# Kernel tuning notes

Hardware: AMD Instinct MI355X
Metric: run time of the kernel (lower is better)

The kernel has to match this reference:

```python
import math
import jax, jax.numpy as jnp
from jax import lax
import numpy as np

D_MODEL = 4096
BATCH = 2
SEQ = 4096
DEPTH = 1

MIX_WIDTH = D_MODEL
ML_HEADS = 8
ML_DV = MIX_WIDTH // 2 // ML_HEADS
ML_DQK = ML_DV // 2
ML_WIDTH = ML_HEADS * ML_DV
ML_QK_WIDTH = ML_HEADS * ML_DQK
ML_CHUNK = 64
ML_CONV = 4
NSA_HEADS = 16
NSA_HD = (MIX_WIDTH - ML_WIDTH) // NSA_HEADS
NSA_GROUPS = 4
NSA_HPG = NSA_HEADS // NSA_GROUPS
NSA_WIDTH = NSA_HEADS * NSA_HD
NSA_KV_WIDTH = NSA_GROUPS * NSA_HD
CMP_STRIDE = 16
CMP_LEN = 2 * CMP_STRIDE
CMP_HIDDEN = 2 * NSA_HD
SEL_LEN = 64
SEL_TOPK = 16
SEL_QBLOCK = 64
WIN = 512
WIN_QBLOCK = 128
N_BRANCH = 3
REL_BUCKETS = 32
REL_MAX_DIST = 128
PLE_DIM = 256
EPS = 1e-6
NEG_INF = -1e30
FORCE_SCORE = 1e4
IN_SPLITS = (ML_QK_WIDTH, ML_QK_WIDTH, ML_WIDTH, ML_WIDTH, ML_WIDTH, ML_HEADS, ML_HEADS,
             NSA_WIDTH, NSA_KV_WIDTH, NSA_KV_WIDTH, NSA_KV_WIDTH, NSA_KV_WIDTH,
             NSA_KV_WIDTH, NSA_KV_WIDTH, NSA_HEADS * N_BRANCH, NSA_WIDTH)
IN_WIDTH = sum(IN_SPLITS)


def _split(u, widths):
    offs = np.cumsum(widths)[:-1].tolist()
    return jnp.split(u, offs, axis=-1)


def _rmsnorm(x, w):
    xf = x.astype(jnp.float32)
    y = xf * lax.rsqrt(jnp.mean(xf * xf, axis=-1, keepdims=True) + EPS)
    return (y * w.astype(jnp.float32)).astype(x.dtype)


def _causal_conv(x, w):
    K, S = w.shape[0], x.shape[1]
    xp = jnp.pad(x, ((0, 0), (K - 1, 0), (0, 0)))
    return sum(xp[:, j:j + S] * w[j] for j in range(K))


def _rel_bucket(dist):
    n = jnp.maximum(dist, 0)
    max_exact = REL_BUCKETS // 2
    nf = jnp.maximum(n, 1).astype(jnp.float32)
    large = max_exact + (jnp.log(nf / max_exact) / math.log(REL_MAX_DIST / max_exact)
                         * (REL_BUCKETS - max_exact)).astype(jnp.int32)
    large = jnp.minimum(large, REL_BUCKETS - 1)
    return jnp.where(n < max_exact, n, large)


def _masked_softmax(scores, mask):
    s = jnp.where(mask, scores, NEG_INF)
    return jnp.where(mask, jax.nn.softmax(s, axis=-1), 0.0)


def _mlstm(q, k, v, log_i, log_f):
    B, S, NH, _ = q.shape
    nc = S // ML_CHUNK

    def to_chunks(a):
        a = a.astype(jnp.float32).reshape((B, nc, ML_CHUNK) + a.shape[2:])
        return jnp.swapaxes(jnp.moveaxis(a, 1, 0), 2, 3)

    tril = jnp.tril(jnp.ones((ML_CHUNK, ML_CHUNK), dtype=bool))

    def step(carry, xs):
        C, n, m = carry
        qc, kc, vc, li, lf = xs
        b = jnp.cumsum(lf, axis=-1)
        D = jnp.where(tril, b[..., :, None] - b[..., None, :] + li[..., None, :], -jnp.inf)
        a = b + m[..., None]
        m_t = jnp.maximum(a, jnp.max(D, axis=-1))
        Dw = jnp.exp(D - m_t[..., None])
        inter = jnp.exp(a - m_t)
        sc = jnp.einsum('bhtd,bhsd->bhts', qc, kc) * Dw
        num = inter[..., None] * jnp.einsum('bhtd,bhdv->bhtv', qc, C) + jnp.einsum('bhts,bhsv->bhtv', sc, vc)
        den = inter * jnp.einsum('bhtd,bhd->bht', qc, n) + jnp.sum(sc, axis=-1)
        h = num / jnp.maximum(jnp.abs(den), jnp.exp(-m_t))[..., None]
        bL = b[..., -1]
        w = bL[..., None] - b + li
        m_new = jnp.maximum(bL + m, jnp.max(w, axis=-1))
        wk = jnp.exp(w - m_new[..., None])
        decay = jnp.exp(bL + m - m_new)
        C_new = decay[..., None, None] * C + jnp.einsum('bhs,bhsd,bhsv->bhdv', wk, kc, vc)
        n_new = decay[..., None] * n + jnp.einsum('bhs,bhsd->bhd', wk, kc)
        return (C_new, n_new, m_new), h

    init = (jnp.zeros((B, NH, ML_DQK, ML_DV), jnp.float32),
            jnp.zeros((B, NH, ML_DQK), jnp.float32),
            jnp.zeros((B, NH), jnp.float32))
    _, h = lax.scan(step, init, (to_chunks(q), to_chunks(k), to_chunks(v),
                                 to_chunks(log_i), to_chunks(log_f)))
    h = jnp.moveaxis(jnp.swapaxes(h, 2, 3), 0, 1)
    return h.reshape(B, S, NH, ML_DV)


def _compress(x, pe, w1, w2):
    B, S, G, hd = x.shape
    seg = x.reshape(B, S // CMP_STRIDE, CMP_STRIDE, G, hd)
    blk = jnp.concatenate([seg[:, :-1], seg[:, 1:]], axis=2) + pe[:, None, :]
    blk = jnp.moveaxis(blk, 2, 3).reshape(B, -1, G, CMP_LEN * hd)
    return jax.nn.silu(blk @ w1) @ w2


def _nsa(q, kc, vc, ks, vs, kwin, vwin, g, q_norm_w, k_norm_w,
         pe_k, pe_v, k_w1, k_w2, v_w1, v_w2, rel_bias):
    B, S = q.shape[:2]
    G, Hg, hd = NSA_GROUPS, NSA_HPG, NSA_HD
    scale = hd ** -0.5
    t = jnp.arange(S)
    qg = _rmsnorm(q.reshape(B, S, G, Hg, hd), q_norm_w)

    kcmp = _rmsnorm(_compress(kc.reshape(B, S, G, hd), pe_k, k_w1, k_w2), k_norm_w[0])
    vcmp = _compress(vc.reshape(B, S, G, hd), pe_v, v_w1, v_w2)
    n_cmp = S // CMP_STRIDE - 1
    cmp_start = jnp.arange(n_cmp) * CMP_STRIDE
    dist_c = t[:, None] - (cmp_start + CMP_LEN - 1)[None, :]
    bias_c = rel_bias[_rel_bucket(dist_c)].reshape(S, n_cmp, G, Hg).transpose(2, 3, 0, 1)
    sc = jnp.einsum('bsghd,bcgd->bghsc', qg, kcmp).astype(jnp.float32) * scale + bias_c.astype(jnp.float32)
    p_c = _masked_softmax(sc, dist_c >= 0)
    o_c = jnp.einsum('bghsc,bcgd->bsghd', p_c.astype(vcmp.dtype), vcmp)

    n_sel = S // SEL_LEN
    sel_start = jnp.arange(n_sel) * SEL_LEN
    overlap = ((cmp_start[:, None] < sel_start[None, :] + SEL_LEN)
               & (cmp_start[:, None] + CMP_LEN > sel_start[None, :])).astype(jnp.float32)
    imp = jnp.einsum('bghsc,cn->bgsn', p_c, overlap)
    cur = (t // SEL_LEN)[:, None]
    blk_i = jnp.arange(n_sel)[None, :]
    forced = (blk_i == 0) | (blk_i == cur) | (blk_i == cur - 1)
    imp = jnp.where(forced, FORCE_SCORE, imp)
    imp = jnp.where(blk_i > cur, NEG_INF, imp)
    k_top = min(SEL_TOPK, n_sel)
    _, idx = lax.top_k(imp, k_top)

    ks_b = _rmsnorm(ks.reshape(B, n_sel, SEL_LEN, G, hd), k_norm_w[1]).transpose(0, 3, 1, 2, 4)
    vs_b = vs.reshape(B, n_sel, SEL_LEN, G, hd).transpose(0, 3, 1, 2, 4)
    nqb = S // SEL_QBLOCK
    q_blocks = jnp.moveaxis(qg.reshape(B, nqb, SEL_QBLOCK, G, Hg, hd), 1, 0)
    idx_blocks = idx.reshape(B, G, nqb, SEL_QBLOCK, k_top).transpose(2, 0, 1, 3, 4)
    t_blocks = t.reshape(nqb, SEL_QBLOCK)
    tbl = rel_bias.reshape(REL_BUCKETS, G, Hg).transpose(1, 0, 2)
    bi = jnp.arange(B)[:, None, None, None]
    gi = jnp.arange(G)[None, :, None, None]
    n_keys = k_top * SEL_LEN

    def sel_block(args):
        qb, ib, tb = args
        kg = ks_b[bi, gi, ib].reshape(B, G, SEL_QBLOCK, n_keys, hd)
        vg = vs_b[bi, gi, ib].reshape(B, G, SEL_QBLOCK, n_keys, hd)
        pos = (ib[..., None] * SEL_LEN + jnp.arange(SEL_LEN)).reshape(B, G, SEL_QBLOCK, n_keys)
        dist = tb[:, None] - pos
        bias = jnp.moveaxis(tbl[gi, _rel_bucket(dist)], -1, 2)
        s = jnp.einsum('bqghd,bgqkd->bghqk', qb, kg).astype(jnp.float32) * scale + bias.astype(jnp.float32)
        pr = _masked_softmax(s, (dist >= 0)[:, :, None])
        return jnp.einsum('bghqk,bgqkd->bqghd', pr.astype(vg.dtype), vg)

    o_s = lax.map(sel_block, (q_blocks, idx_blocks, t_blocks))
    o_s = jnp.moveaxis(o_s, 0, 1).reshape(B, S, G, Hg, hd)

    nwb = S // WIN_QBLOCK
    n_back = WIN // WIN_QBLOCK

    def band(a):
        ap = jnp.pad(a, ((0, 0), (WIN, 0), (0, 0), (0, 0))).reshape(B, nwb + n_back, WIN_QBLOCK, G, hd)
        return jnp.concatenate([ap[:, j:j + nwb] for j in range(n_back + 1)], axis=2)

    kwb = band(_rmsnorm(kwin.reshape(B, S, G, hd), k_norm_w[2]))
    vwb = band(vwin.reshape(B, S, G, hd))
    qw = qg.reshape(B, nwb, WIN_QBLOCK, G, Hg, hd)
    kw_len = (n_back + 1) * WIN_QBLOCK
    qi = jnp.arange(WIN_QBLOCK)
    ki = jnp.arange(kw_len)
    dist_w = qi[:, None] + WIN - ki[None, :]
    k_abs = jnp.arange(nwb)[:, None, None] * WIN_QBLOCK - WIN + ki[None, None, :]
    mask_w = (dist_w >= 0) & (dist_w < WIN) & (k_abs >= 0)
    bias_w = rel_bias[_rel_bucket(dist_w)].reshape(WIN_QBLOCK, kw_len, G, Hg).transpose(2, 3, 0, 1)
    s = jnp.einsum('bnqghd,bnkgd->bnghqk', qw, kwb).astype(jnp.float32) * scale + bias_w.astype(jnp.float32)
    pr = _masked_softmax(s, mask_w[None, :, None, None])
    o_w = jnp.einsum('bnghqk,bnkgd->bnqghd', pr.astype(vwb.dtype), vwb).reshape(B, S, G, Hg, hd)

    gs = jax.nn.sigmoid(g.reshape(B, S, G, Hg, N_BRANCH))
    o = gs[..., 0:1] * o_c + gs[..., 1:2] * o_s + gs[..., 2:3] * o_w
    return o.reshape(B, S, NSA_WIDTH)


def setup_inputs(seed: int = 0) -> dict:
    key = jax.random.key(seed)
    ks = jax.random.split(key, 20)
    L = DEPTH

    def nrm(k, shape, s):
        return s * jax.random.normal(k, shape, jnp.float32)

    return {
        'x': nrm(ks[0], (BATCH, SEQ, D_MODEL), 1.0),
        'p': nrm(ks[1], (DEPTH, BATCH, SEQ, PLE_DIM), 1.0),
        'norm_w': 1.0 + nrm(ks[2], (L, D_MODEL), 0.05),
        'w_in': nrm(ks[3], (L, D_MODEL, IN_WIDTH), D_MODEL ** -0.5),
        'ml_conv_w': nrm(ks[4], (L, ML_CONV, 2 * ML_QK_WIDTH), ML_CONV ** -0.5),
        'ml_i_bias': nrm(ks[5], (L, ML_HEADS), 0.1),
        'ml_f_bias': 3.0 + nrm(ks[6], (L, ML_HEADS), 0.5),
        'ml_head_norm_w': 1.0 + nrm(ks[7], (L, ML_HEADS, ML_DV), 0.05),
        'nsa_q_norm_w': 1.0 + nrm(ks[8], (L, NSA_HD), 0.05),
        'nsa_k_norm_w': 1.0 + nrm(ks[9], (L, N_BRANCH, NSA_HD), 0.05),
        'cmp_pe_k': nrm(ks[10], (L, CMP_LEN, NSA_HD), 0.1),
        'cmp_pe_v': nrm(ks[11], (L, CMP_LEN, NSA_HD), 0.1),
        'cmp_k_w1': nrm(ks[12], (L, CMP_LEN * NSA_HD, CMP_HIDDEN), (CMP_LEN * NSA_HD) ** -0.5),
        'cmp_k_w2': nrm(ks[13], (L, CMP_HIDDEN, NSA_HD), CMP_HIDDEN ** -0.5),
        'cmp_v_w1': nrm(ks[14], (L, CMP_LEN * NSA_HD, CMP_HIDDEN), (CMP_LEN * NSA_HD) ** -0.5),
        'cmp_v_w2': nrm(ks[15], (L, CMP_HIDDEN, NSA_HD), CMP_HIDDEN ** -0.5),
        'rel_bias': nrm(ks[16], (REL_BUCKETS, NSA_HEADS), 0.5),
        'w_out': nrm(ks[17], (L, MIX_WIDTH, D_MODEL), MIX_WIDTH ** -0.5),
        'ple_proj': nrm(ks[18], (L, PLE_DIM, D_MODEL), PLE_DIM ** -0.5),
        'ple_gate': nrm(ks[19], (L, D_MODEL, D_MODEL), D_MODEL ** -0.5),
    }


def reference(x, p, norm_w, w_in, ml_conv_w, ml_i_bias, ml_f_bias, ml_head_norm_w,
              nsa_q_norm_w, nsa_k_norm_w, cmp_pe_k, cmp_pe_v, cmp_k_w1, cmp_k_w2,
              cmp_v_w1, cmp_v_w2, rel_bias, w_out, ple_proj, ple_gate):
    B, S, _ = x.shape
    for layer in range(DEPTH):
        h = _rmsnorm(x, norm_w[layer])
        u = h @ w_in[layer]
        (ml_q, ml_k, ml_v, ml_o, ml_z, ml_i, ml_f,
         ns_q, ns_kc, ns_vc, ns_ks, ns_vs, ns_kw, ns_vw, ns_g, ns_z) = _split(u, IN_SPLITS)

        qk = jax.nn.silu(_causal_conv(jnp.concatenate([ml_q, ml_k], axis=-1), ml_conv_w[layer]))
        mq, mk = jnp.split(qk, 2, axis=-1)
        mq = mq.reshape(B, S, ML_HEADS, ML_DQK)
        mk = mk.reshape(B, S, ML_HEADS, ML_DQK) * (ML_DQK ** -0.5)
        mv = ml_v.reshape(B, S, ML_HEADS, ML_DV)
        log_i = (ml_i + ml_i_bias[layer]).astype(jnp.float32)
        log_f = jax.nn.log_sigmoid((ml_f + ml_f_bias[layer]).astype(jnp.float32))
        hm = _rmsnorm(_mlstm(mq, mk, mv, log_i, log_f).astype(x.dtype), ml_head_norm_w[layer])
        y_ml = hm.reshape(B, S, ML_WIDTH) * jax.nn.sigmoid(ml_o) * jax.nn.silu(ml_z)

        y_ns = _nsa(ns_q, ns_kc, ns_vc, ns_ks, ns_vs, ns_kw, ns_vw, ns_g,
                    nsa_q_norm_w[layer], nsa_k_norm_w[layer], cmp_pe_k[layer], cmp_pe_v[layer],
                    cmp_k_w1[layer], cmp_k_w2[layer], cmp_v_w1[layer], cmp_v_w2[layer],
                    rel_bias) * jax.nn.silu(ns_z)

        x = x + jnp.concatenate([y_ml, y_ns], axis=-1) @ w_out[layer]
        x = x + jax.nn.sigmoid(x @ ple_gate[layer]) * (p[layer] @ ple_proj[layer])
    return x
```

## Files before the change

kernel.hip:

```cpp
#include <hip/hip_runtime.h>
#include <hip/hip_cooperative_groups.h>
#include <cstdio>
#include <cstdint>
namespace cg = cooperative_groups;

#define LAS __attribute__((address_space(3)))
typedef unsigned short bf16_t;
typedef short bf16x8 __attribute__((ext_vector_type(8)));
typedef short bf16x4 __attribute__((ext_vector_type(4)));
typedef float f32x4 __attribute__((ext_vector_type(4)));
typedef float f32x2 __attribute__((ext_vector_type(2)));
typedef unsigned u32x4 __attribute__((ext_vector_type(4)));
typedef unsigned u32x2 __attribute__((ext_vector_type(2)));

constexpr int DM = 4096, NB = 2, SEQ = 4096, MTOK = NB * SEQ;
constexpr int INW = 15424;
constexpr int UW = 12288;
constexpr int UQ = 0, UK = 1024, UO = 2048, UZ = 4096, UNQ = 6144, UKC = 8192, UVC = 8704, UKS = 9216, UKW = 9728, UNZ = 10240;
constexpr int WT_SMALL = 12288;
constexpr int WT_T = 12544;
constexpr int WT_ROWS = 15616;
constexpr int TV = 0, TVS = 2048, TVW = 2560, TROWS = 3072;
constexpr float EPS = 1e-6f;

__device__ __forceinline__ unsigned f2bf(float f) { unsigned u = __float_as_uint(f); return (u + 0x7fffu + ((u >> 16) & 1u)) >> 16; }
typedef __bf16 bf16x2v __attribute__((ext_vector_type(2)));
__device__ __forceinline__ unsigned pk2(float lo, float hi) { const f32x2 v = {lo, hi}; return __builtin_bit_cast(unsigned, __builtin_convertvector(v, bf16x2v)); }
__device__ __forceinline__ float bflo(unsigned w) { return __uint_as_float(w << 16); }
__device__ __forceinline__ float bfhi(unsigned w) { return __uint_as_float(w & 0xffff0000u); }
__device__ __forceinline__ float bf2f(bf16_t b) { return __uint_as_float(((unsigned)b) << 16); }
__device__ __forceinline__ float wave_sum(float v) {
#pragma unroll
    for (int o = 1; o < 64; o <<= 1) v += __shfl_xor(v, o);
    return v;
}
__device__ __forceinline__ int opaque_tid() { int t = threadIdx.x; asm volatile("" : "+v"(t)); return t; }
__device__ __forceinline__ LAS unsigned char* opq(LAS unsigned char* p) { unsigned v = (unsigned)(uintptr_t)p; asm volatile("" : "+s"(v)); return (LAS unsigned char*)(uintptr_t)v; }
#define DPP_F(v, ctrl) __builtin_bit_cast(float, __builtin_amdgcn_update_dpp(0, __builtin_bit_cast(int, (v)), (ctrl), 0xF, 0xF, true))
__device__ __forceinline__ float row16_sum(float v) { v += DPP_F(v, 0xB1); v += DPP_F(v, 0x4E); v += DPP_F(v, 0x141); v += DPP_F(v, 0x140); return v; }
__device__ __forceinline__ void swap16(float& a, float& b) { asm volatile("v_nop\n\tv_nop\n\tv_permlane16_swap_b32 %0, %1" : "+v"(a), "+v"(b)); }
__device__ __forceinline__ void swap32(float& a, float& b) { asm volatile("v_nop\n\tv_nop\n\tv_permlane32_swap_b32 %0, %1" : "+v"(a), "+v"(b)); }
__device__ __forceinline__ float xq_sum(float v) { float a = v, b = v; swap16(a, b); v = a + b; a = v; b = v; swap32(a, b); return a + b; }
__device__ __forceinline__ float xq_max(float v) { float a = v, b = v; swap16(a, b); v = fmaxf(a, b); a = v; b = v; swap32(a, b); return fmaxf(a, b); }
__device__ __forceinline__ float shfl_up_l(float v, int o, int lane_) { const int src = lane_ - o < 0 ? lane_ : lane_ - o; return __builtin_bit_cast(float, __builtin_amdgcn_ds_bpermute(src << 2, __builtin_bit_cast(int, v))); }
__device__ __forceinline__ float row16_max(float v) { v = fmaxf(v, DPP_F(v, 0xB1)); v = fmaxf(v, DPP_F(v, 0x4E)); v = fmaxf(v, DPP_F(v, 0x141)); v = fmaxf(v, DPP_F(v, 0x140)); return v; }
__device__ __forceinline__ float wave_max(float v) { return xq_max(row16_max(v)); }
__device__ __forceinline__ float sigmoidf_(float x) { return __builtin_amdgcn_rcpf(1.f + __expf(-x)); }
__device__ __forceinline__ float siluf_(float x) { return x * __builtin_amdgcn_rcpf(1.f + __expf(-x)); }

__device__ __forceinline__ unsigned pk_fp8x4(float a, float b, float c, float d) {
    int p = 0; p = __builtin_amdgcn_cvt_pk_fp8_f32(a, b, p, false); p = __builtin_amdgcn_cvt_pk_fp8_f32(c, d, p, true); return (unsigned)p;
}
__device__ __forceinline__ int w8_row(int dr) { return (dr >= 6144 && dr < 12288) ? dr - 6144 : (dr >= 14592 ? 6144 + (dr - 14592) : -1); }
__device__ __forceinline__ int wt_row(int c) {
    int r;
    if (c < 2048) r = c;
    else if (c < 4096) r = WT_T + TV + (c - 2048);
    else if (c < 6144) r = UO + (c - 4096);
    else if (c < 8192) r = UZ + (c - 6144);
    else if (c < 8208) r = WT_SMALL + (c - 8192);
    else if (c < 10256) r = UNQ + (c - 8208);
    else if (c < 11280) r = UKC + (c - 10256);
    else if (c < 11792) r = UKS + (c - 11280);
    else if (c < 12304) r = WT_T + TVS + (c - 11792);
    else if (c < 12816) r = UKW + (c - 12304);
    else if (c < 13328) r = WT_T + TVW + (c - 12816);
    else if (c < 13376) r = WT_SMALL + 16 + (c - 13328);
    else r = UNZ + (c - 13376);
    return r;
}

namespace pg8 {
constexpr int BM = 256, BK = 64, HALF = 128, HTB = HALF * BK * 2, STAGE_BYTES = 8 * HTB, NXCD = 8, WGM = 8;
__host__ __device__ __forceinline__ int lds_byte(int r, int c) { const int st = (r >> 4) * 2 + (c >> 5), rr = r & 15, cc = c & 31, ob = rr * 64 + cc * 2; return st * 1024 + (ob ^ (((ob >> 9) & 1) << 5)); }
__host__ __device__ __forceinline__ void stage_rc(int b, int& R, int& C) { const int st = b / 1024, sb = b % 1024, swz = sb ^ (((sb >> 9) & 1) << 5); R = (st >> 1) * 16 + swz / 64; C = (st & 1) * 32 + (swz % 64) / 2; }
__host__ __device__ __forceinline__ int perm32(int rho) { const int n = rho >> 4, i = rho & 15; return 8 * (i >> 2) + 4 * n + (i & 3); }

struct Unit { const char* a; const char* b; int pm, pn, kind; };

__device__ __forceinline__ void tile_order(int L, int nM, int nN, int& pm, int& pn) {
    const int nwg = nM * nN; int wgid = L;
    { const int q = nwg / NXCD, r = nwg % NXCD, xcd = wgid % NXCD, off = wgid / NXCD; wgid = (xcd < r ? xcd * (q + 1) : r * (q + 1) + (xcd - r) * q) + off; }
    const int nig = WGM * nN, gid = wgid / nig, fm = gid * WGM, gsz = (nM - fm) < WGM ? (nM - fm) : WGM;
    pm = fm + ((wgid % nig) % gsz); pn = (wgid % nig) / gsz;
}
struct Sched2 {
    const char* a0; const char* b0; int nM0, nN0, kind0;
    const char* a1; const char* b1; int nM1, nN1, kind1;
    int K, G, c;
    __device__ __forceinline__ bool next(int i, Unit& u) const {
        const long L = (long)i * G + c; const int n0 = nM0 * nN0, n1 = nM1 * nN1; const size_t tstep = (size_t)BM * K * 2;
        if (L < n0) { int pm, pn; tile_order((int)L, nM0, nN0, pm, pn); u.pm = pm; u.pn = pn; u.kind = kind0; u.a = a0 + (size_t)pm * tstep; u.b = b0 + (size_t)pn * tstep; return true; }
        if (L < n0 + n1) { int pm, pn; tile_order((int)(L - n0), nM1, nN1, pm, pn); u.pm = pm; u.pn = pn; u.kind = kind1; u.a = a1 + (size_t)pm * tstep; u.b = b1 + (size_t)pn * tstep; return true; }
        return false;
    }
};

struct SchedG1B {
    const char* hb; const char* wt; int G, c;
    __device__ __forceinline__ bool next(int i, Unit& u) const {
        const int L = i * G + c; const size_t tstep = (size_t)BM * 4096 * 2; int pm, pn;
        if (L < 768) { tile_order(L, 32, 24, pm, pn); u.kind = 0; u.pm = pm; u.pn = pn; u.a = hb + (size_t)pm * tstep; u.b = wt + (size_t)pn * tstep; return true; }
        if (L < 800) { pm = L - 768; u.kind = 0; u.pm = pm; u.pn = 48; u.a = hb + (size_t)pm * tstep; u.b = wt + (size_t)48 * tstep; return true; }
        if (L < 1056) { tile_order(L - 800, 8, 32, pm, pn); u.kind = 1; u.pm = pm; u.pn = pn; u.a = wt + (size_t)(49 + pm) * tstep; u.b = hb + (size_t)pn * tstep; return true; }
        return false;
    }
};
struct SchedG1F {
    const char* hb8; const char* w8; int G, c;
    __device__ __forceinline__ bool next(int i, Unit& u) const {
        int M;
        if (G == 256) { int h = i; if (c < 32) h += 2;
            if (h == 0) M = c - 32; else if (h == 1) M = 224 + (c - 32); else if (h == 2) M = 448 + c; else if (h == 3 && c < 192) M = 704 + c; else return false; }
        else { M = i * G + c; if (M >= 896) return false; }
        const size_t tstep = (size_t)BM * 4096; int pm, pn;
        if (M < 768) { tile_order(M, 32, 24, pm, pn); u.kind = 0; u.pm = pm; u.pn = 24 + pn; u.a = hb8 + (size_t)pm * tstep; u.b = w8 + (size_t)pn * tstep; }
        else { tile_order(M - 768, 4, 32, pm, pn); u.kind = 1; u.pm = 8 + pm; u.pn = pn; u.a = w8 + (size_t)(24 + pm) * tstep; u.b = hb8 + (size_t)pn * tstep; }
        return true;
    }
};

__device__ __forceinline__ unsigned cvt_pk_bf16(float lo, float hi) { return pk2(lo, hi); }

__device__ __forceinline__ const char* uniform_ptr(const char* p) {
    const unsigned long long v = (unsigned long long)p;
    const unsigned lo = __builtin_amdgcn_readfirstlane((unsigned)v), hi = __builtin_amdgcn_readfirstlane((unsigned)(v >> 32));
    return (const char*)(((unsigned long long)hi << 32) | lo);
}
typedef int i32x8 __attribute__((ext_vector_type(8)));
typedef int i32x4v __attribute__((ext_vector_type(4)));
__device__ __forceinline__ i32x8 cat8(bf16x8 a, bf16x8 b) { const i32x4v x = __builtin_bit_cast(i32x4v, a), y = __builtin_bit_cast(i32x4v, b); return (i32x8){x[0], x[1], x[2], x[3], y[0], y[1], y[2], y[3]}; }
template <class Epi, class Sched, bool FP8 = false>
__device__ __forceinline__ void gemm_phase(LAS unsigned char* lds, const int K, const Sched& S, const Epi& E) {
    const int tid = opaque_tid(), wid = __builtin_amdgcn_readfirstlane(tid >> 6), lane = tid & 63, wr = wid >> 2, wc = wid & 3, fr = lane & 15, fq = lane >> 4;
    const int nt = K / BK;
    unsigned voffA[2], voffB[2];
#pragma unroll
    for (int i = 0; i < 2; ++i) { int R, C; stage_rc(tid * 16 + i * 8192, R, C); const int Rb = (R & ~31) + perm32(R & 31);
        voffA[i] = (unsigned)(R * K + C) * 2u; voffB[i] = (unsigned)(Rb * K + C) * 2u; }
    const size_t kstep = (size_t)(BK * 2);
    const size_t hstep = (size_t)HALF * K * 2;
    const unsigned ldsw = (unsigned)wid * 1024u;
    const int aoff = lds_byte(wr * 64 + fr, fq * 8), boff = lds_byte(wc * 32 + fr, fq * 8);
#define PG8_SA(b, h) (((b) * 2 + (h)) * HTB)
#define PG8_SB(b, h) ((4 + (b) * 2 + (h)) * HTB)
#define PG8_VOFF(i_, isB_) ([&]() -> unsigned { int R_, C_; stage_rc((opaque_tid()) * 16 + (i_) * 8192, R_, C_); if (isB_) R_ = (R_ & ~31) + perm32(R_ & 31); return (unsigned)(R_ * K + C_) * 2u; }())
#define PG8_STAGE(bufoff, gbase, voff) do { _Pragma("unroll") for (int _i = 0; _i < 2; ++_i) { \
        unsigned vo_ = (voff)[_i]; if constexpr (FP8) { vo_ = (voff)[0]; asm volatile("" : "+v"(vo_)); vo_ += (unsigned)_i * (unsigned)(64 * K * 2); }     \
        __builtin_amdgcn_global_load_lds((const unsigned*)((const char*)(gbase) + vo_), (LAS unsigned*)(lds + (bufoff) + ldsw + _i * 8192), 16, 0, 0); } } while (0)
#define PG8_LDA(dst, b, h) do { if constexpr (FP8) { _Pragma("unroll") for (int m = 0; m < 4; ++m) { const i32x4v lo_ = *(const LAS i32x4v*)(lds + PG8_SA(b, h) + aoff + m * 2048), hi_ = *(const LAS i32x4v*)(lds + PG8_SA(b, h) + aoff + m * 2048 + 1024); \
            dst##8[m] = __builtin_shufflevector(lo_, hi_, 0, 1, 2, 3, 4, 5, 6, 7); } } \
        else { _Pragma("unroll") for (int m = 0; m < 4; ++m) _Pragma("unroll") for (int k = 0; k < 2; ++k) dst[m][k] = *(const LAS bf16x8*)(lds + PG8_SA(b, h) + aoff + m * 2048 + k * 1024); } } while (0)
#define PG8_LDB(dst, b, h) do { if constexpr (FP8) { _Pragma("unroll") for (int n = 0; n < 2; ++n) { const i32x4v lo_ = *(const LAS i32x4v*)(lds + PG8_SB(b, h) + boff + n * 2048), hi_ = *(const LAS i32x4v*)(lds + PG8_SB(b, h) + boff + n * 2048 + 1024); \
            dst##8[n] = __builtin_shufflevector(lo_, hi_, 0, 1, 2, 3, 4, 5, 6, 7); } } \
        else { _Pragma("unroll") for (int n = 0; n < 2; ++n) _Pragma("unroll") for (int k = 0; k < 2; ++k) dst[n][k] = *(const LAS bf16x8*)(lds + PG8_SB(b, h) + boff + n * 2048 + k * 1024); } } while (0)
#define PG8_MMA(ai, bj, At, Bt) do { __builtin_amdgcn_s_setprio(1); _Pragma("unroll") for (int m = 0; m < 4; ++m) _Pragma("unroll") for (int n = 0; n < 2; ++n) { \
        if constexpr (FP8) acc[ai][bj][m][n] = __builtin_amdgcn_mfma_scale_f32_16x16x128_f8f6f4(Bt##8[n], At##8[m], acc[ai][bj][m][n], 0, 0, 0, 121, 0, 127); \
        else { _Pragma("unroll") for (int k = 0; k < 2; ++k) acc[ai][bj][m][n] = __builtin_amdgcn_mfma_f32_16x16x32_bf16(Bt[n][k], At[m][k], acc[ai][bj][m][n], 0, 0, 0); } } \
        __builtin_amdgcn_s_setprio(0); } while (0)
#define PG8_WAIT_V(n) asm volatile("s_waitcnt vmcnt(" #n ")" ::: "memory")
#define PG8_WAIT_L(n) asm volatile("s_waitcnt lgkmcnt(" #n ")" ::: "memory")
#define PG8_BAR __builtin_amdgcn_s_barrier()
#define PG8_SCHED __builtin_amdgcn_sched_barrier(0)
    Unit cur, nxt; int ui = 0;
    if (!S.next(0, cur)) return;
    f32x4 acc[2][2][4][2];
#pragma unroll
    for (int a = 0; a < 2; ++a)
#pragma unroll
        for (int b = 0; b < 2; ++b)
#pragma unroll
            for (int m = 0; m < 4; ++m)
#pragma unroll
                for (int n = 0; n < 2; ++n) acc[a][b][m][n] = (f32x4){0.f, 0.f, 0.f, 0.f};
    bf16x8 At[4][2], B0[2][2], B1[2][2];
    i32x8 At8[4], B08[2], B18[2];
    const char* cA = cur.a; const char* cB = cur.b;
    PG8_STAGE(PG8_SB(0, 0), cB, voffB); PG8_STAGE(PG8_SB(0, 1), cB + hstep, voffB); PG8_STAGE(PG8_SA(0, 0), cA, voffA); PG8_STAGE(PG8_SA(0, 1), cA + hstep, voffA);
    if (wr == 1) PG8_BAR;
    PG8_WAIT_V(2); PG8_BAR;
    PG8_STAGE(PG8_SB(1, 0), cB + kstep, voffB); PG8_STAGE(PG8_SA(1, 0), cA + kstep, voffA); PG8_STAGE(PG8_SB(1, 1), cB + hstep + kstep, voffB);
    PG8_WAIT_V(6); PG8_BAR;
    for (;;) {
        const bool has_next = S.next(ui + 1, nxt);
        const char* nA = has_next ? nxt.a : cA; const char* nB = has_next ? nxt.b : cB;
        for (int t = 0; t < nt; t += 2) {
            const bool last = (t == nt - 2);
            const char* a1 = uniform_ptr(cA + (size_t)(t + 1) * kstep);
            const char* a2 = uniform_ptr(last ? nA : cA + (size_t)(t + 2) * kstep); const char* b2 = uniform_ptr(last ? nB : cB + (size_t)(t + 2) * kstep);
            const char* a3 = uniform_ptr(a2 + kstep); const char* b3 = uniform_ptr(b2 + kstep);
            PG8_LDB(B0, 0, 0); PG8_LDB(B1, 0, 1); PG8_SCHED; PG8_LDA(At, 0, 0); PG8_STAGE(PG8_SA(1, 1), a1 + hstep, voffA);
            PG8_WAIT_V(8); PG8_WAIT_L(0); PG8_BAR; PG8_MMA(0, 0, At, B0); PG8_MMA(0, 1, At, B1); PG8_BAR; PG8_SCHED;
            PG8_LDA(At, 0, 1); PG8_STAGE(PG8_SB(0, 0), b2, voffB); PG8_STAGE(PG8_SB(0, 1), b2 + hstep, voffB); PG8_STAGE(PG8_SA(0, 0), a2, voffA);
            PG8_WAIT_V(8); PG8_WAIT_L(0); PG8_BAR; PG8_MMA(1, 0, At, B0); PG8_MMA(1, 1, At, B1); PG8_BAR; PG8_SCHED;
            PG8_LDB(B0, 1, 0); PG8_LDB(B1, 1, 1); PG8_SCHED; PG8_LDA(At, 1, 0); PG8_STAGE(PG8_SA(0, 1), a2 + hstep, voffA);
            PG8_WAIT_V(8); PG8_WAIT_L(0); PG8_BAR; PG8_MMA(0, 0, At, B0); PG8_MMA(0, 1, At, B1); PG8_BAR; PG8_SCHED;
            PG8_LDA(At, 1, 1); PG8_STAGE(PG8_SB(1, 0), b3, voffB); PG8_STAGE(PG8_SB(1, 1), b3 + hstep, voffB); PG8_STAGE(PG8_SA(1, 0), a3, voffA);
            PG8_WAIT_V(8); PG8_WAIT_L(0); PG8_BAR; PG8_MMA(1, 0, At, B0); PG8_MMA(1, 1, At, B1); PG8_BAR; PG8_SCHED;
        }
        if (wr == 0) PG8_BAR;
        E(acc, cur, wr, wc, fr, fq);
        if (!has_next) break;
#pragma unroll
        for (int a = 0; a < 2; ++a)
#pragma unroll
            for (int b = 0; b < 2; ++b)
#pragma unroll
                for (int m = 0; m < 4; ++m)
#pragma unroll
                    for (int n = 0; n < 2; ++n) acc[a][b][m][n] = (f32x4){0.f, 0.f, 0.f, 0.f};
        cur = nxt; cA = nA; cB = nB; ++ui;
        if (wr == 1) PG8_BAR;
    }
    PG8_WAIT_V(0);
    PG8_BAR;
#undef PG8_SA
#undef PG8_SB
#undef PG8_STAGE
#undef PG8_LDA
#undef PG8_LDB
#undef PG8_MMA
#undef PG8_WAIT_V
#undef PG8_WAIT_L
#undef PG8_BAR
#undef PG8_SCHED
}

struct UnitM { int pm, pn; };
struct SchedM {
    const char* a; const char* b; const char* a8; const char* b8; int nM, nN, G, c;
    __device__ __forceinline__ bool next(int i, UnitM& u) const {
        const long L = (long)i * G + c; if (L >= (long)nM * nN) return false;
        int pm, pn; tile_order((int)L, nM, nN, pm, pn); u.pm = __builtin_amdgcn_readfirstlane(pm); u.pn = __builtin_amdgcn_readfirstlane(pn); return true;
    }
};
template <class Epi>
__device__ __forceinline__ void gemm_phase_mixed(LAS unsigned char* lds, const SchedM& S, const Epi& E) {
    constexpr int NT1 = 32, NT = 48;
    const int tid = opaque_tid(), wid = __builtin_amdgcn_readfirstlane(tid >> 6), lane = tid & 63, wr = wid >> 2, wc = wid & 3, fr = lane & 15, fq = lane >> 4;
    unsigned voffA0, voffB0;
    { int R, C; stage_rc(tid * 16, R, C); const int Rb = (R & ~31) + perm32(R & 31); voffA0 = (unsigned)(R * 8192 + 2 * C); voffB0 = (unsigned)(Rb * 8192 + 2 * C); }
    const unsigned ldsw = (unsigned)wid * 1024u;
    const int aoff = lds_byte(wr * 64 + fr, fq * 8), boff = lds_byte(wc * 32 + fr, fq * 8);
#define MX_SA(b, h) (((b) * 2 + (h)) * HTB)
#define MX_SB(b, h) ((4 + (b) * 2 + (h)) * HTB)
#define MX_STAGE(bufoff, ISB, PX, tt, half, VOFF0, M) do { \
        const char* gb_ = uniform_ptr((M) ? ((ISB) ? S.b8 : S.a8) + (size_t)(PX) * (256 * 2048) + (size_t)((tt) - NT1) * 128 + (size_t)(half) * 128 * 2048 \
                                          : ((ISB) ? S.b : S.a) + (size_t)(PX) * (256 * 8192) + (size_t)(tt) * 128 + (size_t)(half) * 128 * 8192); \
        unsigned v0_ = (VOFF0); asm volatile("" : "+v"(v0_)); if (M) v0_ -= (v0_ >> 13) * 6144u; \
        _Pragma("unroll") for (int _i = 0; _i < 2; ++_i) { const unsigned vo_ = v0_ + (unsigned)_i * ((M) ? 64u * 2048u : 64u * 8192u); \
            __builtin_amdgcn_global_load_lds((const unsigned*)(gb_ + vo_), (LAS unsigned*)(lds + (bufoff) + ldsw + _i * 8192), 16, 0, 0); } } while (0)
#define MX_PIN(ai, bj) do { _Pragma("unroll") for (int m = 0; m < 4; ++m) _Pragma("unroll") for (int n = 0; n < 2; ++n) asm volatile("" : "+v"(acc[ai][bj][m][n])); } while (0)
#define MX_LDA0(b, h) do { _Pragma("unroll") for (int m = 0; m < 4; ++m) _Pragma("unroll") for (int k = 0; k < 2; ++k) At[m][k] = *(const LAS bf16x8*)(lds + MX_SA(b, h) + aoff + m * 2048 + k * 1024); } while (0)
#define MX_LDB0(dst, b, h) do { _Pragma("unroll") for (int n = 0; n < 2; ++n) _Pragma("unroll") for (int k = 0; k < 2; ++k) dst[n][k] = *(const LAS bf16x8*)(lds + MX_SB(b, h) + boff + n * 2048 + k * 1024); } while (0)
#define MX_MMA0(ai, bj, Bt) do { __builtin_amdgcn_s_setprio(1); _Pragma("unroll") for (int m = 0; m < 4; ++m) _Pragma("unroll") for (int n = 0; n < 2; ++n) _Pragma("unroll") for (int k = 0; k < 2; ++k) \
        acc[ai][bj][m][n] = __builtin_amdgcn_mfma_f32_16x16x32_bf16(Bt[n][k], At[m][k], acc[ai][bj][m][n], 0, 0, 0); MX_PIN(ai, bj); __builtin_amdgcn_s_setprio(0); } while (0)
#define MX_LDA1(b, h) do { _Pragma("unroll") for (int m = 0; m < 4; ++m) { const i32x4v lo_ = *(const LAS i32x4v*)(lds + MX_SA(b, h) + aoff + m * 2048), hi_ = *(const LAS i32x4v*)(lds + MX_SA(b, h) + aoff + m * 2048 + 1024); \
        At8[m] = __builtin_shufflevector(lo_, hi_, 0, 1, 2, 3, 4, 5, 6, 7); } } while (0)
#define MX_LDB1(dst, b, h) do { _Pragma("unroll") for (int n = 0; n < 2; ++n) { const i32x4v lo_ = *(const LAS i32x4v*)(lds + MX_SB(b, h) + boff + n * 2048), hi_ = *(const LAS i32x4v*)(lds + MX_SB(b, h) + boff + n * 2048 + 1024); \
        dst##8[n] = __builtin_shufflevector(lo_, hi_, 0, 1, 2, 3, 4, 5, 6, 7); } } while (0)
#define MX_MMA1(ai, bj, Bt) do { __builtin_amdgcn_s_setprio(1); _Pragma("unroll") for (int m = 0; m < 4; ++m) _Pragma("unroll") for (int n = 0; n < 2; ++n) \
        acc[ai][bj][m][n] = __builtin_amdgcn_mfma_scale_f32_16x16x128_f8f6f4(Bt##8[n], At8[m], acc[ai][bj][m][n], 0, 0, 0, 121, 0, 123); MX_PIN(ai, bj); __builtin_amdgcn_s_setprio(0); } while (0)
#define MX_WAIT_V(n) asm volatile("s_waitcnt vmcnt(" #n ")" ::: "memory")
#define MX_WAIT_L(n) asm volatile("s_waitcnt lgkmcnt(" #n ")" ::: "memory")
#define MX_BAR __builtin_amdgcn_s_barrier()
#define MX_SCHED __builtin_amdgcn_sched_barrier(0)
#define MX_BODY(F, G) do { \
        MX_LDB##F(B0, 0, 0); MX_LDB##F(B1, 0, 1); MX_SCHED; MX_LDA##F(0, 0); MX_STAGE(MX_SA(1, 1), 0, cur.pm, t + 1, 1, voffA0, F); \
        MX_WAIT_V(8); MX_WAIT_L(0); MX_BAR; MX_MMA##F(0, 0, B0); MX_MMA##F(0, 1, B1); MX_BAR; MX_SCHED; \
        MX_LDA##F(0, 1); MX_STAGE(MX_SB(0, 0), 1, xpn, i2, 0, voffB0, G); MX_STAGE(MX_SB(0, 1), 1, xpn, i2, 1, voffB0, G); MX_STAGE(MX_SA(0, 0), 0, xpm, i2, 0, voffA0, G); \
        MX_WAIT_V(8); MX_WAIT_L(0); MX_BAR; MX_MMA##F(1, 0, B0); MX_MMA##F(1, 1, B1); MX_BAR; MX_SCHED; \
        MX_LDB##F(B0, 1, 0); MX_LDB##F(B1, 1, 1); MX_SCHED; MX_LDA##F(1, 0); MX_STAGE(MX_SA(0, 1), 0, xpm, i2, 1, voffA0, G); \
        MX_WAIT_V(8); MX_WAIT_L(0); MX_BAR; MX_MMA##F(0, 0, B0); MX_MMA##F(0, 1, B1); MX_BAR; MX_SCHED; \
        MX_LDA##F(1, 1); MX_STAGE(MX_SB(1, 0), 1, xpn, i3, 0, voffB0, G); MX_STAGE(MX_SB(1, 1), 1, xpn, i3, 1, voffB0, G); MX_STAGE(MX_SA(1, 0), 0, xpm, i3, 0, voffA0, G); \
        MX_WAIT_V(8); MX_WAIT_L(0); MX_BAR; MX_MMA##F(1, 0, B0); MX_MMA##F(1, 1, B1); MX_BAR; MX_SCHED; } while (0)
    UnitM cur, nxt; int ui = 0;
    if (!S.next(0, cur)) return;
    f32x4 acc[2][2][4][2];
#pragma unroll
    for (int a = 0; a < 2; ++a)
#pragma unroll
        for (int b = 0; b < 2; ++b)
#pragma unroll
            for (int m = 0; m < 4; ++m)
#pragma unroll
                for (int n = 0; n < 2; ++n) acc[a][b][m][n] = (f32x4){0.f, 0.f, 0.f, 0.f};
    bf16x8 At[4][2], B0[2][2], B1[2][2];
    i32x8 At8[4], B08[2], B18[2];
    MX_STAGE(MX_SB(0, 0), 1, cur.pn, 0, 0, voffB0, 0); MX_STAGE(MX_SB(0, 1), 1, cur.pn, 0, 1, voffB0, 0); MX_STAGE(MX_SA(0, 0), 0, cur.pm, 0, 0, voffA0, 0); MX_STAGE(MX_SA(0, 1), 0, cur.pm, 0, 1, voffA0, 0);
    if (wr == 1) MX_BAR;
    MX_WAIT_V(2); MX_BAR;
    MX_STAGE(MX_SB(1, 0), 1, cur.pn, 1, 0, voffB0, 0); MX_STAGE(MX_SA(1, 0), 0, cur.pm, 1, 0, voffA0, 0); MX_STAGE(MX_SB(1, 1), 1, cur.pn, 1, 1, voffB0, 0);
    MX_WAIT_V(6); MX_BAR;
    for (;;) {
        const bool has_next = S.next(ui + 1, nxt);
        if (!has_next) nxt = cur;
// ... 150 lines not shown
        const int col0 = u.pn * 256 + wc * 32 + 8 * fq;
#pragma unroll
        for (int ai = 0; ai < 2; ++ai)
#pragma unroll
            for (int m = 0; m < 4; ++m) { bf16_t* rowp = base + (size_t)(row0 + ai * 128 + m * 16) * ldc + col0;
#pragma unroll
                for (int bj = 0; bj < 2; ++bj) { const f32x4 v0 = acc[ai][bj][m][0], v1 = acc[ai][bj][m][1];
                    u32x4 w; w.x = pg8::cvt_pk_bf16(v0[0], v0[1]); w.y = pg8::cvt_pk_bf16(v0[2], v0[3]); w.z = pg8::cvt_pk_bf16(v1[0], v1[1]); w.w = pg8::cvt_pk_bf16(v1[2], v1[3]);
                    *(u32x4*)(rowp + bj * 128) = w; } }
    }
};
struct EpiZ {
    float* Z;
    __device__ __forceinline__ void operator()(const f32x4 (&acc)[2][2][4][2], const pg8::Unit& u, int wr, int wc, int fr_, int fq_) const {
        const int lane_ = opaque_tid() & 63, fr = lane_ & 15, fq = lane_ >> 4; (void)fr_; (void)fq_;
        float* base = Z + ((size_t)u.pm * 256 + wr * 64 + fr) * 512 + (u.pn & 1) * 256 + wc * 32 + 8 * fq;
#pragma unroll
        for (int ai = 0; ai < 2; ++ai)
#pragma unroll
            for (int m = 0; m < 4; ++m)
#pragma unroll
                for (int bj = 0; bj < 2; ++bj) { float* rp = base + (size_t)(ai * 128 + m * 16) * 512 + bj * 128; *(f32x4*)rp = acc[ai][bj][m][0]; *(f32x4*)(rp + 4) = acc[ai][bj][m][1]; }
    }
};
struct EpiRes {
    const float* x; bf16_t* x1b;
    __device__ __forceinline__ void operator()(const f32x4 (&acc)[2][2][4][2], const pg8::Unit& u, int wr, int wc, int fr, int fq) const {
        const int row0 = u.pm * 256 + wr * 64 + fr, col0 = u.pn * 256 + wc * 32 + 8 * fq;
#pragma unroll
        for (int ai = 0; ai < 2; ++ai) {
            f32x4 xa[4][2][2];
#pragma unroll
            for (int m = 0; m < 4; ++m) { const size_t off = (size_t)(row0 + ai * 128 + m * 16) * DM + col0;
#pragma unroll
                for (int bj = 0; bj < 2; ++bj) { xa[m][bj][0] = *(const f32x4*)(x + off + bj * 128); xa[m][bj][1] = *(const f32x4*)(x + off + bj * 128 + 4); } }
            __builtin_amdgcn_sched_barrier(0);
#pragma unroll
            for (int m = 0; m < 4; ++m) { const size_t off = (size_t)(row0 + ai * 128 + m * 16) * DM + col0;
#pragma unroll
                for (int bj = 0; bj < 2; ++bj) { const f32x4 v0 = acc[ai][bj][m][0] + xa[m][bj][0], v1 = acc[ai][bj][m][1] + xa[m][bj][1];
                    u32x4 w; w.x = pk2(v0[0], v0[1]); w.y = pk2(v0[2], v0[3]); w.z = pk2(v1[0], v1[1]); w.w = pk2(v1[2], v1[3]);
                    *(u32x4*)(x1b + off + bj * 128) = w; } }
            __builtin_amdgcn_sched_barrier(0);
        }
    }
};
struct EpiGate {
    float* out; const bf16_t* x1b; const bf16_t* pe;
    __device__ __forceinline__ void operator()(const f32x4 (&acc)[2][2][4][2], const pg8::Unit& u, int wr, int wc, int fr, int fq) const {
        const int row0 = u.pm * 256 + wr * 64 + fr, col0 = u.pn * 256 + wc * 32 + 8 * fq;
#pragma unroll
        for (int ai = 0; ai < 2; ++ai) {
            u32x4 xw[4][2], pw[4][2];
#pragma unroll
            for (int m = 0; m < 4; ++m) { const size_t off = (size_t)(row0 + ai * 128 + m * 16) * DM + col0;
#pragma unroll
                for (int bj = 0; bj < 2; ++bj) { xw[m][bj] = *(const u32x4*)(x1b + off + bj * 128); pw[m][bj] = *(const u32x4*)(pe + off + bj * 128); } }
            __builtin_amdgcn_sched_barrier(0);
#pragma unroll
            for (int m = 0; m < 4; ++m) { const size_t off = (size_t)(row0 + ai * 128 + m * 16) * DM + col0;
#pragma unroll
                for (int bj = 0; bj < 2; ++bj) { const u32x4 xv = xw[m][bj], pv = pw[m][bj];
                    const f32x4 a0 = acc[ai][bj][m][0], a1 = acc[ai][bj][m][1];
                    f32x4 v0, v1;
                    v0[0] = bflo(xv.x) + sigmoidf_(a0[0]) * bflo(pv.x); v0[1] = bfhi(xv.x) + sigmoidf_(a0[1]) * bfhi(pv.x);
                    v0[2] = bflo(xv.y) + sigmoidf_(a0[2]) * bflo(pv.y); v0[3] = bfhi(xv.y) + sigmoidf_(a0[3]) * bfhi(pv.y);
                    v1[0] = bflo(xv.z) + sigmoidf_(a1[0]) * bflo(pv.z); v1[1] = bfhi(xv.z) + sigmoidf_(a1[1]) * bfhi(pv.z);
                    v1[2] = bflo(xv.w) + sigmoidf_(a1[2]) * bflo(pv.w); v1[3] = bfhi(xv.w) + sigmoidf_(a1[3]) * bfhi(pv.w);
                    *(f32x4*)(out + off + bj * 128) = v0; *(f32x4*)(out + off + bj * 128 + 4) = v1; } }
            __builtin_amdgcn_sched_barrier(0);
        }
    }
};

constexpr size_t MiB = 1u << 20;
constexpr size_t WS_CTL = 0;
constexpr size_t WS_HB = 1 * MiB;
constexpr size_t WS_WT = WS_HB + 64 * MiB;
constexpr size_t WS_WOT = WS_WT + 122 * MiB;
constexpr size_t WS_WGT = WS_WOT + 32 * MiB;
constexpr size_t WS_WPT = WS_WGT + 32 * MiB;
constexpr size_t WS_PB = WS_WPT + 2 * MiB;
constexpr size_t WS_W1K = WS_PB + 4 * MiB;
constexpr size_t WS_W1V = WS_W1K + 2 * MiB;
constexpr size_t WS_W2 = WS_W1V + 2 * MiB;
constexpr size_t WS_U = WS_W2 + 1 * MiB;
constexpr size_t WS_T = WS_U + 192 * MiB;
constexpr size_t WS_SMALL = WS_T + 48 * MiB;
constexpr size_t WS_PE = WS_SMALL + 2 * MiB;
constexpr size_t WS_DCT = WS_PE + 64 * MiB;
constexpr size_t WS_CT = WS_DCT + 64 * MiB;
constexpr size_t WS_MLS = WS_CT + 64 * MiB;
constexpr size_t WS_NSA = WS_MLS + 2 * MiB;
constexpr size_t WS_OC = WS_NSA + 2 * MiB;
constexpr size_t WS_OW = WS_OC + 32 * MiB;
constexpr size_t WS_HB8 = WS_OW + 32 * MiB;
constexpr size_t WS_W8 = WS_HB8 + 32 * MiB;
constexpr size_t WS_Y8 = WS_W8 + 28 * MiB;
constexpr size_t WS_WO8 = WS_Y8 + 16 * MiB;
constexpr size_t WS_Z = WS_WO8 + 8 * MiB;
constexpr size_t WS_CP = WS_Z + 8 * MiB;
constexpr size_t WS_END = WS_CP + 1 * MiB;

struct Params {
    const float *x, *p, *norm_w, *w_in, *conv_w, *i_bias, *f_bias, *hnorm_w, *qnorm_w, *knorm_w, *pe_k, *pe_v, *k_w1, *k_w2, *v_w1, *v_w2, *rel_bias, *w_out, *ple_proj, *ple_gate;
    float* out;
    unsigned char* ws;
    __device__ __forceinline__ unsigned* ctl() const { return (unsigned*)(ws + (WS_CTL)); }
    __device__ __forceinline__ bf16_t* hb() const { return (bf16_t*)(ws + (WS_HB)); }
    __device__ __forceinline__ bf16_t* Wt() const { return (bf16_t*)(ws + (WS_WT)); }
    __device__ __forceinline__ bf16_t* WoT() const { return (bf16_t*)(ws + (WS_WOT)); }
    __device__ __forceinline__ bf16_t* WgT() const { return (bf16_t*)(ws + (WS_WGT)); }
    __device__ __forceinline__ bf16_t* WpT() const { return (bf16_t*)(ws + (WS_WPT)); }
    __device__ __forceinline__ bf16_t* pb() const { return (bf16_t*)(ws + (WS_PB)); }
    __device__ __forceinline__ bf16_t* w1kT() const { return (bf16_t*)(ws + (WS_W1K)); }
    __device__ __forceinline__ bf16_t* w1vT() const { return (bf16_t*)(ws + (WS_W1V)); }
    __device__ __forceinline__ bf16_t* w2kT() const { return (bf16_t*)(ws + (WS_W2)); }
    __device__ __forceinline__ bf16_t* w2vT() const { return (bf16_t*)(ws + (WS_W2 + 65536)); }
    __device__ __forceinline__ bf16_t* U() const { return (bf16_t*)(ws + (WS_U)); }
    __device__ __forceinline__ bf16_t* T() const { return (bf16_t*)(ws + (WS_T)); }
    __device__ __forceinline__ float* small() const { return (float*)(ws + (WS_SMALL)); }
    __device__ __forceinline__ bf16_t* y() const { return (bf16_t*)(ws + (WS_HB)); }
    __device__ __forceinline__ bf16_t* x1b() const { return (bf16_t*)(ws + (WS_WT)); }
    __device__ __forceinline__ bf16_t* pe() const { return (bf16_t*)(ws + (WS_PE)); }
    __device__ __forceinline__ bf16_t* dCt() const { return (bf16_t*)(ws + (WS_DCT)); }
    __device__ __forceinline__ bf16_t* Ct() const { return (bf16_t*)(ws + (WS_CT)); }
    __device__ __forceinline__ float* dn() const { return (float*)(ws + (WS_MLS)); }
    __device__ __forceinline__ float* nst() const { return (float*)(ws + (WS_MLS + 4 * 131072)); }
    __device__ __forceinline__ float* cbL() const { return (float*)(ws + (WS_MLS + 4 * 262144)); }
    __device__ __forceinline__ float* cgmax() const { return (float*)(ws + (WS_MLS + 4 * 263168)); }
    __device__ __forceinline__ float* cm() const { return (float*)(ws + (WS_MLS + 4 * 264192)); }
    __device__ __forceinline__ float* mb() const { return (float*)(ws + (WS_MLS + 4 * 265216)); }
    __device__ __forceinline__ float* mg() const { return (float*)(ws + (WS_MLS + 4 * (265216 + 65536))); }
    __device__ __forceinline__ bf16_t* kcmp() const { return (bf16_t*)(ws + (WS_NSA)); }
    __device__ __forceinline__ bf16_t* vcmpT() const { return (bf16_t*)(ws + (WS_NSA + 524288)); }
    __device__ __forceinline__ unsigned long long* sel() const { return (unsigned long long*)(ws + (WS_NSA + 1048576)); }
    __device__ __forceinline__ unsigned long long* selu() const { return (unsigned long long*)(ws + (WS_NSA + 1048576 + 262144)); }
    __device__ __forceinline__ bf16_t* oc() const { return (bf16_t*)(ws + (WS_OC)); }
    __device__ __forceinline__ bf16_t* ow() const { return (bf16_t*)(ws + (WS_OW)); }
    __device__ __forceinline__ unsigned char* hb8() const { return (unsigned char*)(ws + (WS_HB8)); }
    __device__ __forceinline__ unsigned char* W8() const { return (unsigned char*)(ws + (WS_W8)); }
    __device__ __forceinline__ unsigned char* y8() const { return (unsigned char*)(ws + (WS_Y8)); }
    __device__ __forceinline__ unsigned char* Wo8() const { return (unsigned char*)(ws + (WS_WO8)); }
    __device__ __forceinline__ float* Z() const { return (float*)(ws + (WS_Z)); }
    __device__ __forceinline__ float* cpart() const { return (float*)(ws + (WS_CP)); }
};
__host__ __device__ inline void fill_params(Params& P, void* const* d_in, void* d_out, void* d_ws) {
    const float* const* in = (const float* const*)d_in;
    P.x = in[0]; P.p = in[1]; P.norm_w = in[2]; P.w_in = in[3]; P.conv_w = in[4]; P.i_bias = in[5]; P.f_bias = in[6]; P.hnorm_w = in[7]; P.qnorm_w = in[8]; P.knorm_w = in[9];
    P.pe_k = in[10]; P.pe_v = in[11]; P.k_w1 = in[12]; P.k_w2 = in[13]; P.v_w1 = in[14]; P.v_w2 = in[15]; P.rel_bias = in[16]; P.w_out = in[17]; P.ple_proj = in[18]; P.ple_gate = in[19];
    P.out = (float*)d_out; P.ws = (unsigned char*)d_ws;
}

__device__ __forceinline__ void p0_transpose_item(const float* W, int K, int N, bf16_t* WT, LAS float* scr, int item, int lane, bool remap, unsigned char* P8, const float* pev = nullptr, float* cp = nullptr) {
    const int nblk = N / 32, kb = item / nblk, nb = item % nblk, k0 = 64 * kb, n0 = 32 * nb;
#pragma unroll 8
    for (int i = 0; i < 32; ++i) { const int kk = 2 * i + (lane >> 5); scr[kk * 33 + (lane & 31)] = W[(size_t)(k0 + kk) * N + n0 + (lane & 31)]; }
    asm volatile("s_waitcnt lgkmcnt(0)" ::: "memory");
    if (pev != nullptr) {
        const int n = lane & 31, kh = lane >> 5; float s = 0.f;
#pragma unroll 8
        for (int kk = 0; kk < 32; ++kk) s += scr[(kh * 32 + kk) * 33 + n] * pev[k0 + kh * 32 + kk];
        s += __shfl_xor(s, 32);
        if (lane < 32) cp[(size_t)kb * N + n0 + n] = s;
    }
    const int c = lane & 7;
#pragma unroll
    for (int j = 0; j < 4; ++j) { const int n = (lane >> 3) + 8 * j; const LAS float* s = scr + (8 * c) * 33 + n;
        u32x4 o; o.x = pk2(s[0 * 33], s[1 * 33]); o.y = pk2(s[2 * 33], s[3 * 33]); o.z = pk2(s[4 * 33], s[5 * 33]); o.w = pk2(s[6 * 33], s[7 * 33]);
        const int dr = remap ? wt_row(n0 + n) : (n0 + n);
        int r8 = remap ? w8_row(dr) : -1; int kk8 = k0;
        if (!remap && P8 != nullptr && k0 >= 2048) { r8 = dr; kk8 = k0 - 2048; }
        const size_t pitch8 = remap ? 4096 : 2048;
        if (r8 < 0) *(u32x4*)(WT + (size_t)dr * K + k0 + 8 * c) = o;
        else { u32x2 q8; q8.x = pk_fp8x4(64.f * s[0 * 33], 64.f * s[1 * 33], 64.f * s[2 * 33], 64.f * s[3 * 33]); q8.y = pk_fp8x4(64.f * s[4 * 33], 64.f * s[5 * 33], 64.f * s[6 * 33], 64.f * s[7 * 33]);
               *(u32x2*)(P8 + (size_t)r8 * pitch8 + kk8 + 8 * c) = q8; } }
    asm volatile("s_waitcnt lgkmcnt(0)" ::: "memory");
}
__device__ __forceinline__ void p0_norm_row(const float* xrow, const float* w, bf16_t* orow, unsigned char* orow8, int lane) {
    const f32x4* xr = (const f32x4*)xrow + lane; const f32x4* wr = (const f32x4*)w + lane;
    f32x4 v[16]; float s = 0.f;
#pragma unroll
    for (int j = 0; j < 16; ++j) { v[j] = xr[64 * j]; s += (v[j][0] * v[j][0] + v[j][1] * v[j][1]) + (v[j][2] * v[j][2] + v[j][3] * v[j][3]); }
    const float rstd = 1.f / sqrtf(wave_sum(s) * (1.f / DM) + EPS);
    u32x2* o8 = (u32x2*)orow + lane;
#pragma unroll
    for (int j = 0; j < 16; ++j) { const f32x4 ww = wr[64 * j]; const float h0 = v[j][0] * rstd * ww[0], h1 = v[j][1] * rstd * ww[1], h2 = v[j][2] * rstd * ww[2], h3 = v[j][3] * rstd * ww[3];
        u32x2 o; o.x = pk2(h0, h1); o.y = pk2(h2, h3); o8[64 * j] = o;
        ((unsigned*)orow8)[lane + 64 * j] = pk_fp8x4(h0, h1, h2, h3); }
}
__device__ __forceinline__ void phase0(const Params& P, LAS unsigned char* lds_, int bid, int nblk) {
    LAS unsigned char* lds = opq(lds_);
    const int tid = opaque_tid(), lane = tid & 63, wave = tid >> 6;
    LAS float* scr = (LAS float*)(lds + wave * 8704);
    const int gw = bid * 8 + wave, NGW = nblk * 8;
    constexpr int I_IN = (DM / 64) * (INW / 32), I_SQ = (DM / 64) * (DM / 32), I_PP = (256 / 64) * (DM / 32), I_W1 = (DM / 64) * (256 / 32), I_W2 = (256 / 64) * (128 / 32);
    constexpr int NITEMS = I_IN + 2 * I_SQ + I_PP + 2 * I_W1 + 2 * I_W2;
    for (int it = gw; it < NITEMS; it += NGW) {
        int r = it;
        if (r < I_IN) { p0_transpose_item(P.w_in, DM, INW, P.Wt(), scr, r, lane, true, P.W8()); continue; } r -= I_IN;
        if (r < I_SQ) { p0_transpose_item(P.w_out, DM, DM, P.WoT(), scr, r, lane, false, P.Wo8()); continue; } r -= I_SQ;
        if (r < I_SQ) { p0_transpose_item(P.ple_gate, DM, DM, P.WgT(), scr, r, lane, false, nullptr); continue; } r -= I_SQ;
        if (r < I_PP) { p0_transpose_item(P.ple_proj, 256, DM, P.WpT(), scr, r, lane, false, nullptr); continue; } r -= I_PP;
        if (r < I_W1) { p0_transpose_item(P.k_w1, DM, 256, P.w1kT(), scr, r, lane, false, nullptr, P.pe_k, P.cpart()); continue; } r -= I_W1;
        if (r < I_W1) { p0_transpose_item(P.v_w1, DM, 256, P.w1vT(), scr, r, lane, false, nullptr, P.pe_v, P.cpart() + 64 * 256); continue; } r -= I_W1;
        if (r < I_W2) { p0_transpose_item(P.k_w2, 256, 128, P.w2kT(), scr, r, lane, false, nullptr); continue; } r -= I_W2;
        p0_transpose_item(P.v_w2, 256, 128, P.w2vT(), scr, r, lane, false, nullptr);
    }
    for (int m = gw; m < MTOK; m += NGW) p0_norm_row(P.x + (size_t)m * DM, P.norm_w, P.hb() + (size_t)m * DM, P.hb8() + (size_t)m * DM, lane);
    for (size_t i = (size_t)bid * 512 + tid; i < (size_t)MTOK * 256 / 8; i += (size_t)nblk * 512) {
        const f32x4 a = ((const f32x4*)P.p)[2 * i], b = ((const f32x4*)P.p)[2 * i + 1];
        u32x4 o; o.x = pk2(a[0], a[1]); o.y = pk2(a[2], a[3]); o.z = pk2(b[0], b[1]); o.w = pk2(b[2], b[3]); ((u32x4*)P.pb())[i] = o; }
    { u32x4* z = (u32x4*)(P.Wt() + (size_t)(WT_SMALL + 64) * DM); const size_t n = (size_t)(WT_T - WT_SMALL - 64) * DM / 8;
      for (size_t i = (size_t)bid * 512 + tid; i < n; i += (size_t)nblk * 512) z[i] = (u32x4){0u, 0u, 0u, 0u}; }
}

__device__ __forceinline__ void phase_gemm1(const Params& P, LAS unsigned char* lds, int bid, int nblk) {
    EpiStore E{P.U(), P.small(), P.T(), nullptr, 0};
    { pg8::SchedG1B S; S.hb = (const char*)P.hb(); S.wt = (const char*)P.Wt(); S.G = nblk; S.c = bid;
      pg8::gemm_phase<EpiStore, pg8::SchedG1B, false>(lds, DM, S, E); }
    { pg8::SchedG1F S; S.hb8 = (const char*)P.hb8(); S.w8 = (const char*)P.W8(); S.G = nblk; S.c = bid;
      pg8::gemm_phase<EpiStore, pg8::SchedG1F, true>(lds, DM / 2, S, E); }
}
__device__ __forceinline__ void phase_gemm_pe(const Params& P, LAS unsigned char* lds, int bid, int nblk) {
    if (bid < 0) return;
    pg8::Sched2 S; S.K = 256; S.G = nblk; S.c = bid;
    S.a0 = (const char*)P.pb(); S.b0 = (const char*)P.WpT(); S.nM0 = MTOK / 256; S.nN0 = DM / 256; S.kind0 = 2;
    S.a1 = nullptr; S.b1 = nullptr; S.nM1 = 0; S.nN1 = 0; S.kind1 = 2;
    EpiStore E{nullptr, nullptr, nullptr, P.pe(), DM};
    pg8::gemm_phase<EpiStore, pg8::Sched2>(lds, 256, S, E);
}
__device__ __forceinline__ void phase_gemm2(const Params& P, LAS unsigned char* lds, int bid, int nblk) {
    pg8::SchedM S; S.a = (const char*)P.y(); S.b = (const char*)P.WoT(); S.a8 = (const char*)P.y8(); S.b8 = (const char*)P.Wo8(); S.nM = MTOK / 256; S.nN = DM / 256; S.G = nblk; S.c = bid;
    EpiRes E{P.x, P.x1b()};
    pg8::gemm_phase_mixed<EpiRes>(lds, S, E);
}
__device__ __forceinline__ void phase_gemm3(const Params& P, LAS unsigned char* lds, int bid, int nblk) {
    pg8::Sched2 S; S.K = DM; S.G = nblk; S.c = bid;
    S.a0 = (const char*)P.x1b(); S.b0 = (const char*)P.WgT(); S.nM0 = MTOK / 256; S.nN0 = DM / 256; S.kind0 = 0;
    S.a1 = nullptr; S.b1 = nullptr; S.nM1 = 0; S.nN1 = 0; S.kind1 = 0;
    EpiGate E{P.out, P.x1b(), P.pe()};
    pg8::gemm_phase<EpiGate, pg8::Sched2>(lds, DM, S, E);
}

#define MFMA16(a, b, c) __builtin_amdgcn_mfma_f32_16x16x32_bf16((a), (b), (c), 0, 0, 0)
__device__ __forceinline__ bf16x8 mk_frag(u32x4 w) { return __builtin_bit_cast(bf16x8, w); }
__device__ __forceinline__ bf16x8 mk_frag2(u32x2 lo, u32x2 hi) { u32x4 w; w.x = lo.x; w.y = lo.y; w.z = hi.x; w.w = hi.y; return __builtin_bit_cast(bf16x8, w); }

struct ConvW { f32x4 w0[4], w1[4]; };
__device__ __forceinline__ void conv_load_w(const Params& P, int chan0, ConvW& cw) {
#pragma unroll
    for (int j = 0; j < 4; ++j) { cw.w0[j] = *(const f32x4*)(P.conv_w + j * 2048 + chan0); cw.w1[j] = *(const f32x4*)(P.conv_w + j * 2048 + chan0 + 4); }
}
__device__ __forceinline__ void conv_load_x(const Params& P, int b, int spos, int ucol0, u32x4 (&raw)[4]) {
#pragma unroll
    for (int j = 0; j < 4; ++j) { const int ts = spos - 3 + j, tc = ts < 0 ? 0 : ts; raw[j] = *(const u32x4*)(P.U() + (size_t)(b * SEQ + tc) * UW + ucol0); }
}
__device__ __forceinline__ void conv_apply(const ConvW& cw, const u32x4 (&raw)[4], int spos, float (&o)[8]) {
#pragma unroll
    for (int e = 0; e < 8; ++e) o[e] = 0.f;
#pragma unroll
    for (int j = 0; j < 4; ++j) {
        const float z = (spos - 3 + j) < 0 ? 0.f : 1.f;
        o[0] += z * cw.w0[j][0] * bflo(raw[j].x); o[1] += z * cw.w0[j][1] * bfhi(raw[j].x); o[2] += z * cw.w0[j][2] * bflo(raw[j].y); o[3] += z * cw.w0[j][3] * bfhi(raw[j].y);
        o[4] += z * cw.w1[j][0] * bflo(raw[j].z); o[5] += z * cw.w1[j][1] * bfhi(raw[j].z); o[6] += z * cw.w1[j][2] * bflo(raw[j].w); o[7] += z * cw.w1[j][3] * bfhi(raw[j].w);
    }
#pragma unroll
    for (int e = 0; e < 8; ++e) o[e] = siluf_(o[e]);
}

__device__ __forceinline__ void ml_step1(const Params& P, LAS unsigned char* lds_, int task) {
    LAS unsigned char* lds = opq(lds_);
    const int tid = opaque_tid(), lane = tid & 63, wave = tid >> 6, q4 = lane >> 4, l15 = lane & 15, half = wave >> 2, hw = wave & 3, ht = tid & 255;
    const int ch = 2 * task + half;
    const int bh = ch >> 6, c = ch & 63, b = bh >> 3, h = bh & 7, tok0 = b * SEQ + c * 64;
    LAS bf16_t* kT = (LAS bf16_t*)(lds + half * 18944);
    LAS float* wk = (LAS float*)(lds + half * 18944 + 18432);
    if (hw == 0) {
        const float fi = P.small()[(size_t)(tok0 + lane) * 64 + h] + P.i_bias[h];
        const float ff = P.small()[(size_t)(tok0 + lane) * 64 + 8 + h] + P.f_bias[h];
        const float lf = fminf(ff, 0.f) - log1pf(expf(-fabsf(ff)));
        float bc = lf;
#pragma unroll
        for (int o = 1; o < 64; o <<= 1) { const float v = shfl_up_l(bc, o, lane); if (lane >= o) bc += v; }
        const float g = fi - bc; const float gm = wave_max(g);
        const float bL = __builtin_bit_cast(float, __builtin_amdgcn_readlane(__builtin_bit_cast(int, bc), 63));
        wk[lane] = expf(g - gm);
        P.mb()[(size_t)bh * SEQ + c * 64 + lane] = bc; P.mg()[(size_t)bh * SEQ + c * 64 + lane] = g;
        if (lane == 0) { P.cbL()[ch] = bL; P.cgmax()[ch] = gm; }
    }
    float kv[4][8];
    { ConvW cw; conv_load_w(P, 1024 + h * 128 + (ht & 15) * 8, cw);
      u32x4 raw[4][4];
#pragma unroll
      for (int i = 0; i < 4; ++i) { const int id = ht + 256 * i, s = id >> 4, d8 = id & 15; conv_load_x(P, b, c * 64 + s, UK + h * 128 + d8 * 8, raw[i]); }
#pragma unroll
      for (int i = 0; i < 4; ++i) { const int id = ht + 256 * i, s = id >> 4; conv_apply(cw, raw[i], c * 64 + s, kv[i]); } }
    __syncthreads();
#pragma unroll
    for (int i = 0; i < 4; ++i) {
        const int id = ht + 256 * i, s = id >> 4, d8 = id & 15;
        const float sc = wk[s] * 0.08838834764831845f;
#pragma unroll
        for (int e = 0; e < 8; ++e) kT[(d8 * 8 + e) * 72 + s] = (bf16_t)f2bf(kv[i][e] * sc);
    }
    __syncthreads();
    if (ht < 128) { float s = 0.f; for (int j = 0; j < 64; ++j) s += bf2f(kT[ht * 72 + j]); P.dn()[(size_t)ch * 128 + ht] = s; }
    bf16x8 af[2][2];
#pragma unroll
    for (int dt = 0; dt < 2; ++dt)
#pragma unroll
        for (int ks = 0; ks < 2; ++ks) af[dt][ks] = *(const LAS bf16x8*)(kT + (32 * hw + 16 * dt + l15) * 72 + 32 * ks + 8 * q4);
    const bf16_t* vbase = P.T() + (size_t)(TV + h * 256 + l15) * MTOK + tok0 + 8 * q4;
#pragma unroll 8
    for (int vt = 0; vt < 16; ++vt) {
        bf16x8 bfr[2];
#pragma unroll
        for (int ks = 0; ks < 2; ++ks) bfr[ks] = mk_frag(*(const u32x4*)(vbase + (size_t)(16 * vt) * MTOK + 32 * ks));
#pragma unroll
        for (int dt = 0; dt < 2; ++dt) {
            f32x4 acc = {0.f, 0.f, 0.f, 0.f};
#pragma unroll
            for (int ks = 0; ks < 2; ++ks) acc = MFMA16(af[dt][ks], bfr[ks], acc);
            u32x2 w; w.x = pk2(acc[0], acc[1]); w.y = pk2(acc[2], acc[3]);
            *(u32x2*)(P.dCt() + ((size_t)ch * 256 + 16 * vt + l15) * 128 + 32 * hw + 16 * dt + 4 * q4) = w;
        }
    }
    __syncthreads();
}

__device__ __forceinline__ void ml_step2(const Params& P, int bh, int part) {
    const int tid = opaque_tid(), lane = tid & 63; const size_t e4 = ((size_t)part * 512 + tid) * 4;
    const float bLl = P.cbL()[bh * 64 + lane], gml = P.cgmax()[bh * 64 + lane];
    float decl = 0.f, scl = 0.f, ml = 0.f;
    {
        float m = 0.f;
#pragma unroll
        for (int c = 0; c < 64; ++c) {
            const float bL = __builtin_bit_cast(float, __builtin_amdgcn_readlane(__builtin_bit_cast(int, bLl), c)), gm = __builtin_bit_cast(float, __builtin_amdgcn_readlane(__builtin_bit_cast(int, gml), c));
            const float mn = fmaxf(bL + m, bL + gm), dec = expf(bL + m - mn), sc = expf(bL + gm - mn);
            if (lane == c) { decl = dec; scl = sc; ml = m; }
            m = mn;
        }
    }
    if (part == 0 && tid < 64) P.cm()[bh * 64 + tid] = ml;
    const bool do_n = (part == 0 && tid < 128);
    f32x4 C = {0.f, 0.f, 0.f, 0.f}; float nn = 0.f;
    const bf16_t* __restrict__ dsrc = P.dCt() + (size_t)bh * 64 * 32768 + e4;
    bf16_t* __restrict__ cdst = P.Ct() + (size_t)bh * 64 * 32768 + e4;
    for (int c0 = 0; c0 < 64; c0 += 8) {
        u32x2 d[8]; float dnv[8];
#pragma unroll
        for (int i = 0; i < 8; ++i) { d[i] = *(const u32x2*)(dsrc + (size_t)(c0 + i) * 32768); dnv[i] = do_n ? P.dn()[(size_t)(bh * 64 + c0 + i) * 128 + tid] : 0.f; }
#pragma unroll
        for (int i = 0; i < 8; ++i) {
            const int c = c0 + i;
            { u32x2 w; w.x = pk2(C[0], C[1]); w.y = pk2(C[2], C[3]); *(u32x2*)(cdst + (size_t)c * 32768) = w; }
            if (do_n) P.nst()[(size_t)(bh * 64 + c) * 128 + tid] = nn;
            const float decc = __builtin_bit_cast(float, __builtin_amdgcn_readlane(__builtin_bit_cast(int, decl), c)), scc = __builtin_bit_cast(float, __builtin_amdgcn_readlane(__builtin_bit_cast(int, scl), c));
            C[0] = decc * C[0] + scc * bflo(d[i].x); C[1] = decc * C[1] + scc * bfhi(d[i].x); C[2] = decc * C[2] + scc * bflo(d[i].y); C[3] = decc * C[3] + scc * bfhi(d[i].y);
            nn = decc * nn + scc * dnv[i];
        }
    }
}

__device__ __forceinline__ void ml_step3(const Params& P, LAS unsigned char* lds_, int task) {
    LAS unsigned char* lds = opq(lds_);
    const int tid = opaque_tid(), lane = tid & 63, wave = tid >> 6, q4 = lane >> 4, l15 = lane & 15, half = wave >> 2, tq = wave & 3, ht = tid & 255;
    const int ch = 2 * task + half;
    const int bh = ch >> 6, c = ch & 63, b = bh >> 3, h = bh & 7, tok0 = b * SEQ + c * 64;
    LAS unsigned char* hl = lds + half * 36864;
    LAS bf16_t* qs = (LAS bf16_t*)hl;
    LAS bf16_t* ks_ = (LAS bf16_t*)(hl + 17408);
    LAS float* fb = (LAS float*)(hl + 34816);
    LAS float* fg = fb + 64;
    LAS float* fpm = fb + 128;
#pragma unroll
    for (int isk = 0; isk < 2; ++isk) {
        ConvW cw; conv_load_w(P, isk * 1024 + h * 128 + (ht & 15) * 8, cw);
        u32x4 raw[4][4];
#pragma unroll
        for (int i = 0; i < 4; ++i) { const int id = ht + 256 * i, s = id >> 4, d8 = id & 15; conv_load_x(P, b, c * 64 + s, (isk ? UK : UQ) + h * 128 + d8 * 8, raw[i]); }
#pragma unroll
        for (int i = 0; i < 4; ++i) { const int id = ht + 256 * i, s = id >> 4, d8 = id & 15;
            float o[8]; conv_apply(cw, raw[i], c * 64 + s, o);
            const float sc = isk ? 0.08838834764831845f : 1.f;
            u32x4 w; w.x = pk2(o[0] * sc, o[1] * sc); w.y = pk2(o[2] * sc, o[3] * sc); w.z = pk2(o[4] * sc, o[5] * sc); w.w = pk2(o[6] * sc, o[7] * sc);
            *(LAS u32x4*)((isk ? ks_ : qs) + s * 136 + d8 * 8) = w; }
    }
    if (tq == 0) {
        const float bc = P.mb()[(size_t)bh * SEQ + c * 64 + lane], g = P.mg()[(size_t)bh * SEQ + c * 64 + lane];
        float pm = g;
#pragma unroll
        for (int o = 1; o < 64; o <<= 1) { const float v = shfl_up_l(pm, o, lane); if (lane >= o) pm = fmaxf(pm, v); }
        fb[lane] = bc; fg[lane] = g; fpm[lane] = pm;
    }
    const float m_c = P.cm()[ch];
    const int t = 16 * tq + l15;
    const size_t tok = (size_t)(tok0 + t);
    __syncthreads();
    u32x4 cst[4], vst[2];
#define ML3_LOAD(B) do { \
        _Pragma("unroll") for (int i = 0; i < 4; ++i) { const int id = ht + 256 * i; cst[i] = *(const u32x4*)(P.Ct() + ((size_t)ch * 256 + 64 * (B) + (id >> 4)) * 128 + 8 * (id & 15)); } \
        _Pragma("unroll") for (int i = 0; i < 2; ++i) { const int id = ht + 256 * i; vst[i] = *(const u32x4*)(P.T() + (size_t)(TV + h * 256 + 64 * (B) + (id >> 3)) * MTOK + tok0 + 8 * (id & 7)); } } while (0)
#define ML3_SB(BUF) ((BUF) ? hl : lds + 73728 + half * 28672)
#define ML3_WRITE(BUF) do { LAS bf16_t* cts_ = (LAS bf16_t*)ML3_SB(BUF); LAS bf16_t* vts_ = (LAS bf16_t*)(ML3_SB(BUF) + 17408); \
        _Pragma("unroll") for (int i = 0; i < 4; ++i) { const int id = ht + 256 * i; *(LAS u32x4*)(cts_ + (id >> 4) * 136 + 8 * (id & 15)) = cst[i]; } \
        _Pragma("unroll") for (int i = 0; i < 2; ++i) { const int id = ht + 256 * i; *(LAS u32x4*)(vts_ + (id >> 3) * 72 + 8 * (id & 7)) = vst[i]; } } while (0)
    ML3_LOAD(0);
    bf16x8 qf[4];
#pragma unroll
    for (int ks = 0; ks < 4; ++ks) qf[ks] = *(const LAS bf16x8*)(qs + t * 136 + 32 * ks + 8 * q4);
    const float Mt = fmaxf(m_c, fpm[t]);
    float sc[4][4]; float rowsum = 0.f;
#pragma unroll
    for (int st = 0; st < 4; ++st) {
        f32x4 a = {0.f, 0.f, 0.f, 0.f};
#pragma unroll
        for (int ks = 0; ks < 4; ++ks) { const bf16x8 kf = *(const LAS bf16x8*)(ks_ + (16 * st + l15) * 136 + 32 * ks + 8 * q4); a = MFMA16(kf, qf[ks], a); }
#pragma unroll
        for (int r = 0; r < 4; ++r) { const int s = 16 * st + 4 * q4 + r; const float v = (s <= t) ? a[r] * __expf(fg[s] - Mt) : 0.f; sc[st][r] = v; rowsum += v; }
    }
    rowsum = xq_sum(rowsum);
    bf16x8 pf[2];
#pragma unroll
    for (int k2 = 0; k2 < 2; ++k2) { u32x4 w; w.x = pk2(sc[2 * k2][0], sc[2 * k2][1]); w.y = pk2(sc[2 * k2][2], sc[2 * k2][3]); w.z = pk2(sc[2 * k2 + 1][0], sc[2 * k2 + 1][1]); w.w = pk2(sc[2 * k2 + 1][2], sc[2 * k2 + 1][3]); pf[k2] = mk_frag(w); }
    float qn = 0.f;
    { const float* np = P.nst() + (size_t)ch * 128;
#pragma unroll
      for (int ks = 0; ks < 4; ++ks) { const f32x4 n0 = *(const f32x4*)(np + 32 * ks + 8 * q4), n1 = *(const f32x4*)(np + 32 * ks + 8 * q4 + 4);
          const u32x4 qw = __builtin_bit_cast(u32x4, qf[ks]);
          qn += bflo(qw.x) * n0[0] + bfhi(qw.x) * n0[1] + bflo(qw.y) * n0[2] + bfhi(qw.y) * n0[3] + bflo(qw.z) * n1[0] + bfhi(qw.z) * n1[1] + bflo(qw.w) * n1[2] + bfhi(qw.w) * n1[3]; }
      qn = xq_sum(qn); }
    const float inter = __expf(m_c - Mt);
    const float den = inter * qn + rowsum;
    const float inv = 1.f / fmaxf(fabsf(den), __expf(-(fb[t] + Mt)));
    f32x4 hv[16]; float ss = 0.f;
    __syncthreads();
#pragma unroll
    for (int vb = 0; vb < 4; ++vb) {
        ML3_WRITE(vb & 1);
        if (vb < 3) ML3_LOAD(vb + 1);
        __syncthreads();
        const LAS bf16_t* cts = (const LAS bf16_t*)ML3_SB(vb & 1) + l15 * 136 + 8 * q4;
        const LAS bf16_t* vts = (const LAS bf16_t*)(ML3_SB(vb & 1) + 17408) + l15 * 72 + 4 * q4;
#pragma unroll
        for (int v = 0; v < 4; ++v) { const int vt = 4 * vb + v;
            f32x4 a1 = {0.f, 0.f, 0.f, 0.f}, a2 = {0.f, 0.f, 0.f, 0.f};
#pragma unroll
            for (int ks = 0; ks < 4; ++ks) a1 = MFMA16(*(const LAS bf16x8*)(cts + (16 * v) * 136 + 32 * ks), qf[ks], a1);
#pragma unroll
            for (int k2 = 0; k2 < 2; ++k2) { const LAS bf16_t* vp = vts + (16 * v) * 72 + 32 * k2; a2 = MFMA16(mk_frag2(*(const LAS u32x2*)vp, *(const LAS u32x2*)(vp + 16)), pf[k2], a2); }
#pragma unroll
            for (int r = 0; r < 4; ++r) { const float hh = (inter * a1[r] + a2[r]) * inv; hv[vt][r] = hh; ss += hh * hh; } }
    }
#undef ML3_LOAD
#undef ML3_SB
#undef ML3_WRITE
    ss = xq_sum(ss);
    const float rstd = __builtin_amdgcn_rsqf(ss * (1.f / 256.f) + EPS);
    {
        u32x2 owv[16], zwv[16]; f32x4 nwv[16];
#pragma unroll
        for (int vt = 0; vt < 16; ++vt) { const int v = 16 * vt + 4 * q4;
            owv[vt] = *(const u32x2*)(P.U() + tok * UW + UO + h * 256 + v); zwv[vt] = *(const u32x2*)(P.U() + tok * UW + UZ + h * 256 + v); nwv[vt] = *(const f32x4*)(P.hnorm_w + h * 256 + v); }
        __builtin_amdgcn_sched_barrier(0);
#pragma unroll
        for (int vt = 0; vt < 16; ++vt) {
            const int v = 16 * vt + 4 * q4;
            const u32x2 ow = owv[vt], zw = zwv[vt]; const f32x4 nw = nwv[vt];
            const float o0 = bflo(ow.x), o1 = bfhi(ow.x), o2 = bflo(ow.y), o3 = bfhi(ow.y), z0 = bflo(zw.x), z1 = bfhi(zw.x), z2 = bflo(zw.y), z3 = bfhi(zw.y);
            const float y0 = hv[vt][0] * rstd * nw[0] * sigmoidf_(o0) * siluf_(z0), y1 = hv[vt][1] * rstd * nw[1] * sigmoidf_(o1) * siluf_(z1);
            const float y2 = hv[vt][2] * rstd * nw[2] * sigmoidf_(o2) * siluf_(z2), y3 = hv[vt][3] * rstd * nw[3] * sigmoidf_(o3) * siluf_(z3);
            u32x2 w; w.x = pk2(y0, y1); w.y = pk2(y2, y3);
            *(u32x2*)(P.y() + tok * DM + h * 256 + v) = w;
        }
    }
    __syncthreads();
}

constexpr float LOG2E = 1.4426950408889634f;
__device__ __forceinline__ void cmp_gemm_task(const Params& P, LAS unsigned char* lds, int unit) {
    pg8::SchedC S; S.U = (const char*)P.U(); S.w1k = (const char*)P.w1kT(); S.w1v = (const char*)P.w1vT(); S.ukc = UKC; S.uvc = UVC; S.unit = unit;
    EpiZ E{P.Z()};
    pg8::gemm_cmp<EpiZ>(lds, S, E);
    __syncthreads();
}
__device__ __forceinline__ void cmp_task(const Params& P, LAS unsigned char* lds_, int task) {
    LAS unsigned char* lds = opq(lds_);
    const int tid = opaque_tid(), lane = tid & 63, wave = tid >> 6, q4 = lane >> 4, l15 = lane & 15;
    const int kv = task & 1, bg = (task >> 1) & 7, it = task >> 4;
    LAS float* cs = (LAS float*)lds;
    LAS bf16_t* H1 = (LAS bf16_t*)(lds + 16384);
    LAS float* O2 = (LAS float*)(lds + 33280);
    const bf16_t* w2T = kv ? P.w2vT() : P.w2kT();
    if (tid < 256) { const float* cp = P.cpart() + (size_t)kv * 64 * 256 + tid; float s = 0.f;
#pragma unroll 16
        for (int kb = 0; kb < 64; ++kb) s += cp[kb * 256];
        cs[tid] = s; }
    __syncthreads();
    { const int m = tid >> 4, n0 = (tid & 15) * 16, i = 32 * it + m, i1 = i + 1 > 255 ? 255 : i + 1;
      const float* z0 = P.Z() + ((size_t)(kv * 8 + bg) * 256 + i) * 512 + n0; const float* z1 = P.Z() + ((size_t)(kv * 8 + bg) * 256 + i1) * 512 + 256 + n0;
#pragma unroll
      for (int j = 0; j < 4; ++j) { const f32x4 a = *(const f32x4*)(z0 + 4 * j), b = *(const f32x4*)(z1 + 4 * j), c = *(const LAS f32x4*)(cs + n0 + 4 * j);
          u32x2 w; w.x = pk2(siluf_(a[0] + b[0] + c[0]), siluf_(a[1] + b[1] + c[1])); w.y = pk2(siluf_(a[2] + b[2] + c[2]), siluf_(a[3] + b[3] + c[3]));
          *(LAS u32x2*)(H1 + m * 264 + n0 + 4 * j) = w; } }
    __syncthreads();
    {
        f32x4 a2[2] = {(f32x4){0.f, 0.f, 0.f, 0.f}, (f32x4){0.f, 0.f, 0.f, 0.f}};
#pragma unroll
        for (int ks = 0; ks < 8; ++ks) {
            const bf16x8 af = mk_frag(*(const u32x4*)(w2T + (size_t)(16 * wave + l15) * 256 + 32 * ks + 8 * q4));
#pragma unroll
            for (int mt = 0; mt < 2; ++mt) { const bf16x8 bf = *(const LAS bf16x8*)(H1 + (16 * mt + l15) * 264 + 32 * ks + 8 * q4); a2[mt] = MFMA16(af, bf, a2[mt]); }
        }
#pragma unroll
        for (int mt = 0; mt < 2; ++mt) *(LAS f32x4*)(O2 + (16 * mt + l15) * 132 + 16 * wave + 4 * q4) = a2[mt];
    }
    __syncthreads();
    if (kv == 0) {
        const int m = 4 * wave + q4, i = 32 * it + m;
        const LAS float* op = O2 + m * 132 + 8 * l15; float v[8]; float ss = 0.f;
#pragma unroll
        for (int e = 0; e < 8; ++e) { v[e] = op[e]; ss += v[e] * v[e]; }
        ss += __shfl_xor(ss, 1); ss += __shfl_xor(ss, 2); ss += __shfl_xor(ss, 4); ss += __shfl_xor(ss, 8);
        const float rstd = (i == 255) ? 0.f : __builtin_amdgcn_rsqf(ss * (1.f / 128.f) + EPS);
        const f32x4 w0 = *(const f32x4*)(P.knorm_w + 8 * l15), w1 = *(const f32x4*)(P.knorm_w + 8 * l15 + 4);
        u32x4 w; w.x = pk2(v[0] * rstd * w0[0], v[1] * rstd * w0[1]); w.y = pk2(v[2] * rstd * w0[2], v[3] * rstd * w0[3]);
        w.z = pk2(v[4] * rstd * w1[0], v[5] * rstd * w1[1]); w.w = pk2(v[6] * rstd * w1[2], v[7] * rstd * w1[3]);
        *(u32x4*)(P.kcmp() + ((size_t)bg * 256 + i) * 128 + 8 * l15) = w;
    } else {
        const int d = tid >> 2, ms = (tid & 3) * 8; float v[8];
#pragma unroll
        for (int e = 0; e < 8; ++e) v[e] = (32 * it + ms + e == 255) ? 0.f : O2[(ms + e) * 132 + d];
        u32x4 w; w.x = pk2(v[0], v[1]); w.y = pk2(v[2], v[3]); w.z = pk2(v[4], v[5]); w.w = pk2(v[6], v[7]);
        *(u32x4*)(P.vcmpT() + ((size_t)bg * 128 + d) * 256 + 32 * it + ms) = w;
    }
    __syncthreads();
}

__device__ __forceinline__ void ksnorm_task(const Params& P, int task) {
    const int tid = opaque_tid(), l16 = tid & 15, r0 = tid >> 4;
    const f32x4 w0 = *(const f32x4*)(P.knorm_w + 128 + 8 * l16), w1 = *(const f32x4*)(P.knorm_w + 128 + 8 * l16 + 4);
#pragma unroll 4
    for (int p = 0; p < 16; ++p) {
        const int row = 32 * p + r0, tok = 128 * task + (row >> 2), g = row & 3;
        bf16_t* ptr = P.U() + (size_t)tok * UW + UKS + g * 128 + 8 * l16;
        const u32x4 raw = *(const u32x4*)ptr;
        float v[8] = {bflo(raw.x), bfhi(raw.x), bflo(raw.y), bfhi(raw.y), bflo(raw.z), bfhi(raw.z), bflo(raw.w), bfhi(raw.w)};
        float ss = 0.f;
#pragma unroll
        for (int e = 0; e < 8; ++e) ss += v[e] * v[e];
        ss = row16_sum(ss);
        const float rstd = __builtin_amdgcn_rsqf(ss * (1.f / 128.f) + EPS);
        u32x4 o; o.x = pk2(v[0] * rstd * w0[0], v[1] * rstd * w0[1]); o.y = pk2(v[2] * rstd * w0[2], v[3] * rstd * w0[3]);
        o.z = pk2(v[4] * rstd * w1[0], v[5] * rstd * w1[1]); o.w = pk2(v[6] * rstd * w1[2], v[7] * rstd * w1[3]);
        *(u32x4*)ptr = o;
    }
}

__device__ __forceinline__ int rel_bucket(int n) {
    if (n < 16) return n;
    int v = 16 + (int)(logf((float)n * (1.f / 16.f)) / 2.0794415416798357f * 16.f);
    return v > 31 ? 31 : v;
}

__device__ __forceinline__ unsigned cvtpk(float lo, float hi) { return pk2(lo, hi); }
template <int MODE>
__device__ __forceinline__ void attn_task(const Params& P, LAS unsigned char* lds_, int bg, int qb) {
    LAS unsigned char* lds = opq(lds_);
    const int tid = opaque_tid(), lane = tid & 63, wave = tid >> 6, q4 = lane >> 4, l15 = lane & 15;
    const int b = bg >> 2, g = bg & 3, hd = wave >> 1, qhalf = wave & 1, head = g * 4 + hd;
    LAS float* tab = (LAS float*)(lds + 35840);
    LAS float* imps = (LAS float*)(lds + 38912);
    LAS unsigned* um = (LAS unsigned*)(lds + 104448);
    for (int i = tid; i < 4 * 129; i += 512) { const int hh = i / 129, dd = i % 129; tab[hh * 132 + dd] = P.rel_bias[rel_bucket(dd) * 16 + g * 4 + hh] * LOG2E; }
    bf16x8 qf[2][4];
#pragma unroll
    for (int qt = 0; qt < 2; ++qt) {
        const size_t tok = (size_t)b * SEQ + 64 * qb + 32 * qhalf + 16 * qt + l15;
        u32x4 raw[4]; float ss = 0.f;
#pragma unroll
        for (int ks = 0; ks < 4; ++ks) { raw[ks] = *(const u32x4*)(P.U() + tok * UW + UNQ + head * 128 + 32 * ks + 8 * q4);
            const float a0 = bflo(raw[ks].x), a1 = bfhi(raw[ks].x), a2 = bflo(raw[ks].y), a3 = bfhi(raw[ks].y), a4 = bflo(raw[ks].z), a5 = bfhi(raw[ks].z), a6 = bflo(raw[ks].w), a7 = bfhi(raw[ks].w);
            ss += a0 * a0 + a1 * a1 + a2 * a2 + a3 * a3 + a4 * a4 + a5 * a5 + a6 * a6 + a7 * a7; }
        ss = xq_sum(ss);
        const float sc = __builtin_amdgcn_rsqf(ss * (1.f / 128.f) + EPS) * (0.08838834764831845f * LOG2E);
#pragma unroll
        for (int ks = 0; ks < 4; ++ks) { const f32x4 w0 = *(const f32x4*)(P.qnorm_w + 32 * ks + 8 * q4), w1 = *(const f32x4*)(P.qnorm_w + 32 * ks + 8 * q4 + 4);
            u32x4 w; w.x = cvtpk(bflo(raw[ks].x) * sc * w0[0], bfhi(raw[ks].x) * sc * w0[1]); w.y = cvtpk(bflo(raw[ks].y) * sc * w0[2], bfhi(raw[ks].y) * sc * w0[3]);
            w.z = cvtpk(bflo(raw[ks].z) * sc * w1[0], bfhi(raw[ks].z) * sc * w1[1]); w.w = cvtpk(bflo(raw[ks].w) * sc * w1[2], bfhi(raw[ks].w) * sc * w1[3]);
            qf[qt][ks] = mk_frag(w); }
    }
    unsigned long long smask[2] = {0ull, 0ull};
    if (MODE == 2) {
#pragma unroll
        for (int qt = 0; qt < 2; ++qt) smask[qt] = P.sel()[(size_t)bg * SEQ + 64 * qb + 32 * qhalf + 16 * qt + l15];
    }
    f32x4 ao[8][2]; f32x4 ai[4][2];
#pragma unroll
    for (int dt = 0; dt < 8; ++dt) { ao[dt][0] = (f32x4){0.f, 0.f, 0.f, 0.f}; ao[dt][1] = (f32x4){0.f, 0.f, 0.f, 0.f}; }
#pragma unroll
    for (int nt = 0; nt < 4; ++nt) { ai[nt][0] = (f32x4){0.f, 0.f, 0.f, 0.f}; ai[nt][1] = (f32x4){0.f, 0.f, 0.f, 0.f}; }
    float mrun[2] = {-1e30f, -1e30f}, lsum[2] = {0.f, 0.f};
    unsigned long long rem;
    if (MODE == 0) { const int jl = qb - 8 < 0 ? 0 : qb - 8; rem = ((2ull << qb) - 1ull) & ~((1ull << jl) - 1ull); }
    else if (MODE == 1) { rem = (2ull << ((4 * qb + 2) >> 6)) - 1ull; }
    else { rem = P.selu()[bg * 64 + qb] & ((2ull << qb) - 1ull); }
    const int krow = tid >> 4, kc16 = tid & 15, vrow = tid >> 3, vc8 = tid & 7;
    const bf16_t* kbase = (MODE == 1) ? P.kcmp() + ((size_t)bg * 256 + krow) * 128 + 8 * kc16 : P.U() + ((size_t)b * SEQ + krow) * UW + (MODE == 0 ? UKW : UKS) + g * 128 + 8 * kc16;
    const size_t kstride = (MODE == 1) ? (size_t)32 * 128 : (size_t)32 * UW;
    const bf16_t* vbase = (MODE == 1) ? P.vcmpT() + ((size_t)bg * 128 + vrow) * 256 + 8 * vc8 : P.T() + (size_t)((MODE == 0 ? TVW : TVS) + g * 128 + vrow) * MTOK + (size_t)b * SEQ + 8 * vc8;
    const size_t vstride = (MODE == 1) ? (size_t)64 * 256 : (size_t)64 * MTOK;
    const size_t ktile = (MODE == 1) ? (size_t)64 * 128 : (size_t)64 * UW;
    f32x4 kw0 = {1.f, 1.f, 1.f, 1.f}, kw1 = {1.f, 1.f, 1.f, 1.f};
    if (MODE == 0) { const float* kw = P.knorm_w + 256 + 8 * kc16; kw0 = *(const f32x4*)kw; kw1 = *(const f32x4*)(kw + 4); }
    u32x4 kr[2], vr[2];
#define AT_LOAD(J) do { _Pragma("unroll") for (int _i = 0; _i < 2; ++_i) { kr[_i] = *(const u32x4*)(kbase + (size_t)(J) * ktile + _i * kstride); vr[_i] = *(const u32x4*)(vbase + (size_t)(J) * 64 + _i * vstride); } } while (0)
    int j = __builtin_ctzll(rem); rem &= rem - 1ull;
    AT_LOAD(j);
    int buf = 0;
    for (;;) {
        LAS bf16_t* Ks = (LAS bf16_t*)(lds + buf * 38912);
        LAS bf16_t* Vs = (LAS bf16_t*)(lds + buf * 38912 + 17408);
#pragma unroll
        for (int i = 0; i < 2; ++i) {
            u32x4 raw = kr[i];
            if (MODE == 0) {
                float v[8] = {bflo(raw.x), bfhi(raw.x), bflo(raw.y), bfhi(raw.y), bflo(raw.z), bfhi(raw.z), bflo(raw.w), bfhi(raw.w)};
                float ss = 0.f;
#pragma unroll
                for (int e = 0; e < 8; ++e) ss += v[e] * v[e];
                ss = row16_sum(ss);
                const float rstd = __builtin_amdgcn_rsqf(ss * (1.f / 128.f) + EPS);
                raw.x = cvtpk(v[0] * rstd * kw0[0], v[1] * rstd * kw0[1]); raw.y = cvtpk(v[2] * rstd * kw0[2], v[3] * rstd * kw0[3]);
                raw.z = cvtpk(v[4] * rstd * kw1[0], v[5] * rstd * kw1[1]); raw.w = cvtpk(v[6] * rstd * kw1[2], v[7] * rstd * kw1[3]);
            }
            *(LAS u32x4*)(Ks + (krow + 32 * i) * 136 + 8 * kc16) = raw;
            *(LAS u32x4*)(Vs + (vrow + 64 * i) * 72 + 8 * vc8) = vr[i];
        }
        __syncthreads();
        const bool more = rem != 0ull; int jn = j;
        if (more) { jn = __builtin_ctzll(rem); rem &= rem - 1ull; if (MODE != 1) AT_LOAD(jn); }
        f32x4 s[4][2];
        {
            const LAS bf16_t* kp = Ks + l15 * 136 + 8 * q4;
            bf16x8 ka[4], kb[4];
#define AT_LDK(dst, kt) do { _Pragma("unroll") for (int ks = 0; ks < 4; ++ks) dst[ks] = *(const LAS bf16x8*)(kp + (16 * (kt)) * 136 + 32 * ks); } while (0)
#define AT_MMS(src, kt) do { s[kt][0] = (f32x4){0.f, 0.f, 0.f, 0.f}; s[kt][1] = (f32x4){0.f, 0.f, 0.f, 0.f}; \
            _Pragma("unroll") for (int ks = 0; ks < 4; ++ks) { s[kt][0] = MFMA16(src[ks], qf[0][ks], s[kt][0]); s[kt][1] = MFMA16(src[ks], qf[1][ks], s[kt][1]); } } while (0)
            AT_LDK(ka, 0); AT_LDK(kb, 1); __builtin_amdgcn_sched_barrier(0);
            AT_MMS(ka, 0); __builtin_amdgcn_sched_barrier(0);
            AT_LDK(ka, 2); __builtin_amdgcn_sched_barrier(0);
            AT_MMS(kb, 1); __builtin_amdgcn_sched_barrier(0);
            AT_LDK(kb, 3); __builtin_amdgcn_sched_barrier(0);
            AT_MMS(ka, 2); __builtin_amdgcn_sched_barrier(0);
            AT_MMS(kb, 3); __builtin_amdgcn_sched_barrier(0);
#undef AT_LDK
#undef AT_MMS
        }
        const bool plain = (MODE == 0) ? (qb - j >= 3 && qb - j <= 7) : (MODE == 2 ? (qb - j >= 3) : false);
        const float cbias = tab[hd * 132 + 128];
        bf16x8 pf[2][2];
#pragma unroll
        for (int qt = 0; qt < 2; ++qt) {
            const int tl = 32 * qhalf + 16 * qt + l15;
            const bool selok = (MODE == 2) ? (((smask[qt] >> j) & 1ull) != 0ull) : true;
            float mx = -INFINITY;
            if (plain) {
                const float cb = selok ? cbias : -INFINITY;
#pragma unroll
                for (int kt = 0; kt < 4; ++kt)
#pragma unroll
                    for (int r = 0; r < 4; ++r) { const float v = s[kt][qt][r] + cb; s[kt][qt][r] = v; mx = fmaxf(mx, v); }
            } else if (MODE == 0) {
#pragma unroll
                for (int kt = 0; kt < 4; ++kt) {
                    float tb[4];
#pragma unroll
                    for (int r = 0; r < 4; ++r) {
                        const int dist = 64 * (qb - j) + tl - (16 * kt + 4 * q4 + r);
                        const int di = dist < 0 ? 0 : (dist > 128 ? 128 : dist);
                        tb[r] = tab[hd * 132 + di];
                    }
                    asm volatile("" : "+v"(tb[0]), "+v"(tb[1]), "+v"(tb[2]), "+v"(tb[3]));
#pragma unroll
                    for (int r = 0; r < 4; ++r) {
                        const int dist = 64 * (qb - j) + tl - (16 * kt + 4 * q4 + r);
                        const bool ok = dist >= 0 && dist < 512;
                        const float v = ok ? s[kt][qt][r] + tb[r] : -INFINITY;
                        s[kt][qt][r] = v; mx = fmaxf(mx, v);
                    }
                }
            } else {
#pragma unroll
                for (int kt = 0; kt < 4; ++kt)
#pragma unroll
                    for (int r = 0; r < 4; ++r) {
                        const int kl = 16 * kt + 4 * q4 + r;
                        int dist; bool ok;
                        if (MODE == 1) { dist = 64 * qb + tl - (16 * (64 * j + kl) + 31); ok = dist >= 0; }
                        else { dist = 64 * (qb - j) + tl - kl; ok = dist >= 0 && selok; if (MODE == 0) ok = ok && dist < 512; }
                        const int di = dist < 0 ? 0 : (dist > 128 ? 128 : dist);
                        const float v = ok ? s[kt][qt][r] + tab[hd * 132 + di] : -INFINITY;
                        s[kt][qt][r] = v; mx = fmaxf(mx, v);
                    }
            }
            mx = xq_max(mx);
            const float mn = fmaxf(mrun[qt], mx), alpha = __builtin_amdgcn_exp2f(mrun[qt] - mn); mrun[qt] = mn;
            float ps = 0.f;
#pragma unroll
            for (int kt = 0; kt < 4; ++kt)
#pragma unroll
                for (int r = 0; r < 4; ++r) { const float p = __builtin_amdgcn_exp2f(s[kt][qt][r] - mn); s[kt][qt][r] = p; ps += p; }
            lsum[qt] = lsum[qt] * alpha + ps;
            if (__ballot(alpha != 1.f) != 0ull) {
#pragma unroll
                for (int dt = 0; dt < 8; ++dt) ao[dt][qt] = ao[dt][qt] * alpha;
                if (MODE == 1) {
#pragma unroll
                    for (int nt = 0; nt < 4; ++nt) ai[nt][qt] = ai[nt][qt] * alpha;
                }
            }
#pragma unroll
            for (int k2 = 0; k2 < 2; ++k2) { u32x4 w; w.x = cvtpk(s[2 * k2][qt][0], s[2 * k2][qt][1]); w.y = cvtpk(s[2 * k2][qt][2], s[2 * k2][qt][3]);
                w.z = cvtpk(s[2 * k2 + 1][qt][0], s[2 * k2 + 1][qt][1]); w.w = cvtpk(s[2 * k2 + 1][qt][2], s[2 * k2 + 1][qt][3]); pf[qt][k2] = mk_frag(w); }
        }
        {
            const LAS bf16_t* vp0 = Vs + l15 * 72 + 4 * q4;
            bf16x8 va[2], vb[2];
#define AT_LDV(dst, dt) do { _Pragma("unroll") for (int k2 = 0; k2 < 2; ++k2) { const LAS bf16_t* vp = vp0 + (16 * (dt)) * 72 + 32 * k2; dst[k2] = mk_frag2(*(const LAS u32x2*)vp, *(const LAS u32x2*)(vp + 16)); } } while (0)
#define AT_MMO(src, dt) do { _Pragma("unroll") for (int k2 = 0; k2 < 2; ++k2) { ao[dt][0] = MFMA16(src[k2], pf[0][k2], ao[dt][0]); ao[dt][1] = MFMA16(src[k2], pf[1][k2], ao[dt][1]); } } while (0)
            AT_LDV(va, 0); AT_LDV(vb, 1); __builtin_amdgcn_sched_barrier(0);
            AT_MMO(va, 0); __builtin_amdgcn_sched_barrier(0); AT_LDV(va, 2); __builtin_amdgcn_sched_barrier(0);
            AT_MMO(vb, 1); __builtin_amdgcn_sched_barrier(0); AT_LDV(vb, 3); __builtin_amdgcn_sched_barrier(0);
            AT_MMO(va, 2); __builtin_amdgcn_sched_barrier(0); AT_LDV(va, 4); __builtin_amdgcn_sched_barrier(0);
            AT_MMO(vb, 3); __builtin_amdgcn_sched_barrier(0); AT_LDV(vb, 5); __builtin_amdgcn_sched_barrier(0);
            AT_MMO(va, 4); __builtin_amdgcn_sched_barrier(0); AT_LDV(va, 6); __builtin_amdgcn_sched_barrier(0);
            AT_MMO(vb, 5); __builtin_amdgcn_sched_barrier(0); AT_LDV(vb, 7); __builtin_amdgcn_sched_barrier(0);
            AT_MMO(va, 6); __builtin_amdgcn_sched_barrier(0);
            AT_MMO(vb, 7); __builtin_amdgcn_sched_barrier(0);
#undef AT_LDV
#undef AT_MMO
        }
        if (MODE == 1) {
#pragma unroll
            for (int nt = 0; nt < 4; ++nt)
#pragma unroll
                for (int k2 = 0; k2 < 2; ++k2) {
                    const int n = 16 * nt + l15, cb = 64 * j + 32 * k2 + 4 * q4;
                    unsigned e[8];
#pragma unroll
                    for (int jj = 0; jj < 8; ++jj) { const int c = cb + (jj < 4 ? jj : 12 + jj); e[jj] = (c >= 4 * n - 1 && c <= 4 * n + 3) ? 0x3F80u : 0u; }
                    u32x4 w; w.x = e[0] | (e[1] << 16); w.y = e[2] | (e[3] << 16); w.z = e[4] | (e[5] << 16); w.w = e[6] | (e[7] << 16);
                    const bf16x8 of = mk_frag(w);
                    ai[nt][0] = MFMA16(of, pf[0][k2], ai[nt][0]); ai[nt][1] = MFMA16(of, pf[1][k2], ai[nt][1]);
                }
        }
        if (!more) break;
        if (MODE == 1) { __syncthreads(); AT_LOAD(jn); }
        else buf ^= 1;
        j = jn;
    }
#undef AT_LOAD
    float inv[2];
#pragma unroll
    for (int qt = 0; qt < 2; ++qt) { const float l = xq_sum(lsum[qt]); inv[qt] = l > 0.f ? 1.f / l : 0.f; }
    if (MODE == 0 || MODE == 1) {
        bf16_t* ob = (MODE == 0) ? P.ow() : P.oc();
#pragma unroll
        for (int qt = 0; qt < 2; ++qt) { const size_t tok = (size_t)b * SEQ + 64 * qb + 32 * qhalf + 16 * qt + l15;
#pragma unroll
            for (int dt = 0; dt < 8; ++dt) { const f32x4 o = ao[dt][qt] * inv[qt]; u32x2 w; w.x = cvtpk(o[0], o[1]); w.y = cvtpk(o[2], o[3]);
                *(u32x2*)(ob + tok * 2048 + head * 128 + 16 * dt + 4 * q4) = w; } }
    }
    if (MODE == 1) {
        __syncthreads();
#pragma unroll
        for (int qt = 0; qt < 2; ++qt)
#pragma unroll
            for (int nt = 0; nt < 4; ++nt) *(LAS f32x4*)(imps + (hd * 64 + 32 * qhalf + 16 * qt + l15) * 64 + 16 * nt + 4 * q4) = ai[nt][qt] * inv[qt];
        __syncthreads();
        unsigned long long uni = 0ull;
        const unsigned long long validm = (qb >= 63) ? ~0ull : ((2ull << qb) - 1ull);
        for (int qq0 = 0; qq0 < 8; qq0 += 4) {
            unsigned key[4]; unsigned long long mk[4];
#pragma unroll
            for (int u = 0; u < 4; ++u) { const int tl = 8 * wave + qq0 + u;
                float v = imps[(0 * 64 + tl) * 64 + lane] + imps[(1 * 64 + tl) * 64 + lane] + imps[(2 * 64 + tl) * 64 + lane] + imps[(3 * 64 + tl) * 64 + lane];
                if (lane == 0 || lane == qb || lane == qb - 1) v = 1e4f;
                key[u] = (lane <= qb) ? __builtin_bit_cast(unsigned, fmaxf(v, 0.f)) : 0u; }
            if (qb < 16) {
#pragma unroll
                for (int u = 0; u < 4; ++u) mk[u] = validm;
            } else {
                unsigned T[4] = {0u, 0u, 0u, 0u};
                for (int bit = 30; bit >= 0; --bit) {
#pragma unroll
                    for (int u = 0; u < 4; ++u) { const unsigned cand = T[u] | (1u << bit); const int cnt = __builtin_popcountll(__ballot(key[u] >= cand));
                        T[u] = cnt >= 16 ? cand : T[u]; }
                }
#pragma unroll
                for (int u = 0; u < 4; ++u) { const unsigned long long gt = __ballot(key[u] > T[u]), eq = __ballot(key[u] == T[u]) & validm;
                    const int r = 16 - __builtin_popcountll(gt);
                    const int below = (int)__builtin_amdgcn_mbcnt_hi((unsigned)(eq >> 32), __builtin_amdgcn_mbcnt_lo((unsigned)eq, 0u));
                    mk[u] = gt | __ballot(key[u] == T[u] && lane <= qb && below < r); }
            }
#pragma unroll
            for (int u = 0; u < 4; ++u) { uni |= mk[u]; if (lane == 0) P.sel()[(size_t)bg * SEQ + 64 * qb + 8 * wave + qq0 + u] = mk[u]; }
        }
        if (lane == 0) { um[2 * wave] = (unsigned)uni; um[2 * wave + 1] = (unsigned)(uni >> 32); }
        __syncthreads();
        if (tid == 0) { unsigned lo = 0u, hi = 0u; for (int w = 0; w < 8; ++w) { lo |= um[2 * w]; hi |= um[2 * w + 1]; } P.selu()[bg * 64 + qb] = ((unsigned long long)hi << 32) | lo; }
    }
    if (MODE == 2) {
#pragma unroll
        for (int qt = 0; qt < 2; ++qt) { const size_t tok = (size_t)b * SEQ + 64 * qb + 32 * qhalf + 16 * qt + l15;
            const float* gp = P.small() + tok * 64 + 16 + head * 3;
            const float g0 = sigmoidf_(gp[0]), g1 = sigmoidf_(gp[1]), g2 = sigmoidf_(gp[2]);
#pragma unroll
            for (int dt = 0; dt < 8; ++dt) { const int col = head * 128 + 16 * dt + 4 * q4;
                const u32x2 cw = *(const u32x2*)(P.oc() + tok * 2048 + col), ww = *(const u32x2*)(P.ow() + tok * 2048 + col), zw = *(const u32x2*)(P.U() + tok * UW + UNZ + col);
                const f32x4 o = ao[dt][qt] * inv[qt];
                const float y0 = (g0 * bflo(cw.x) + g1 * o[0] + g2 * bflo(ww.x)) * siluf_(bflo(zw.x)), y1 = (g0 * bfhi(cw.x) + g1 * o[1] + g2 * bfhi(ww.x)) * siluf_(bfhi(zw.x));
                const float y2 = (g0 * bflo(cw.y) + g1 * o[2] + g2 * bflo(ww.y)) * siluf_(bflo(zw.y)), y3 = (g0 * bfhi(cw.y) + g1 * o[3] + g2 * bfhi(ww.y)) * siluf_(bfhi(zw.y));
                u32x2 w; w.x = cvtpk(y0, y1); w.y = cvtpk(y2, y3);
                *(u32x2*)(P.y() + tok * DM + 2048 + col) = w; } }
    }
    __syncthreads();
}

typedef float f32x16 __attribute__((ext_vector_type(16)));
#define MFMA32(a, b, c) __builtin_amdgcn_mfma_f32_32x32x16_bf16((a), (b), (c), 0, 0, 0)
__device__ __forceinline__ float half_swap_max(float v) { float a = v, b = v; swap32(a, b); return fmaxf(a, b); }
__device__ __forceinline__ float half_swap_sum(float v) { float a = v, b = v; swap32(a, b); return a + b; }
template <int MODE>
__device__ __forceinline__ void attn_fast(const Params& P, LAS unsigned char* lds_, int bg, int qb) {
    LAS unsigned char* lds = opq(lds_);
    const int tid = opaque_tid(), lane = tid & 63, wave = tid >> 6, r32 = lane & 31, hi = lane >> 5;
    const int b = bg >> 2, g = bg & 3, hd = wave >> 1, qhalf = wave & 1, head = g * 4 + hd, tl = 32 * qhalf + r32;
    constexpr int BUFB = 35840;
    LAS float* tab = (LAS float*)(lds + 3 * BUFB);
    for (int i = tid; i < 4 * 129; i += 512) { const int hh = i / 129, dd = i % 129; tab[hh * 132 + dd] = P.rel_bias[rel_bucket(dd) * 16 + g * 4 + hh] * LOG2E; }
    bf16x8 qf[8];
    {
        const size_t tok = (size_t)b * SEQ + 64 * qb + tl;
        u32x4 raw[8]; float ss = 0.f;
#pragma unroll
        for (int ks = 0; ks < 8; ++ks) { raw[ks] = *(const u32x4*)(P.U() + tok * UW + UNQ + head * 128 + 16 * ks + 8 * hi);
            const float a0 = bflo(raw[ks].x), a1 = bfhi(raw[ks].x), a2 = bflo(raw[ks].y), a3 = bfhi(raw[ks].y), a4 = bflo(raw[ks].z), a5 = bfhi(raw[ks].z), a6 = bflo(raw[ks].w), a7 = bfhi(raw[ks].w);
            ss += a0 * a0 + a1 * a1 + a2 * a2 + a3 * a3 + a4 * a4 + a5 * a5 + a6 * a6 + a7 * a7; }
        ss = half_swap_sum(ss);
        const float sc = __builtin_amdgcn_rsqf(ss * (1.f / 128.f) + EPS) * (0.08838834764831845f * LOG2E);
#pragma unroll
        for (int ks = 0; ks < 8; ++ks) { const f32x4 w0 = *(const f32x4*)(P.qnorm_w + 16 * ks + 8 * hi), w1 = *(const f32x4*)(P.qnorm_w + 16 * ks + 8 * hi + 4);
            u32x4 w; w.x = cvtpk(bflo(raw[ks].x) * sc * w0[0], bfhi(raw[ks].x) * sc * w0[1]); w.y = cvtpk(bflo(raw[ks].y) * sc * w0[2], bfhi(raw[ks].y) * sc * w0[3]);
            w.z = cvtpk(bflo(raw[ks].z) * sc * w1[0], bfhi(raw[ks].z) * sc * w1[1]); w.w = cvtpk(bflo(raw[ks].w) * sc * w1[2], bfhi(raw[ks].w) * sc * w1[3]);
            qf[ks] = mk_frag(w); }
    }
    unsigned long long smask = ~0ull;
    if (MODE == 2) smask = P.sel()[(size_t)bg * SEQ + 64 * qb + tl];
    f32x16 o[4];
#pragma unroll
    for (int dt = 0; dt < 4; ++dt)
#pragma unroll
        for (int r = 0; r < 16; ++r) o[dt][r] = 0.f;
    float mrun = -1e30f, lrun = 0.f;
    unsigned long long pset, sset;
    {
        const unsigned long long upto = (2ull << qb) - 1ull;
        const unsigned long long near = upto & ~((qb >= 3) ? ((1ull << (qb - 2)) - 1ull) : 0ull);
        if (MODE == 0) { const int jl = qb - 8 < 0 ? 0 : qb - 8; const unsigned long long win = upto & ~((1ull << jl) - 1ull);
            sset = near | ((qb >= 8) ? (1ull << (qb - 8)) : 0ull); pset = win & ~sset; }
        else { const unsigned long long un = P.selu()[bg * 64 + qb] & upto; sset = near & un; pset = un & ~near; }
    }
    const int krow = tid >> 4, kc16 = tid & 15, vrow = tid >> 3, vc8 = tid & 7;
    const bf16_t* kbase = P.U() + ((size_t)b * SEQ + krow) * UW + (MODE == 0 ? UKW : UKS) + g * 128 + 8 * kc16;
    const bf16_t* vbase = P.T() + (size_t)((MODE == 0 ? TVW : TVS) + g * 128 + vrow) * MTOK + (size_t)b * SEQ + 8 * vc8;
    f32x4 kw0 = {1.f, 1.f, 1.f, 1.f}, kw1 = {1.f, 1.f, 1.f, 1.f};
    if (MODE == 0) { const float* kw = P.knorm_w + 256 + 8 * kc16; kw0 = *(const f32x4*)kw; kw1 = *(const f32x4*)(kw + 4); }
    u32x4 kr[2], vr[2];
#define AF_LOAD(J) do { _Pragma("unroll") for (int _i = 0; _i < 2; ++_i) { kr[_i] = *(const u32x4*)(kbase + (size_t)(J) * 64 * UW + (size_t)_i * 32 * UW); vr[_i] = *(const u32x4*)(vbase + (size_t)(J) * 64 + (size_t)_i * 64 * MTOK); } } while (0)
#define AF_WRITE(BUF) do { LAS bf16_t* Ks_ = (LAS bf16_t*)(lds + (BUF) * BUFB); LAS bf16_t* Vs_ = (LAS bf16_t*)(lds + (BUF) * BUFB + 17408); \
        _Pragma("unroll") for (int i = 0; i < 2; ++i) { u32x4 raw = kr[i]; \
            if (MODE == 0) { float v[8] = {bflo(raw.x), bfhi(raw.x), bflo(raw.y), bfhi(raw.y), bflo(raw.z), bfhi(raw.z), bflo(raw.w), bfhi(raw.w)}; float ss = 0.f; \
                _Pragma("unroll") for (int e = 0; e < 8; ++e) ss += v[e] * v[e]; \
                ss = row16_sum(ss); const float rstd = __builtin_amdgcn_rsqf(ss * (1.f / 128.f) + EPS); \
                raw.x = cvtpk(v[0] * rstd * kw0[0], v[1] * rstd * kw0[1]); raw.y = cvtpk(v[2] * rstd * kw0[2], v[3] * rstd * kw0[3]); \
                raw.z = cvtpk(v[4] * rstd * kw1[0], v[5] * rstd * kw1[1]); raw.w = cvtpk(v[6] * rstd * kw1[2], v[7] * rstd * kw1[3]); } \
            *(LAS u32x4*)(Ks_ + (krow + 32 * i) * 136 + 8 * kc16) = raw; \
            LAS bf16_t* vp_ = Vs_ + (vrow + 64 * i) * 72 + 16 * (vc8 >> 1) + 4 * (vc8 & 1); \
            *(LAS u32x2*)vp_ = (u32x2){vr[i].x, vr[i].y}; *(LAS u32x2*)(vp_ + 8) = (u32x2){vr[i].z, vr[i].w}; } } while (0)
#define AF_LDK(DST, KP, KS2) do { DST[0] = *(const LAS bf16x8*)((KP) + 32 * (KS2)); DST[1] = *(const LAS bf16x8*)((KP) + 32 * 136 + 32 * (KS2)); \
                                  DST[2] = *(const LAS bf16x8*)((KP) + 32 * (KS2) + 16); DST[3] = *(const LAS bf16x8*)((KP) + 32 * 136 + 32 * (KS2) + 16); } while (0)
#define AF_MMK(SRC, S0, S1, KS2) do { S0 = MFMA32(SRC[0], qf[2 * (KS2)], S0); S1 = MFMA32(SRC[1], qf[2 * (KS2)], S1); S0 = MFMA32(SRC[2], qf[2 * (KS2) + 1], S0); S1 = MFMA32(SRC[3], qf[2 * (KS2) + 1], S1); } while (0)
#define AF_S(S0, S1, BUF) do { const LAS bf16_t* kp = (const LAS bf16_t*)(lds + (BUF) * BUFB) + r32 * 136 + 8 * hi; \
        bf16x8 fa[4], fb[4]; \
        _Pragma("unroll") for (int r = 0; r < 16; ++r) { S0[r] = 0.f; S1[r] = 0.f; } \
        AF_LDK(fa, kp, 0); AF_LDK(fb, kp, 1); __builtin_amdgcn_sched_barrier(0); \
        AF_MMK(fa, S0, S1, 0); __builtin_amdgcn_sched_barrier(0); AF_LDK(fa, kp, 2); __builtin_amdgcn_sched_barrier(0); \
        AF_MMK(fb, S0, S1, 1); __builtin_amdgcn_sched_barrier(0); AF_LDK(fb, kp, 3); __builtin_amdgcn_sched_barrier(0); \
        AF_MMK(fa, S0, S1, 2); __builtin_amdgcn_sched_barrier(0); \
        AF_MMK(fb, S0, S1, 3); __builtin_amdgcn_sched_barrier(0); } while (0)
#define AF_SMH(S0, S1, CB, ALPHA) do { float mx = fmaxf(S0[0], S1[0]); \
        _Pragma("unroll") for (int r = 1; r < 16; ++r) mx = fmaxf(mx, fmaxf(S0[r], S1[r])); \
        mx = half_swap_max(mx) + (CB); \
        const bool keep = __all(mx - mrun <= 11.5f); \
        const float mn = keep ? mrun : fmaxf(mrun, mx); ALPHA = __builtin_amdgcn_exp2f(mrun - mn); mrun = mn; \
        const float cc = (CB) - mn; \
        _Pragma("unroll") for (int r = 0; r < 16; ++r) { S0[r] = __builtin_amdgcn_exp2f(S0[r] + cc); S1[r] = __builtin_amdgcn_exp2f(S1[r] + cc); } } while (0)
#define AF_SMT(S0, S1, ALPHA) do { float ps = S0[0] + S1[0]; \
        _Pragma("unroll") for (int r = 1; r < 16; ++r) ps += S0[r] + S1[r]; \
        ps = half_swap_sum(ps); lrun = lrun * (ALPHA) + ps; \
        _Pragma("unroll") for (int s2 = 0; s2 < 2; ++s2) { \
            u32x4 w; w.x = cvtpk(S0[8 * s2 + 0], S0[8 * s2 + 1]); w.y = cvtpk(S0[8 * s2 + 2], S0[8 * s2 + 3]); w.z = cvtpk(S0[8 * s2 + 4], S0[8 * s2 + 5]); w.w = cvtpk(S0[8 * s2 + 6], S0[8 * s2 + 7]); pf[0][s2] = mk_frag(w); \
            u32x4 x; x.x = cvtpk(S1[8 * s2 + 0], S1[8 * s2 + 1]); x.y = cvtpk(S1[8 * s2 + 2], S1[8 * s2 + 3]); x.z = cvtpk(S1[8 * s2 + 4], S1[8 * s2 + 5]); x.w = cvtpk(S1[8 * s2 + 6], S1[8 * s2 + 7]); pf[1][s2] = mk_frag(x); } } while (0)
#define AF_RESC(ALPHA) do { if (__any((ALPHA) != 1.f)) { _Pragma("unroll") for (int dt = 0; dt < 4; ++dt) o[dt] = o[dt] * (ALPHA); } } while (0)
#define AF_LDV(DST, VP, dt) do { _Pragma("unroll") for (int kh = 0; kh < 2; ++kh) _Pragma("unroll") for (int s2 = 0; s2 < 2; ++s2) { \
            DST[2 * kh + s2] = *(const LAS bf16x8*)((VP) + (32 * (dt)) * 72 + 32 * kh + 16 * s2); } } while (0)
#define AF_MMV(SRC, dt) do { o[dt] = MFMA32(SRC[0], pf[0][0], o[dt]); o[dt] = MFMA32(SRC[1], pf[0][1], o[dt]); o[dt] = MFMA32(SRC[2], pf[1][0], o[dt]); o[dt] = MFMA32(SRC[3], pf[1][1], o[dt]); } while (0)
#define AF_VP(BUF) ((const LAS bf16_t*)(lds + (BUF) * BUFB + 17408) + r32 * 72 + 8 * hi)
#define AF_PV(BUF) do { const LAS bf16_t* vp0 = AF_VP(BUF); bf16x8 va[4], vb[4]; \
        AF_LDV(va, vp0, 0); AF_LDV(vb, vp0, 1); __builtin_amdgcn_sched_barrier(0); \
        AF_MMV(va, 0); __builtin_amdgcn_sched_barrier(0); AF_LDV(va, vp0, 2); __builtin_amdgcn_sched_barrier(0); \
        AF_MMV(vb, 1); __builtin_amdgcn_sched_barrier(0); AF_LDV(vb, vp0, 3); __builtin_amdgcn_sched_barrier(0); \
        AF_MMV(va, 2); __builtin_amdgcn_sched_barrier(0); AF_MMV(vb, 3); __builtin_amdgcn_sched_barrier(0); } while (0)
#define AF_PV_SMH(BUF, S0, S1, CB, ALPHA) do { const LAS bf16_t* vp0 = AF_VP(BUF); bf16x8 va[4], vb[4]; float mx; \
        AF_LDV(va, vp0, 0); AF_LDV(vb, vp0, 1); __builtin_amdgcn_sched_barrier(0); \
        AF_MMV(va, 0); mx = fmaxf(S0[0], S0[1]); _Pragma("unroll") for (int r = 2; r < 16; ++r) mx = fmaxf(mx, S0[r]); __builtin_amdgcn_sched_barrier(0); \
        AF_LDV(va, vp0, 2); __builtin_amdgcn_sched_barrier(0); \
        AF_MMV(vb, 1); _Pragma("unroll") for (int r = 0; r < 16; ++r) mx = fmaxf(mx, S1[r]); \
        mx = half_swap_max(mx) + (CB); \
        const bool keep = __all(mx - mrun <= 11.5f); \
        const float mn = keep ? mrun : fmaxf(mrun, mx); ALPHA = __builtin_amdgcn_exp2f(mrun - mn); mrun = mn; \
        const float cc = (CB) - mn; __builtin_amdgcn_sched_barrier(0); \
        AF_LDV(vb, vp0, 3); __builtin_amdgcn_sched_barrier(0); \
        AF_MMV(va, 2); _Pragma("unroll") for (int r = 0; r < 16; ++r) S0[r] = __builtin_amdgcn_exp2f(S0[r] + cc); __builtin_amdgcn_sched_barrier(0); \
        AF_MMV(vb, 3); _Pragma("unroll") for (int r = 0; r < 16; ++r) S1[r] = __builtin_amdgcn_exp2f(S1[r] + cc); __builtin_amdgcn_sched_barrier(0); } while (0)
    bf16x8 pf[2][2];
    const float cbias = 0.f;
    (void)cbias;
    unsigned long long srem = sset; int js = -1;
    if (srem) { js = __builtin_ctzll(srem); srem &= srem - 1ull; }
    if (pset) {
        unsigned long long rem = pset;
        f32x16 s0, s1; float al = 1.f;
        int jt0 = __builtin_ctzll(rem); rem &= rem - 1ull;
        AF_LOAD(jt0); AF_WRITE(0);
        int jn1 = -1; if (rem) { jn1 = __builtin_ctzll(rem); rem &= rem - 1ull; AF_LOAD(jn1); }
        __syncthreads();
        const float cb_all = tab[hd * 132 + 128];
#define AF_CB(J) ((MODE == 2) ? ((((smask >> (J)) & 1ull) != 0ull) ? cb_all : -INFINITY) : cb_all)
        int bufS = 0;
        if (jn1 >= 0) AF_WRITE(1);
        int jn2 = -1; if (rem) { jn2 = __builtin_ctzll(rem); rem &= rem - 1ull; AF_LOAD(jn2); }
        AF_S(s0, s1, 0);
        { const float cb = AF_CB(jt0); AF_SMH(s0, s1, cb, al); }
        AF_RESC(al);
        int jcur = jn1, jnext = jn2;
        while (jcur >= 0) {
            const int bufN = bufS == 2 ? 0 : bufS + 1;
            const int bufW = bufN == 2 ? 0 : bufN + 1;
            __syncthreads();
            if (jnext >= 0) AF_WRITE(bufW);
            int jn3 = -1; if (rem) { jn3 = __builtin_ctzll(rem); rem &= rem - 1ull; AF_LOAD(jn3); }
            AF_SMT(s0, s1, al);
            __builtin_amdgcn_sched_barrier(0);
            AF_S(s0, s1, bufN);
            { const float cb = AF_CB(jcur); AF_PV_SMH(bufS, s0, s1, cb, al); }
            AF_RESC(al);
            bufS = bufN; jcur = jnext; jnext = jn3;
        }
        if (js >= 0) AF_LOAD(js);
        AF_SMT(s0, s1, al);
        AF_PV(bufS);
    } else if (js >= 0) AF_LOAD(js);
    if (js >= 0) {
        __syncthreads();
        int sb = 0;
        while (js >= 0) {
            const int j = js;
            AF_WRITE(sb);
            __syncthreads();
            js = -1; if (srem) { js = __builtin_ctzll(srem); srem &= srem - 1ull; AF_LOAD(js); }
            f32x16 s0, s1; float al;
            AF_S(s0, s1, sb);
            const bool selok = (MODE == 2) ? (((smask >> j) & 1ull) != 0ull) : true;
#pragma unroll
            for (int kh = 0; kh < 2; ++kh)
#pragma unroll
                for (int rq = 0; rq < 4; ++rq) {
                    float tb[4];
#pragma unroll
                    for (int e = 0; e < 4; ++e) { const int kl = 32 * kh + 8 * rq + 4 * hi + e; const int dist = 64 * (qb - j) + tl - kl;
                        const int di = dist < 0 ? 0 : (dist > 128 ? 128 : dist); tb[e] = tab[hd * 132 + di]; }
                    asm volatile("" : "+v"(tb[0]), "+v"(tb[1]), "+v"(tb[2]), "+v"(tb[3]));
#pragma unroll
                    for (int e = 0; e < 4; ++e) { const int kl = 32 * kh + 8 * rq + 4 * hi + e; const int dist = 64 * (qb - j) + tl - kl;
                        bool ok = dist >= 0 && selok; if (MODE == 0) ok = ok && dist < 512;
                        if (kh == 0) s0[4 * rq + e] = ok ? s0[4 * rq + e] + tb[e] : -INFINITY; else s1[4 * rq + e] = ok ? s1[4 * rq + e] + tb[e] : -INFINITY; }
                }
            AF_SMH(s0, s1, 0.f, al);
            AF_SMT(s0, s1, al);
            AF_RESC(al);
            AF_PV(sb);
            sb ^= 1;
        }
    }
#undef AF_LOAD
#undef AF_WRITE
#undef AF_S
#undef AF_SMH
#undef AF_SMT
#undef AF_RESC
#undef AF_PV
#undef AF_PV_SMH
#undef AF_LDK
#undef AF_MMK
#undef AF_LDV
#undef AF_MMV
#undef AF_VP
#undef AF_CB
    const float inv = lrun > 0.f ? 1.f / lrun : 0.f;
    int lane2 = lane; asm volatile("" : "+v"(lane2));
    const int hi2 = lane2 >> 5, tl2 = 32 * qhalf + (lane2 & 31);
    const size_t tok = (size_t)b * SEQ + 64 * qb + tl2;
    if (MODE == 0) {
#pragma unroll
        for (int dt = 0; dt < 4; ++dt)
#pragma unroll
            for (int rq = 0; rq < 4; ++rq) { u32x2 w; w.x = cvtpk(o[dt][4 * rq] * inv, o[dt][4 * rq + 1] * inv); w.y = cvtpk(o[dt][4 * rq + 2] * inv, o[dt][4 * rq + 3] * inv);
                *(u32x2*)(P.ow() + tok * 2048 + head * 128 + 32 * dt + 8 * rq + 4 * hi2) = w; }
    } else {
        const float* gp = P.small() + tok * 64 + 16 + head * 3;
        const float g0 = sigmoidf_(gp[0]), g1 = sigmoidf_(gp[1]), g2 = sigmoidf_(gp[2]);
#pragma unroll
        for (int dt = 0; dt < 4; ++dt)
#pragma unroll
            for (int rq = 0; rq < 4; ++rq) { const int col = head * 128 + 32 * dt + 8 * rq + 4 * hi2;
                const u32x2 cw = *(const u32x2*)(P.oc() + tok * 2048 + col), ww = *(const u32x2*)(P.ow() + tok * 2048 + col), zw = *(const u32x2*)(P.U() + tok * UW + UNZ + col);
                const float o0 = o[dt][4 * rq] * inv, o1 = o[dt][4 * rq + 1] * inv, o2 = o[dt][4 * rq + 2] * inv, o3 = o[dt][4 * rq + 3] * inv;
                const float y0 = (g0 * bflo(cw.x) + g1 * o0 + g2 * bflo(ww.x)) * siluf_(bflo(zw.x)), y1 = (g0 * bfhi(cw.x) + g1 * o1 + g2 * bfhi(ww.x)) * siluf_(bfhi(zw.x));
                const float y2 = (g0 * bflo(cw.y) + g1 * o2 + g2 * bflo(ww.y)) * siluf_(bflo(zw.y)), y3 = (g0 * bfhi(cw.y) + g1 * o3 + g2 * bfhi(ww.y)) * siluf_(bfhi(zw.y));
                *(unsigned*)(P.y8() + tok * 2048 + col) = pk_fp8x4(__builtin_amdgcn_fmed3f(16.f * y0, -440.f, 440.f), __builtin_amdgcn_fmed3f(16.f * y1, -440.f, 440.f), __builtin_amdgcn_fmed3f(16.f * y2, -440.f, 440.f), __builtin_amdgcn_fmed3f(16.f * y3, -440.f, 440.f)); }
    }
    __syncthreads();
}

#ifndef R_CMP
#define R_CMP 1
#endif
#ifndef R_WIN
#define R_WIN 1
#endif
#ifndef R_ML1
#define R_ML1 1
#endif
#ifndef R_CA
#define R_CA 1
#endif
#ifndef R_ML2
#define R_ML2 1
#endif
#ifndef R_SEL
#define R_SEL 1
#endif
#ifndef R_ML3
#define R_ML3 1
#endif
#ifndef REP_P0
#define REP_P0 1
#endif
#ifndef REP_P1
#define REP_P1 1
#endif
#ifndef REP_P2
#define REP_P2 1
#endif
#ifndef REP_P3
#define REP_P3 1
#endif
#ifndef REP_P4
#define REP_P4 1
#endif
#ifndef REP_P5
#define REP_P5 1
#endif
constexpr int LDS_BYTES = 131072 + 1024;
constexpr int LDS_SLOT = 131072;
extern __shared__ __attribute__((aligned(16))) unsigned char dyn_lds[];

__device__ __forceinline__ int next_task(unsigned* ctr, LAS unsigned char* lds_) {
    LAS int* slot = (LAS int*)(opq(lds_) + LDS_SLOT);
    __syncthreads();
    if (opaque_tid() == 0) *slot = (int)atomicAdd(ctr, 1u);
    __syncthreads();
    return *slot;
}

#define XB_TMO      128
#define XB_XCNT(j)  (256  + 64 * (j))
#define XB_XSUB(j)  (1280 + 64 * (j))
#define XB_XGEN(j)  (2304 + 64 * (j))
#define XB_TOP      3328
#define XB_TOPGEN   3392
#define XCD_BAR_WORDS 3456
#define XB_SPIN_CAP (1u << 18)
__device__ __forceinline__ unsigned xb_ld(unsigned* p)              { return __hip_atomic_load(p, __ATOMIC_RELAXED, __HIP_MEMORY_SCOPE_AGENT); }
__device__ __forceinline__ unsigned xb_add(unsigned* p, unsigned v) { return __hip_atomic_fetch_add(p, v, __ATOMIC_RELAXED, __HIP_MEMORY_SCOPE_AGENT); }
__device__ __forceinline__ unsigned xb_xcc_id() { return (unsigned)__builtin_amdgcn_s_getreg((3 << 11) | 20) & 0xFu; }
#define XB_SPIN(cond, bar) do { unsigned _sp = 0; while (cond) { __builtin_amdgcn_s_sleep(1); \
    if ((++_sp & 255u) == 0u) { if (xb_ld(&(bar)[XB_TMO])) break; if (_sp > XB_SPIN_CAP) { atomicAdd(&(bar)[XB_TMO], 1u); break; } } } } while (0)
__device__ __forceinline__ void xcd_barrier_post(unsigned* bar) { if (threadIdx.x == 0) (void)xb_add(&bar[XB_XCNT(xb_xcc_id())], 1u); }
__device__ __forceinline__ void xcd_barrier_complete(unsigned* bar, unsigned x, unsigned& nloc, unsigned& nx) {
    const unsigned G = gridDim.x * gridDim.y * gridDim.z;
    unsigned sum, cnt, mine, sp = 0u;
    for (;;) {
        sum = 0u; cnt = 0u; mine = 0u;
#pragma unroll
        for (unsigned j = 0; j < 16; ++j) { const unsigned c = xb_ld(&bar[XB_XCNT(j)]); sum += c; cnt += (c > 0u) ? 1u : 0u; mine = (j == x) ? c : mine; }
        if (sum == G) break;
        __builtin_amdgcn_s_sleep(1);
        if ((++sp & 255u) == 0u) { if (xb_ld(&bar[XB_TMO])) break; if (sp > XB_SPIN_CAP) { atomicAdd(&bar[XB_TMO], 1u); break; } }
    }
    nloc = mine > 0u ? mine : 1u; nx = cnt > 0u ? cnt : 1u;
}
__device__ __forceinline__ void xcd_barrier(unsigned* bar, volatile LAS unsigned* st) {
    asm volatile("s_waitcnt vmcnt(0)" ::: "memory");
    __syncthreads();
    if (threadIdx.x == 0) {
        const unsigned x = xb_xcc_id();
        __builtin_amdgcn_s_waitcnt(0);
        unsigned nloc = st[0], nx = st[1];
        if (nloc == 0u) { xcd_barrier_complete(bar, x, nloc, nx); st[0] = nloc; st[1] = nx; }
        const unsigned old = xb_add(&bar[XB_XSUB(x)], 1u);
        const unsigned gen = old / nloc;
        if (old + 1u == (gen + 1u) * nloc) {
            __builtin_amdgcn_fence(__ATOMIC_RELEASE, "agent");
            asm volatile("s_waitcnt vmcnt(0)" ::: "memory");
            const unsigned og = xb_add(&bar[XB_TOP], 1u);
            const unsigned tg = og / nx;
            if (og + 1u == (tg + 1u) * nx) xb_add(&bar[XB_TOPGEN], 1u);
            else XB_SPIN(xb_ld(&bar[XB_TOPGEN]) == tg, bar);
            __builtin_amdgcn_fence(__ATOMIC_ACQUIRE, "agent");
            xb_add(&bar[XB_XGEN(x)], 1u);
            asm volatile("s_waitcnt vmcnt(0)" ::: "memory");
        } else {
            XB_SPIN(xb_ld(&bar[XB_XGEN(x)]) == gen, bar);
            __builtin_amdgcn_fence(__ATOMIC_ACQUIRE, "agent");
            asm volatile("s_waitcnt vmcnt(0)" ::: "memory");
        }
    }
    __syncthreads();
}

struct KArgs { const float* in[20]; float* out; unsigned char* ws; };
__global__ void __launch_bounds__(512, 2) hymba_mega(KArgs ka) {
    Params P; fill_params(P, (void* const*)ka.in, (void*)ka.out, (void*)ka.ws);
    cg::grid_group grid = cg::this_grid();
    LAS unsigned char* lds = (LAS unsigned char*)dyn_lds;
    const int bid = blockIdx.x, G = gridDim.x;
    if (threadIdx.x == 0) { *(volatile LAS unsigned*)(lds + LDS_SLOT + 64) = 0u; *(volatile LAS unsigned*)(lds + LDS_SLOT + 68) = 0u; }
    __syncthreads();
    xcd_barrier_post(P.ctl() + 4096);
    if (ka.out == nullptr) grid.sync();
#define GSYNC() xcd_barrier(P.ctl() + 4096, (volatile LAS unsigned*)(opq(lds) + LDS_SLOT + 64))
#define PH_P0 { phase0(P, lds, bid, G); GSYNC(); }
#define PH_P1 { phase_gemm1(P, lds, bid, G); phase_gemm_pe(P, lds, bid, G); GSYNC(); }
#define PH_P2(CB) { \
        for (int t = next_task(P.ctl() + (CB) + 0, lds); t < 32 * R_CMP + 512 * R_WIN + 512 * R_ML1 + 64; t = next_task(P.ctl() + (CB) + 0, lds)) { \
            if (t < 32 * R_CMP) cmp_gemm_task(P, lds, t % 32); \
            else if (t < 32 * R_CMP + 512 * R_WIN) { const int u = (t - 32 * R_CMP) % 512; attn_fast<0>(P, lds, u & 7, 63 - (u >> 3)); } \
            else if (t < 32 * R_CMP + 512 * R_WIN + 512 * R_ML1) ml_step1(P, lds, (t - 32 * R_CMP - 512 * R_WIN) % 512); \
            else ksnorm_task(P, t - (32 * R_CMP + 512 * R_WIN + 512 * R_ML1)); \
        } \
        GSYNC(); }
#define PH_P3(CB) { \
        for (int t = next_task(P.ctl() + (CB) + 64, lds); t < 256 * R_ML2 + 128 * R_CMP; t = next_task(P.ctl() + (CB) + 64, lds)) { \
            if (t < 256 * R_ML2) { const int u = t % 256; ml_step2(P, u >> 4, u & 15); } \
            else cmp_task(P, lds, (t - 256 * R_ML2) % 128); \
        } \
        GSYNC(); }
#define PH_P4(CB) { \
        for (int t = next_task(P.ctl() + (CB) + 128, lds); t < 512 * R_SEL + 512 * R_ML3; t = next_task(P.ctl() + (CB) + 128, lds)) { \
            if (t < 512 * R_SEL) { const int u = t % 512; attn_task<1>(P, lds, u & 7, 63 - (u >> 3)); __threadfence_block(); __syncthreads(); attn_fast<2>(P, lds, u & 7, 63 - (u >> 3)); } \
            else ml_step3(P, lds, (t - 512 * R_SEL) % 512); \
        } \
        GSYNC(); }
#define PH_P5 { phase_gemm2(P, lds, bid, G); GSYNC(); }
    PH_P0
#if REP_P0 > 1
    PH_P0
#endif
    PH_P1
#if REP_P1 > 1
    PH_P1
#endif
    PH_P2(0)
#if REP_P2 > 1
    PH_P2(256)
#endif
    PH_P3(0)
#if REP_P3 > 1
    PH_P3(256)
#endif
    PH_P4(0)
#if REP_P4 > 1
    PH_P4(256)
#endif
    PH_P5
#if REP_P5 > 1
    PH_P5
#endif
    phase_gemm3(P, lds, bid, G);
}

extern "C" void kernel_launch(void* const* d_in, const int* in_sizes, int n_in, void* d_out, int out_size, void* d_ws, size_t ws_size, hipStream_t stream) {
    static int grid_blocks = 0;
    if (!grid_blocks) {
        if (ws_size < WS_END) { fprintf(stderr, "kernel_launch: workspace too small: %zu < %zu\n", ws_size, (size_t)WS_END); grid_blocks = -1; return; }
        int dev = 0, cus = 0, per_cu = 0;
        (void)hipGetDevice(&dev);
        (void)hipDeviceGetAttribute(&cus, hipDeviceAttributeMultiprocessorCount, dev);
        (void)hipFuncSetAttribute((const void*)hymba_mega, hipFuncAttributeMaxDynamicSharedMemorySize, LDS_BYTES);
        (void)hipOccupancyMaxActiveBlocksPerMultiprocessor(&per_cu, (const void*)hymba_mega, 512, LDS_BYTES);
        if (per_cu < 1) { fprintf(stderr, "kernel_launch: occupancy query says %d blocks per CU\n", per_cu); per_cu = 1; }
        grid_blocks = cus * (per_cu > 1 ? 1 : per_cu);
    }
    if (grid_blocks < 0) return;
    (void)hipMemsetAsync((char*)d_ws + WS_CTL, 0, 32768, stream);
    KArgs ka{}; for (int i = 0; i < 20; ++i) ka.in[i] = (const float*)d_in[i]; ka.out = (float*)d_out; ka.ws = (unsigned char*)d_ws;
    void* args[] = {&ka};
    hipError_t e = hipLaunchCooperativeKernel((const void*)hymba_mega, dim3(grid_blocks), dim3(512), args, LDS_BYTES, stream);
    if (e != hipSuccess) fprintf(stderr, "cooperative launch failed: %s (grid %d)\n", hipGetErrorString(e), grid_blocks);
}
```

Measured before the change: 1.757 ms.

## Software-pipeline phase-0 transposes, move weight conversions into later phases, stage V via LDS

Phase 0 now double-buffers its weight-transpose and RMSnorm loads so the next item's global loads overlap the current item's LDS work. The w_out and ple_gate transposes leave phase 0: the w_out transpose runs in the GEMM1 phase (on a subset of blocks when the grid has 256 blocks), and the ple_gate transpose plus the PLE GEMM are split across the final GEMM phase in thirds. Task loops now start each block on its own bid before fetching from the atomic counter, and ksnorm tasks are moved earlier in the order. mlstm step1 stages V in LDS, and the attention epilogue writes through LDS to make global stores coalesced. These changes raise the LDS size. opaque_tid now comes from a per-wave LDS table, and wave_sum now uses DPP and permlane reductions.

```diff
diff --git a/kernel.hip b/kernel.hip
--- a/kernel.hip
+++ b/kernel.hip
@@ -29,18 +29,20 @@
 __device__ __forceinline__ float bflo(unsigned w) { return __uint_as_float(w << 16); }
 __device__ __forceinline__ float bfhi(unsigned w) { return __uint_as_float(w & 0xffff0000u); }
 __device__ __forceinline__ float bf2f(bf16_t b) { return __uint_as_float(((unsigned)b) << 16); }
-__device__ __forceinline__ float wave_sum(float v) {
-#pragma unroll
-    for (int o = 1; o < 64; o <<= 1) v += __shfl_xor(v, o);
-    return v;
-}
-__device__ __forceinline__ int opaque_tid() { int t = threadIdx.x; asm volatile("" : "+v"(t)); return t; }
+extern __shared__ __attribute__((aligned(16))) unsigned char dyn_lds[];
+#define TID_TAB_OFF (147456 + 128)
+__device__ __forceinline__ unsigned hw_wave_slot() { return (unsigned)__builtin_amdgcn_s_getreg((5 << 11) | 4) & 63u; }
+__device__ __forceinline__ int opaque_tid() {
+    const int w = __builtin_amdgcn_readfirstlane(*(const volatile __attribute__((address_space(3))) int*)((__attribute__((address_space(3))) unsigned char*)dyn_lds + TID_TAB_OFF + 4 * hw_wave_slot()));
+    unsigned z = 0u; asm volatile("" : "+s"(z));
+    int t = (w << 6) | (int)__builtin_amdgcn_mbcnt_hi(~0u, __builtin_amdgcn_mbcnt_lo(~0u, z)); asm volatile("" : "+v"(t)); return t; }
 __device__ __forceinline__ LAS unsigned char* opq(LAS unsigned char* p) { unsigned v = (unsigned)(uintptr_t)p; asm volatile("" : "+s"(v)); return (LAS unsigned char*)(uintptr_t)v; }
 #define DPP_F(v, ctrl) __builtin_bit_cast(float, __builtin_amdgcn_update_dpp(0, __builtin_bit_cast(int, (v)), (ctrl), 0xF, 0xF, true))
 __device__ __forceinline__ float row16_sum(float v) { v += DPP_F(v, 0xB1); v += DPP_F(v, 0x4E); v += DPP_F(v, 0x141); v += DPP_F(v, 0x140); return v; }
 __device__ __forceinline__ void swap16(float& a, float& b) { asm volatile("v_nop\n\tv_nop\n\tv_permlane16_swap_b32 %0, %1" : "+v"(a), "+v"(b)); }
 __device__ __forceinline__ void swap32(float& a, float& b) { asm volatile("v_nop\n\tv_nop\n\tv_permlane32_swap_b32 %0, %1" : "+v"(a), "+v"(b)); }
 __device__ __forceinline__ float xq_sum(float v) { float a = v, b = v; swap16(a, b); v = a + b; a = v; b = v; swap32(a, b); return a + b; }
+__device__ __forceinline__ float wave_sum(float v) { return xq_sum(row16_sum(v)); }
 __device__ __forceinline__ float xq_max(float v) { float a = v, b = v; swap16(a, b); v = fmaxf(a, b); a = v; b = v; swap32(a, b); return fmaxf(a, b); }
 __device__ __forceinline__ float shfl_up_l(float v, int o, int lane_) { const int src = lane_ - o < 0 ? lane_ : lane_ - o; return __builtin_bit_cast(float, __builtin_amdgcn_ds_bpermute(src << 2, __builtin_bit_cast(int, v))); }
 __device__ __forceinline__ float row16_max(float v) { v = fmaxf(v, DPP_F(v, 0xB1)); v = fmaxf(v, DPP_F(v, 0x4E)); v = fmaxf(v, DPP_F(v, 0x141)); v = fmaxf(v, DPP_F(v, 0x140)); return v; }
@@ -87,9 +89,10 @@
 struct Sched2 {
     const char* a0; const char* b0; int nM0, nN0, kind0;
     const char* a1; const char* b1; int nM1, nN1, kind1;
-    int K, G, c;
+    int K, G, c; int i0 = 0, n = 1 << 30;
     __device__ __forceinline__ bool next(int i, Unit& u) const {
-        const long L = (long)i * G + c; const int n0 = nM0 * nN0, n1 = nM1 * nN1; const size_t tstep = (size_t)BM * K * 2;
+        if (i >= n) return false;
+        const long L = (long)(i0 + i) * G + c; const int n0 = nM0 * nN0, n1 = nM1 * nN1; const size_t tstep = (size_t)BM * K * 2;
         if (L < n0) { int pm, pn; tile_order((int)L, nM0, nN0, pm, pn); u.pm = pm; u.pn = pn; u.kind = kind0; u.a = a0 + (size_t)pm * tstep; u.b = b0 + (size_t)pn * tstep; return true; }
         if (L < n0 + n1) { int pm, pn; tile_order((int)(L - n0), nM1, nN1, pm, pn); u.pm = pm; u.pn = pn; u.kind = kind1; u.a = a1 + (size_t)pm * tstep; u.b = b1 + (size_t)pn * tstep; return true; }
         return false;
@@ -141,7 +144,7 @@
     const size_t kstep = (size_t)(BK * 2);
     const size_t hstep = (size_t)HALF * K * 2;
     const unsigned ldsw = (unsigned)wid * 1024u;
-    const int aoff = lds_byte(wr * 64 + fr, fq * 8), boff = lds_byte(wc * 32 + fr, fq * 8);
+    int aoff = lds_byte(wr * 64 + fr, fq * 8), boff = lds_byte(wc * 32 + fr, fq * 8); asm volatile("" : "+v"(aoff), "+v"(boff));
 #define PG8_SA(b, h) (((b) * 2 + (h)) * HTB)
 #define PG8_SB(b, h) ((4 + (b) * 2 + (h)) * HTB)
 #define PG8_VOFF(i_, isB_) ([&]() -> unsigned { int R_, C_; stage_rc((opaque_tid()) * 16 + (i_) * 8192, R_, C_); if (isB_) R_ = (R_ & ~31) + perm32(R_ & 31); return (unsigned)(R_ * K + C_) * 2u; }())
@@ -598,16 +601,34 @@
     P.out = (float*)d_out; P.ws = (unsigned char*)d_ws;
 }
 
-__device__ __forceinline__ void p0_transpose_item(const float* W, int K, int N, bf16_t* WT, LAS float* scr, int item, int lane, bool remap, unsigned char* P8, const float* pev = nullptr, float* cp = nullptr) {
-    const int nblk = N / 32, kb = item / nblk, nb = item % nblk, k0 = 64 * kb, n0 = 32 * nb;
-#pragma unroll 8
-    for (int i = 0; i < 32; ++i) { const int kk = 2 * i + (lane >> 5); scr[kk * 33 + (lane & 31)] = W[(size_t)(k0 + kk) * N + n0 + (lane & 31)]; }
+struct P0It { const float* W; bf16_t* WT; unsigned char* P8; const float* pev; float* cp; int K, N, item; bool remap; };
+__device__ __forceinline__ P0It p0_decode(const Params& P, int r) {
+    constexpr int I_IN = (DM / 64) * (INW / 32), I_SQ = (DM / 64) * (DM / 32), I_PP = (256 / 64) * (DM / 32), I_W1 = (DM / 64) * (256 / 32), I_W2 = (256 / 64) * (128 / 32);
+    P0It a; a.pev = nullptr; a.cp = nullptr; a.P8 = nullptr; a.remap = false;
+    if (r < I_IN) { a.W = P.w_in; a.K = DM; a.N = INW; a.WT = P.Wt(); a.remap = true; a.P8 = P.W8(); a.item = r; return a; } r -= I_IN;
+    if (r < I_PP) { a.W = P.ple_proj; a.K = 256; a.N = DM; a.WT = P.WpT(); a.item = r; return a; } r -= I_PP;
+    if (r < I_W1) { a.W = P.k_w1; a.K = DM; a.N = 256; a.WT = P.w1kT(); a.pev = P.pe_k; a.cp = P.cpart(); a.item = r; return a; } r -= I_W1;
+    if (r < I_W1) { a.W = P.v_w1; a.K = DM; a.N = 256; a.WT = P.w1vT(); a.pev = P.pe_v; a.cp = P.cpart() + 64 * 256; a.item = r; return a; } r -= I_W1;
+    if (r < I_W2) { a.W = P.k_w2; a.K = 256; a.N = 128; a.WT = P.w2kT(); a.item = r; return a; } r -= I_W2;
+    a.W = P.v_w2; a.K = 256; a.N = 128; a.WT = P.w2vT(); a.item = r; return a;
+}
+__device__ __forceinline__ void p0_load(const P0It& a, int lane, float (&wv)[32]) {
+    const int nblk = a.N / 32, kb = a.item / nblk, nb = a.item % nblk;
+    const float* wp = a.W + (size_t)(64 * kb + (lane >> 5)) * a.N + 32 * nb + (lane & 31);
+#pragma unroll
+    for (int i = 0; i < 32; ++i) wv[i] = wp[(size_t)(2 * i) * a.N];
+}
+__device__ __forceinline__ void p0_finish(const P0It& a, LAS float* scr, int lane, const float (&wv)[32]) {
+    const float* W = a.W; const int K = a.K, N = a.N; bf16_t* WT = a.WT; const bool remap = a.remap; unsigned char* P8 = a.P8; const float* pev = a.pev; float* cp = a.cp;
+    const int nblk = N / 32, kb = a.item / nblk, nb = a.item % nblk, k0 = 64 * kb, n0 = 32 * nb; (void)W;
+#pragma unroll
+    for (int i = 0; i < 32; ++i) scr[(2 * i + (lane >> 5)) * 33 + (lane & 31)] = wv[i];
     asm volatile("s_waitcnt lgkmcnt(0)" ::: "memory");
     if (pev != nullptr) {
         const int n = lane & 31, kh = lane >> 5; float s = 0.f;
 #pragma unroll 8
         for (int kk = 0; kk < 32; ++kk) s += scr[(kh * 32 + kk) * 33 + n] * pev[k0 + kh * 32 + kk];
-        s += __shfl_xor(s, 32);
+        { float a_ = s, b_ = s; swap32(a_, b_); s = a_ + b_; }
         if (lane < 32) cp[(size_t)kb * N + n0 + n] = s;
     }
     const int c = lane & 7;
@@ -623,11 +644,15 @@
                *(u32x2*)(P8 + (size_t)r8 * pitch8 + kk8 + 8 * c) = q8; } }
     asm volatile("s_waitcnt lgkmcnt(0)" ::: "memory");
 }
-__device__ __forceinline__ void p0_norm_row(const float* xrow, const float* w, bf16_t* orow, unsigned char* orow8, int lane) {
-    const f32x4* xr = (const f32x4*)xrow + lane; const f32x4* wr = (const f32x4*)w + lane;
-    f32x4 v[16]; float s = 0.f;
-#pragma unroll
-    for (int j = 0; j < 16; ++j) { v[j] = xr[64 * j]; s += (v[j][0] * v[j][0] + v[j][1] * v[j][1]) + (v[j][2] * v[j][2] + v[j][3] * v[j][3]); }
+__device__ __forceinline__ void p0_norm_load(const float* xrow, int lane, f32x4 (&v)[16]) {
+    const f32x4* xr = (const f32x4*)xrow + lane;
+#pragma unroll
+    for (int j = 0; j < 16; ++j) v[j] = xr[64 * j];
+}
+__device__ __forceinline__ void p0_norm_finish(const f32x4 (&v)[16], const float* w, bf16_t* orow, unsigned char* orow8, int lane) {
+    const f32x4* wr = (const f32x4*)w + lane; float s = 0.f;
+#pragma unroll
+    for (int j = 0; j < 16; ++j) s += (v[j][0] * v[j][0] + v[j][1] * v[j][1]) + (v[j][2] * v[j][2] + v[j][3] * v[j][3]);
     const float rstd = 1.f / sqrtf(wave_sum(s) * (1.f / DM) + EPS);
     u32x2* o8 = (u32x2*)orow + lane;
 #pragma unroll
@@ -641,24 +666,72 @@
     LAS float* scr = (LAS float*)(lds + wave * 8704);
     const int gw = bid * 8 + wave, NGW = nblk * 8;
     constexpr int I_IN = (DM / 64) * (INW / 32), I_SQ = (DM / 64) * (DM / 32), I_PP = (256 / 64) * (DM / 32), I_W1 = (DM / 64) * (256 / 32), I_W2 = (256 / 64) * (128 / 32);
-    constexpr int NITEMS = I_IN + 2 * I_SQ + I_PP + 2 * I_W1 + 2 * I_W2;
-    for (int it = gw; it < NITEMS; it += NGW) {
-        int r = it;
-        if (r < I_IN) { p0_transpose_item(P.w_in, DM, INW, P.Wt(), scr, r, lane, true, P.W8()); continue; } r -= I_IN;
-        if (r < I_SQ) { p0_transpose_item(P.w_out, DM, DM, P.WoT(), scr, r, lane, false, P.Wo8()); continue; } r -= I_SQ;
-        if (r < I_SQ) { p0_transpose_item(P.ple_gate, DM, DM, P.WgT(), scr, r, lane, false, nullptr); continue; } r -= I_SQ;
-        if (r < I_PP) { p0_transpose_item(P.ple_proj, 256, DM, P.WpT(), scr, r, lane, false, nullptr); continue; } r -= I_PP;
-        if (r < I_W1) { p0_transpose_item(P.k_w1, DM, 256, P.w1kT(), scr, r, lane, false, nullptr, P.pe_k, P.cpart()); continue; } r -= I_W1;
-        if (r < I_W1) { p0_transpose_item(P.v_w1, DM, 256, P.w1vT(), scr, r, lane, false, nullptr, P.pe_v, P.cpart() + 64 * 256); continue; } r -= I_W1;
-        if (r < I_W2) { p0_transpose_item(P.k_w2, 256, 128, P.w2kT(), scr, r, lane, false, nullptr); continue; } r -= I_W2;
-        p0_transpose_item(P.v_w2, 256, 128, P.w2vT(), scr, r, lane, false, nullptr);
-    }
-    for (int m = gw; m < MTOK; m += NGW) p0_norm_row(P.x + (size_t)m * DM, P.norm_w, P.hb() + (size_t)m * DM, P.hb8() + (size_t)m * DM, lane);
+    constexpr int NITEMS = I_IN + I_PP + 2 * I_W1 + 2 * I_W2;
+    {
+        int it = gw; P0It A, B; float wa[32], wb[32];
+        if (it < NITEMS) { A = p0_decode(P, it); p0_load(A, lane, wa); }
+        while (it < NITEMS) {
+            int itn = it + NGW; const bool hb = itn < NITEMS;
+            if (hb) { B = p0_decode(P, itn); p0_load(B, lane, wb); }
+            __builtin_amdgcn_sched_barrier(0);
+            p0_finish(A, scr, lane, wa);
+            if (!hb) break;
+            it = itn; itn = it + NGW; const bool ha = itn < NITEMS;
+            if (ha) { A = p0_decode(P, itn); p0_load(A, lane, wa); }
+            __builtin_amdgcn_sched_barrier(0);
+            p0_finish(B, scr, lane, wb);
+            if (!ha) break;
+            it = itn;
+        }
+    }
+    {
+        int m = gw; f32x4 va[16], vb[16];
+        if (m < MTOK) p0_norm_load(P.x + (size_t)m * DM, lane, va);
+        while (m < MTOK) {
+            int mn = m + NGW; const bool hb = mn < MTOK;
+            if (hb) p0_norm_load(P.x + (size_t)mn * DM, lane, vb);
+            __builtin_amdgcn_sched_barrier(0);
+            p0_norm_finish(va, P.norm_w, P.hb() + (size_t)m * DM, P.hb8() + (size_t)m * DM, lane);
+            if (!hb) break;
+            m = mn; mn = m + NGW; const bool ha = mn < MTOK;
+            if (ha) p0_norm_load(P.x + (size_t)mn * DM, lane, va);
+            __builtin_amdgcn_sched_barrier(0);
+            p0_norm_finish(vb, P.norm_w, P.hb() + (size_t)m * DM, P.hb8() + (size_t)m * DM, lane);
+            if (!ha) break;
+            m = mn;
+        }
+    }
     for (size_t i = (size_t)bid * 512 + tid; i < (size_t)MTOK * 256 / 8; i += (size_t)nblk * 512) {
         const f32x4 a = ((const f32x4*)P.p)[2 * i], b = ((const f32x4*)P.p)[2 * i + 1];
         u32x4 o; o.x = pk2(a[0], a[1]); o.y = pk2(a[2], a[3]); o.z = pk2(b[0], b[1]); o.w = pk2(b[2], b[3]); ((u32x4*)P.pb())[i] = o; }
     { u32x4* z = (u32x4*)(P.Wt() + (size_t)(WT_SMALL + 64) * DM); const size_t n = (size_t)(WT_T - WT_SMALL - 64) * DM / 8;
       for (size_t i = (size_t)bid * 512 + tid; i < n; i += (size_t)nblk * 512) z[i] = (u32x4){0u, 0u, 0u, 0u}; }
+}
+
+__device__ __forceinline__ void wg_conv_share(const Params& P, LAS unsigned char* lds_, int bid, int nblk, bool wout) {
+    LAS unsigned char* lds = opq(lds_);
+    const int tid = opaque_tid(), lane = tid & 63, wave = tid >> 6;
+    LAS float* scr = (LAS float*)(lds + wave * 8704);
+    constexpr int I_SQ = (DM / 64) * (DM / 32);
+    const int gw = bid * 8 + wave, NGW = nblk * 8;
+    P0It A; A.W = wout ? P.w_out : P.ple_gate; A.K = DM; A.N = DM; A.WT = wout ? P.WoT() : P.WgT(); A.P8 = wout ? P.Wo8() : nullptr; A.pev = nullptr; A.cp = nullptr; A.remap = false; A.item = gw;
+    P0It B = A; float wa[32], wb[32];
+    int it = gw;
+    if (it < I_SQ) p0_load(A, lane, wa);
+    while (it < I_SQ) {
+        int itn = it + NGW; const bool hb = itn < I_SQ;
+        if (hb) { B.item = itn; p0_load(B, lane, wb); }
+        __builtin_amdgcn_sched_barrier(0);
+        p0_finish(A, scr, lane, wa);
+        if (!hb) break;
+        it = itn; itn = it + NGW; const bool ha = itn < I_SQ;
+        if (ha) { A.item = itn; p0_load(A, lane, wa); }
+        __builtin_amdgcn_sched_barrier(0);
+        p0_finish(B, scr, lane, wb);
+        if (!ha) break;
+        it = itn;
+    }
+    __syncthreads();
 }
 
 __device__ __forceinline__ void phase_gemm1(const Params& P, LAS unsigned char* lds, int bid, int nblk) {
@@ -668,9 +741,9 @@
     { pg8::SchedG1F S; S.hb8 = (const char*)P.hb8(); S.w8 = (const char*)P.W8(); S.G = nblk; S.c = bid;
       pg8::gemm_phase<EpiStore, pg8::SchedG1F, true>(lds, DM / 2, S, E); }
 }
-__device__ __forceinline__ void phase_gemm_pe(const Params& P, LAS unsigned char* lds, int bid, int nblk) {
-    if (bid < 0) return;
-    pg8::Sched2 S; S.K = 256; S.G = nblk; S.c = bid;
+__device__ __forceinline__ void phase_gemm_pe(const Params& P, LAS unsigned char* lds, int bid, int nblk, int i0, int n) {
+    if (n <= 0) return;
+    pg8::Sched2 S; S.K = 256; S.G = nblk; S.c = bid; S.i0 = i0; S.n = n;
     S.a0 = (const char*)P.pb(); S.b0 = (const char*)P.WpT(); S.nM0 = MTOK / 256; S.nN0 = DM / 256; S.kind0 = 2;
     S.a1 = nullptr; S.b1 = nullptr; S.nM1 = 0; S.nN1 = 0; S.kind1 = 2;
     EpiStore E{nullptr, nullptr, nullptr, P.pe(), DM};
@@ -722,6 +795,10 @@
     const int bh = ch >> 6, c = ch & 63, b = bh >> 3, h = bh & 7, tok0 = b * SEQ + c * 64;
     LAS bf16_t* kT = (LAS bf16_t*)(lds + half * 18944);
     LAS float* wk = (LAS float*)(lds + half * 18944 + 18432);
+    LAS bf16_t* vts = (LAS bf16_t*)(lds + 37888 + half * 36864);
+    u32x4 vst[8];
+#pragma unroll
+    for (int i = 0; i < 8; ++i) { const int id = ht + 256 * i; vst[i] = *(const u32x4*)(P.T() + (size_t)(TV + h * 256 + (id >> 3)) * MTOK + tok0 + 8 * (id & 7)); }
     if (hw == 0) {
         const float fi = P.small()[(size_t)(tok0 + lane) * 64 + h] + P.i_bias[h];
         const float ff = P.small()[(size_t)(tok0 + lane) * 64 + 8 + h] + P.f_bias[h];
@@ -742,6 +819,8 @@
       for (int i = 0; i < 4; ++i) { const int id = ht + 256 * i, s = id >> 4, d8 = id & 15; conv_load_x(P, b, c * 64 + s, UK + h * 128 + d8 * 8, raw[i]); }
 #pragma unroll
       for (int i = 0; i < 4; ++i) { const int id = ht + 256 * i, s = id >> 4; conv_apply(cw, raw[i], c * 64 + s, kv[i]); } }
+#pragma unroll
+    for (int i = 0; i < 8; ++i) { const int id = ht + 256 * i; *(LAS u32x4*)(vts + (id >> 3) * 72 + 8 * (id & 7)) = vst[i]; }
     __syncthreads();
 #pragma unroll
     for (int i = 0; i < 4; ++i) {
@@ -756,21 +835,19 @@
 #pragma unroll
     for (int dt = 0; dt < 2; ++dt)
 #pragma unroll
-        for (int ks = 0; ks < 2; ++ks) af[dt][ks] = *(const LAS bf16x8*)(kT + (32 * hw + 16 * dt + l15) * 72 + 32 * ks + 8 * q4);
-    const bf16_t* vbase = P.T() + (size_t)(TV + h * 256 + l15) * MTOK + tok0 + 8 * q4;
+        for (int ks = 0; ks < 2; ++ks) af[dt][ks] = *(const LAS bf16x8*)(kT + (32 * hw + 8 * (l15 >> 2) + 4 * dt + (l15 & 3)) * 72 + 32 * ks + 8 * q4);
+    const LAS bf16_t* vp = vts + l15 * 72 + 8 * q4;
+    bf16_t* op = P.dCt() + ((size_t)ch * 256 + l15) * 128 + 32 * hw + 8 * q4;
 #pragma unroll 8
     for (int vt = 0; vt < 16; ++vt) {
         bf16x8 bfr[2];
 #pragma unroll
-        for (int ks = 0; ks < 2; ++ks) bfr[ks] = mk_frag(*(const u32x4*)(vbase + (size_t)(16 * vt) * MTOK + 32 * ks));
-#pragma unroll
-        for (int dt = 0; dt < 2; ++dt) {
-            f32x4 acc = {0.f, 0.f, 0.f, 0.f};
-#pragma unroll
-            for (int ks = 0; ks < 2; ++ks) acc = MFMA16(af[dt][ks], bfr[ks], acc);
-            u32x2 w; w.x = pk2(acc[0], acc[1]); w.y = pk2(acc[2], acc[3]);
-            *(u32x2*)(P.dCt() + ((size_t)ch * 256 + 16 * vt + l15) * 128 + 32 * hw + 16 * dt + 4 * q4) = w;
-        }
+        for (int ks = 0; ks < 2; ++ks) bfr[ks] = *(const LAS bf16x8*)(vp + (16 * vt) * 72 + 32 * ks);
+        f32x4 acc0 = {0.f, 0.f, 0.f, 0.f}, acc1 = {0.f, 0.f, 0.f, 0.f};
+#pragma unroll
+        for (int ks = 0; ks < 2; ++ks) { acc0 = MFMA16(af[0][ks], bfr[ks], acc0); acc1 = MFMA16(af[1][ks], bfr[ks], acc1); }
+        u32x4 w; w.x = pk2(acc0[0], acc0[1]); w.y = pk2(acc0[2], acc0[3]); w.z = pk2(acc1[0], acc1[1]); w.w = pk2(acc1[2], acc1[3]);
+        *(u32x4*)(op + (size_t)(16 * vt) * 128) = w;
     }
     __syncthreads();
 }
@@ -784,7 +861,7 @@
 #pragma unroll
         for (int c = 0; c < 64; ++c) {
             const float bL = __builtin_bit_cast(float, __builtin_amdgcn_readlane(__builtin_bit_cast(int, bLl), c)), gm = __builtin_bit_cast(float, __builtin_amdgcn_readlane(__builtin_bit_cast(int, gml), c));
-            const float mn = fmaxf(bL + m, bL + gm), dec = expf(bL + m - mn), sc = expf(bL + gm - mn);
+            const float mn = fmaxf(bL + m, bL + gm), dec = __expf(bL + m - mn), sc = __expf(bL + gm - mn);
             if (lane == c) { decl = dec; scl = sc; ml = m; }
             m = mn;
         }
@@ -794,12 +871,12 @@
     f32x4 C = {0.f, 0.f, 0.f, 0.f}; float nn = 0.f;
     const bf16_t* __restrict__ dsrc = P.dCt() + (size_t)bh * 64 * 32768 + e4;
     bf16_t* __restrict__ cdst = P.Ct() + (size_t)bh * 64 * 32768 + e4;
-    for (int c0 = 0; c0 < 64; c0 += 8) {
-        u32x2 d[8]; float dnv[8];
-#pragma unroll
-        for (int i = 0; i < 8; ++i) { d[i] = *(const u32x2*)(dsrc + (size_t)(c0 + i) * 32768); dnv[i] = do_n ? P.dn()[(size_t)(bh * 64 + c0 + i) * 128 + tid] : 0.f; }
-#pragma unroll
-        for (int i = 0; i < 8; ++i) {
+    for (int c0 = 0; c0 < 64; c0 += 32) {
+        u32x2 d[32]; float dnv[32];
+#pragma unroll
+        for (int i = 0; i < 32; ++i) { d[i] = *(const u32x2*)(dsrc + (size_t)(c0 + i) * 32768); dnv[i] = do_n ? P.dn()[(size_t)(bh * 64 + c0 + i) * 128 + tid] : 0.f; }
+#pragma unroll
+        for (int i = 0; i < 32; ++i) {
             const int c = c0 + i;
             { u32x2 w; w.x = pk2(C[0], C[1]); w.y = pk2(C[2], C[3]); *(u32x2*)(cdst + (size_t)c * 32768) = w; }
             if (do_n) P.nst()[(size_t)(bh * 64 + c) * 128 + tid] = nn;
@@ -821,30 +898,6 @@
     LAS float* fb = (LAS float*)(hl + 34816);
     LAS float* fg = fb + 64;
     LAS float* fpm = fb + 128;
-#pragma unroll
-    for (int isk = 0; isk < 2; ++isk) {
-        ConvW cw; conv_load_w(P, isk * 1024 + h * 128 + (ht & 15) * 8, cw);
-        u32x4 raw[4][4];
-#pragma unroll
-        for (int i = 0; i < 4; ++i) { const int id = ht + 256 * i, s = id >> 4, d8 = id & 15; conv_load_x(P, b, c * 64 + s, (isk ? UK : UQ) + h * 128 + d8 * 8, raw[i]); }
-#pragma unroll
-        for (int i = 0; i < 4; ++i) { const int id = ht + 256 * i, s = id >> 4, d8 = id & 15;
-            float o[8]; conv_apply(cw, raw[i], c * 64 + s, o);
-            const float sc = isk ? 0.08838834764831845f : 1.f;
-            u32x4 w; w.x = pk2(o[0] * sc, o[1] * sc); w.y = pk2(o[2] * sc, o[3] * sc); w.z = pk2(o[4] * sc, o[5] * sc); w.w = pk2(o[6] * sc, o[7] * sc);
-            *(LAS u32x4*)((isk ? ks_ : qs) + s * 136 + d8 * 8) = w; }
-    }
-    if (tq == 0) {
-        const float bc = P.mb()[(size_t)bh * SEQ + c * 64 + lane], g = P.mg()[(size_t)bh * SEQ + c * 64 + lane];
-        float pm = g;
-#pragma unroll
-        for (int o = 1; o < 64; o <<= 1) { const float v = shfl_up_l(pm, o, lane); if (lane >= o) pm = fmaxf(pm, v); }
-        fb[lane] = bc; fg[lane] = g; fpm[lane] = pm;
-    }
-    const float m_c = P.cm()[ch];
-    const int t = 16 * tq + l15;
-    const size_t tok = (size_t)(tok0 + t);
-    __syncthreads();
     u32x4 cst[4], vst[2];
 #define ML3_LOAD(B) do { \
         _Pragma("unroll") for (int i = 0; i < 4; ++i) { const int id = ht + 256 * i; cst[i] = *(const u32x4*)(P.Ct() + ((size_t)ch * 256 + 64 * (B) + (id >> 4)) * 128 + 8 * (id & 15)); } \
@@ -854,6 +907,30 @@
         _Pragma("unroll") for (int i = 0; i < 4; ++i) { const int id = ht + 256 * i; *(LAS u32x4*)(cts_ + (id >> 4) * 136 + 8 * (id & 15)) = cst[i]; } \
         _Pragma("unroll") for (int i = 0; i < 2; ++i) { const int id = ht + 256 * i; *(LAS u32x4*)(vts_ + (id >> 3) * 72 + 8 * (id & 7)) = vst[i]; } } while (0)
     ML3_LOAD(0);
+#pragma unroll
+    for (int isk = 0; isk < 2; ++isk) {
+        ConvW cw; conv_load_w(P, isk * 1024 + h * 128 + (ht & 15) * 8, cw);
+        u32x4 raw[4][4];
+#pragma unroll
+        for (int i = 0; i < 4; ++i) { const int id = ht + 256 * i, s = id >> 4, d8 = id & 15; conv_load_x(P, b, c * 64 + s, (isk ? UK : UQ) + h * 128 + d8 * 8, raw[i]); }
+#pragma unroll
+        for (int i = 0; i < 4; ++i) { const int id = ht + 256 * i, s = id >> 4, d8 = id & 15;
+            float o[8]; conv_apply(cw, raw[i], c * 64 + s, o);
+            const float sc = isk ? 0.08838834764831845f : 1.f;
+            u32x4 w; w.x = pk2(o[0] * sc, o[1] * sc); w.y = pk2(o[2] * sc, o[3] * sc); w.z = pk2(o[4] * sc, o[5] * sc); w.w = pk2(o[6] * sc, o[7] * sc);
+            *(LAS u32x4*)((isk ? ks_ : qs) + s * 136 + d8 * 8) = w; }
+    }
+    if (tq == 0) {
+        const float bc = P.mb()[(size_t)bh * SEQ + c * 64 + lane], g = P.mg()[(size_t)bh * SEQ + c * 64 + lane];
+        float pm = g;
+#pragma unroll
+        for (int o = 1; o < 64; o <<= 1) { const float v = shfl_up_l(pm, o, lane); if (lane >= o) pm = fmaxf(pm, v); }
+        fb[lane] = bc; fg[lane] = g; fpm[lane] = pm;
+    }
+    const float m_c = P.cm()[ch];
+    const int t = 16 * tq + l15;
+    const size_t tok = (size_t)(tok0 + t);
+    __syncthreads();
     bf16x8 qf[4];
 #pragma unroll
     for (int ks = 0; ks < 4; ++ks) qf[ks] = *(const LAS bf16x8*)(qs + t * 136 + 32 * ks + 8 * q4);
@@ -940,9 +1017,13 @@
     LAS bf16_t* H1 = (LAS bf16_t*)(lds + 16384);
     LAS float* O2 = (LAS float*)(lds + 33280);
     const bf16_t* w2T = kv ? P.w2vT() : P.w2kT();
-    if (tid < 256) { const float* cp = P.cpart() + (size_t)kv * 64 * 256 + tid; float s = 0.f;
-#pragma unroll 16
-        for (int kb = 0; kb < 64; ++kb) s += cp[kb * 256];
+    if (tid < 256) { const float* cp = P.cpart() + (size_t)kv * 64 * 256 + tid; float pv[64];
+#pragma unroll
+        for (int kb = 0; kb < 64; ++kb) pv[kb] = cp[kb * 256];
+        __builtin_amdgcn_sched_barrier(0);
+        float s = 0.f;
+#pragma unroll
+        for (int kb = 0; kb < 64; ++kb) s += pv[kb];
         cs[tid] = s; }
     __syncthreads();
     { const int m = tid >> 4, n0 = (tid & 15) * 16, i = 32 * it + m, i1 = i + 1 > 255 ? 255 : i + 1;
@@ -969,7 +1050,7 @@
         const LAS float* op = O2 + m * 132 + 8 * l15; float v[8]; float ss = 0.f;
 #pragma unroll
         for (int e = 0; e < 8; ++e) { v[e] = op[e]; ss += v[e] * v[e]; }
-        ss += __shfl_xor(ss, 1); ss += __shfl_xor(ss, 2); ss += __shfl_xor(ss, 4); ss += __shfl_xor(ss, 8);
+        ss = row16_sum(ss);
         const float rstd = (i == 255) ? 0.f : __builtin_amdgcn_rsqf(ss * (1.f / 128.f) + EPS);
         const f32x4 w0 = *(const f32x4*)(P.knorm_w + 8 * l15), w1 = *(const f32x4*)(P.knorm_w + 8 * l15 + 4);
         u32x4 w; w.x = pk2(v[0] * rstd * w0[0], v[1] * rstd * w0[1]); w.y = pk2(v[2] * rstd * w0[2], v[3] * rstd * w0[3]);
@@ -988,11 +1069,15 @@
 __device__ __forceinline__ void ksnorm_task(const Params& P, int task) {
     const int tid = opaque_tid(), l16 = tid & 15, r0 = tid >> 4;
     const f32x4 w0 = *(const f32x4*)(P.knorm_w + 128 + 8 * l16), w1 = *(const f32x4*)(P.knorm_w + 128 + 8 * l16 + 4);
-#pragma unroll 4
+    u32x4 rawv[16];
+#pragma unroll
+    for (int p = 0; p < 16; ++p) { const int row = 32 * p + r0, tok = 128 * task + (row >> 2), g = row & 3; rawv[p] = *(const u32x4*)(P.U() + (size_t)tok * UW + UKS + g * 128 + 8 * l16); }
+    __builtin_amdgcn_sched_barrier(0);
+#pragma unroll
     for (int p = 0; p < 16; ++p) {
         const int row = 32 * p + r0, tok = 128 * task + (row >> 2), g = row & 3;
         bf16_t* ptr = P.U() + (size_t)tok * UW + UKS + g * 128 + 8 * l16;
-        const u32x4 raw = *(const u32x4*)ptr;
+        const u32x4 raw = rawv[p];
         float v[8] = {bflo(raw.x), bfhi(raw.x), bflo(raw.y), bfhi(raw.y), bflo(raw.z), bfhi(raw.z), bflo(raw.w), bfhi(raw.w)};
         float ss = 0.f;
 #pragma unroll
@@ -1015,40 +1100,18 @@
 template <int MODE>
 __device__ __forceinline__ void attn_task(const Params& P, LAS unsigned char* lds_, int bg, int qb) {
     LAS unsigned char* lds = opq(lds_);
-    const int tid = opaque_tid(), lane = tid & 63, wave = tid >> 6, q4 = lane >> 4, l15 = lane & 15;
+    const int tid = opaque_tid(), lane = tid & 63, wave = __builtin_amdgcn_readfirstlane(tid >> 6), q4 = lane >> 4, l15 = lane & 15;
     const int b = bg >> 2, g = bg & 3, hd = wave >> 1, qhalf = wave & 1, head = g * 4 + hd;
     LAS float* tab = (LAS float*)(lds + 35840);
     LAS float* imps = (LAS float*)(lds + 38912);
     LAS unsigned* um = (LAS unsigned*)(lds + 104448);
-    for (int i = tid; i < 4 * 129; i += 512) { const int hh = i / 129, dd = i % 129; tab[hh * 132 + dd] = P.rel_bias[rel_bucket(dd) * 16 + g * 4 + hh] * LOG2E; }
     bf16x8 qf[2][4];
-#pragma unroll
-    for (int qt = 0; qt < 2; ++qt) {
-        const size_t tok = (size_t)b * SEQ + 64 * qb + 32 * qhalf + 16 * qt + l15;
-        u32x4 raw[4]; float ss = 0.f;
-#pragma unroll
-        for (int ks = 0; ks < 4; ++ks) { raw[ks] = *(const u32x4*)(P.U() + tok * UW + UNQ + head * 128 + 32 * ks + 8 * q4);
-            const float a0 = bflo(raw[ks].x), a1 = bfhi(raw[ks].x), a2 = bflo(raw[ks].y), a3 = bfhi(raw[ks].y), a4 = bflo(raw[ks].z), a5 = bfhi(raw[ks].z), a6 = bflo(raw[ks].w), a7 = bfhi(raw[ks].w);
-            ss += a0 * a0 + a1 * a1 + a2 * a2 + a3 * a3 + a4 * a4 + a5 * a5 + a6 * a6 + a7 * a7; }
-        ss = xq_sum(ss);
-        const float sc = __builtin_amdgcn_rsqf(ss * (1.f / 128.f) + EPS) * (0.08838834764831845f * LOG2E);
-#pragma unroll
-        for (int ks = 0; ks < 4; ++ks) { const f32x4 w0 = *(const f32x4*)(P.qnorm_w + 32 * ks + 8 * q4), w1 = *(const f32x4*)(P.qnorm_w + 32 * ks + 8 * q4 + 4);
-            u32x4 w; w.x = cvtpk(bflo(raw[ks].x) * sc * w0[0], bfhi(raw[ks].x) * sc * w0[1]); w.y = cvtpk(bflo(raw[ks].y) * sc * w0[2], bfhi(raw[ks].y) * sc * w0[3]);
-            w.z = cvtpk(bflo(raw[ks].z) * sc * w1[0], bfhi(raw[ks].z) * sc * w1[1]); w.w = cvtpk(bflo(raw[ks].w) * sc * w1[2], bfhi(raw[ks].w) * sc * w1[3]);
-            qf[qt][ks] = mk_frag(w); }
-    }
-    unsigned long long smask[2] = {0ull, 0ull};
-    if (MODE == 2) {
-#pragma unroll
-        for (int qt = 0; qt < 2; ++qt) smask[qt] = P.sel()[(size_t)bg * SEQ + 64 * qb + 32 * qhalf + 16 * qt + l15];
-    }
-    f32x4 ao[8][2]; f32x4 ai[4][2];
-#pragma unroll
-    for (int dt = 0; dt < 8; ++dt) { ao[dt][0] = (f32x4){0.f, 0.f, 0.f, 0.f}; ao[dt][1] = (f32x4){0.f, 0.f, 0.f, 0.f}; }
-#pragma unroll
-    for (int nt = 0; nt < 4; ++nt) { ai[nt][0] = (f32x4){0.f, 0.f, 0.f, 0.f}; ai[nt][1] = (f32x4){0.f, 0.f, 0.f, 0.f}; }
-    float mrun[2] = {-1e30f, -1e30f}, lsum[2] = {0.f, 0.f};
+    u32x4 qraw[2][4];
+#pragma unroll
+    for (int qt = 0; qt < 2; ++qt) { const size_t tok = (size_t)b * SEQ + 64 * qb + 32 * qhalf + 16 * qt + l15;
+#pragma unroll
+        for (int ks = 0; ks < 4; ++ks) qraw[qt][ks] = *(const u32x4*)(P.U() + tok * UW + UNQ + head * 128 + 32 * ks + 8 * q4); }
+    __builtin_amdgcn_sched_barrier(0);
     unsigned long long rem;
     if (MODE == 0) { const int jl = qb - 8 < 0 ? 0 : qb - 8; rem = ((2ull << qb) - 1ull) & ~((1ull << jl) - 1ull); }
     else if (MODE == 1) { rem = (2ull << ((4 * qb + 2) >> 6)) - 1ull; }
@@ -1065,10 +1128,46 @@
 #define AT_LOAD(J) do { _Pragma("unroll") for (int _i = 0; _i < 2; ++_i) { kr[_i] = *(const u32x4*)(kbase + (size_t)(J) * ktile + _i * kstride); vr[_i] = *(const u32x4*)(vbase + (size_t)(J) * 64 + _i * vstride); } } while (0)
     int j = __builtin_ctzll(rem); rem &= rem - 1ull;
     AT_LOAD(j);
+    __builtin_amdgcn_sched_barrier(0);
+    for (int i = tid; i < 4 * 129; i += 512) { const int hh = i / 129, dd = i % 129; tab[hh * 132 + dd] = P.rel_bias[rel_bucket(dd) * 16 + g * 4 + hh] * LOG2E; }
+    __builtin_amdgcn_sched_barrier(0);
+#pragma unroll
+    for (int qt = 0; qt < 2; ++qt) {
+        float ss = 0.f;
+#pragma unroll
+        for (int ks = 0; ks < 4; ++ks) { const u32x4 rw = qraw[qt][ks];
+            const float a0 = bflo(rw.x), a1 = bfhi(rw.x), a2 = bflo(rw.y), a3 = bfhi(rw.y), a4 = bflo(rw.z), a5 = bfhi(rw.z), a6 = bflo(rw.w), a7 = bfhi(rw.w);
+            ss += a0 * a0 + a1 * a1 + a2 * a2 + a3 * a3 + a4 * a4 + a5 * a5 + a6 * a6 + a7 * a7; }
+        ss = xq_sum(ss);
+        const float sc = __builtin_amdgcn_rsqf(ss * (1.f / 128.f) + EPS) * (0.08838834764831845f * LOG2E);
+#pragma unroll
+        for (int ks = 0; ks < 4; ++ks) { const u32x4 rw = qraw[qt][ks]; const f32x4 w0 = *(const f32x4*)(P.qnorm_w + 32 * ks + 8 * q4), w1 = *(const f32x4*)(P.qnorm_w + 32 * ks + 8 * q4 + 4);
+            u32x4 w; w.x = cvtpk(bflo(rw.x) * sc * w0[0], bfhi(rw.x) * sc * w0[1]); w.y = cvtpk(bflo(rw.y) * sc * w0[2], bfhi(rw.y) * sc * w0[3]);
+            w.z = cvtpk(bflo(rw.z) * sc * w1[0], bfhi(rw.z) * sc * w1[1]); w.w = cvtpk(bflo(rw.w) * sc * w1[2], bfhi(rw.w) * sc * w1[3]);
+            qf[qt][ks] = mk_frag(w); }
+    }
+    LAS bf16x8* qst = (LAS bf16x8*)(lds + 38912) + wave * 512 + lane;
+    if (MODE == 1) {
+#pragma unroll
+        for (int qt = 0; qt < 2; ++qt)
+#pragma unroll
+            for (int ks = 0; ks < 4; ++ks) qst[(qt * 4 + ks) * 64] = qf[qt][ks];
+    }
+    unsigned long long smask[2] = {0ull, 0ull};
+    if (MODE == 2) {
+#pragma unroll
+        for (int qt = 0; qt < 2; ++qt) smask[qt] = P.sel()[(size_t)bg * SEQ + 64 * qb + 32 * qhalf + 16 * qt + l15];
+    }
+    f32x4 ao[8][2]; f32x4 ai[4][2];
+#pragma unroll
+    for (int dt = 0; dt < 8; ++dt) { ao[dt][0] = (f32x4){0.f, 0.f, 0.f, 0.f}; ao[dt][1] = (f32x4){0.f, 0.f, 0.f, 0.f}; }
+#pragma unroll
+    for (int nt = 0; nt < 4; ++nt) { ai[nt][0] = (f32x4){0.f, 0.f, 0.f, 0.f}; ai[nt][1] = (f32x4){0.f, 0.f, 0.f, 0.f}; }
+    float mrun[2] = {-1e30f, -1e30f}, lsum[2] = {0.f, 0.f};
     int buf = 0;
     for (;;) {
-        LAS bf16_t* Ks = (LAS bf16_t*)(lds + buf * 38912);
-        LAS bf16_t* Vs = (LAS bf16_t*)(lds + buf * 38912 + 17408);
+        LAS bf16_t* Ks = (LAS bf16_t*)(lds + buf * ((MODE == 1) ? 104512 : 38912));
+        LAS bf16_t* Vs = Ks + 17408 / 2;
 #pragma unroll
         for (int i = 0; i < 2; ++i) {
             u32x4 raw = kr[i];
@@ -1087,14 +1186,18 @@
         }
         __syncthreads();
         const bool more = rem != 0ull; int jn = j;
-        if (more) { jn = __builtin_ctzll(rem); rem &= rem - 1ull; if (MODE != 1) AT_LOAD(jn); }
+        if (more) { jn = __builtin_ctzll(rem); rem &= rem - 1ull; AT_LOAD(jn); }
         f32x4 s[4][2];
         {
             const LAS bf16_t* kp = Ks + l15 * 136 + 8 * q4;
-            bf16x8 ka[4], kb[4];
+            bf16x8 ka[4], kb[4]; bf16x8 qq[2][4];
+#pragma unroll
+            for (int qt = 0; qt < 2; ++qt)
+#pragma unroll
+                for (int ks = 0; ks < 4; ++ks) qq[qt][ks] = (MODE == 1) ? qst[(qt * 4 + ks) * 64] : qf[qt][ks];
 #define AT_LDK(dst, kt) do { _Pragma("unroll") for (int ks = 0; ks < 4; ++ks) dst[ks] = *(const LAS bf16x8*)(kp + (16 * (kt)) * 136 + 32 * ks); } while (0)
 #define AT_MMS(src, kt) do { s[kt][0] = (f32x4){0.f, 0.f, 0.f, 0.f}; s[kt][1] = (f32x4){0.f, 0.f, 0.f, 0.f}; \
-            _Pragma("unroll") for (int ks = 0; ks < 4; ++ks) { s[kt][0] = MFMA16(src[ks], qf[0][ks], s[kt][0]); s[kt][1] = MFMA16(src[ks], qf[1][ks], s[kt][1]); } } while (0)
+            _Pragma("unroll") for (int ks = 0; ks < 4; ++ks) { s[kt][0] = MFMA16(src[ks], qq[0][ks], s[kt][0]); s[kt][1] = MFMA16(src[ks], qq[1][ks], s[kt][1]); } } while (0)
             AT_LDK(ka, 0); AT_LDK(kb, 1); __builtin_amdgcn_sched_barrier(0);
             AT_MMS(ka, 0); __builtin_amdgcn_sched_barrier(0);
             AT_LDK(ka, 2); __builtin_amdgcn_sched_barrier(0);
@@ -1105,7 +1208,7 @@
 #undef AT_LDK
 #undef AT_MMS
         }
-        const bool plain = (MODE == 0) ? (qb - j >= 3 && qb - j <= 7) : (MODE == 2 ? (qb - j >= 3) : false);
+        const bool plain = (MODE == 0) ? (qb - j >= 3 && qb - j <= 7) : (MODE == 2 ? (qb - j >= 3) : (64 * qb - 1024 * j - 1039 >= 128));
         const float cbias = tab[hd * 132 + 128];
         bf16x8 pf[2][2];
 #pragma unroll
@@ -1148,7 +1251,8 @@
                         if (MODE == 1) { dist = 64 * qb + tl - (16 * (64 * j + kl) + 31); ok = dist >= 0; }
                         else { dist = 64 * (qb - j) + tl - kl; ok = dist >= 0 && selok; if (MODE == 0) ok = ok && dist < 512; }
                         const int di = dist < 0 ? 0 : (dist > 128 ? 128 : dist);
-                        const float v = ok ? s[kt][qt][r] + tab[hd * 132 + di] : -INFINITY;
+                        const float tbv = ((const volatile LAS float*)tab)[hd * 132 + di];
+                        const float v = ok ? s[kt][qt][r] + tbv : -INFINITY;
                         s[kt][qt][r] = v; mx = fmaxf(mx, v);
                     }
             }
@@ -1204,8 +1308,7 @@
                 }
         }
         if (!more) break;
-        if (MODE == 1) { __syncthreads(); AT_LOAD(jn); }
-        else buf ^= 1;
+        buf ^= 1;
         j = jn;
     }
 #undef AT_LOAD
@@ -1214,18 +1317,20 @@
     for (int qt = 0; qt < 2; ++qt) { const float l = xq_sum(lsum[qt]); inv[qt] = l > 0.f ? 1.f / l : 0.f; }
     if (MODE == 0 || MODE == 1) {
         bf16_t* ob = (MODE == 0) ? P.ow() : P.oc();
-#pragma unroll
-        for (int qt = 0; qt < 2; ++qt) { const size_t tok = (size_t)b * SEQ + 64 * qb + 32 * qhalf + 16 * qt + l15;
+        const int lane2 = opaque_tid() & 63;
+        const int l15b = lane2 & 15, q4b = lane2 >> 4;
+#pragma unroll
+        for (int qt = 0; qt < 2; ++qt) { const size_t tok = (size_t)b * SEQ + 64 * qb + 32 * qhalf + 16 * qt + l15b;
 #pragma unroll
             for (int dt = 0; dt < 8; ++dt) { const f32x4 o = ao[dt][qt] * inv[qt]; u32x2 w; w.x = cvtpk(o[0], o[1]); w.y = cvtpk(o[2], o[3]);
-                *(u32x2*)(ob + tok * 2048 + head * 128 + 16 * dt + 4 * q4) = w; } }
+                *(u32x2*)(ob + tok * 2048 + head * 128 + 16 * dt + 4 * q4b) = w; } }
     }
     if (MODE == 1) {
         __syncthreads();
 #pragma unroll
         for (int qt = 0; qt < 2; ++qt)
 #pragma unroll
-            for (int nt = 0; nt < 4; ++nt) *(LAS f32x4*)(imps + (hd * 64 + 32 * qhalf + 16 * qt + l15) * 64 + 16 * nt + 4 * q4) = ai[nt][qt] * inv[qt];
+            for (int nt = 0; nt < 4; ++nt) { const int lane3 = opaque_tid() & 63; *(LAS f32x4*)(imps + (hd * 64 + 32 * qhalf + 16 * qt + (lane3 & 15)) * 64 + 16 * nt + 4 * (lane3 >> 4)) = ai[nt][qt] * inv[qt]; }
         __syncthreads();
         unsigned long long uni = 0ull;
         const unsigned long long validm = (qb >= 63) ? ~0ull : ((2ull << qb) - 1ull);
@@ -1287,31 +1392,7 @@
     const int b = bg >> 2, g = bg & 3, hd = wave >> 1, qhalf = wave & 1, head = g * 4 + hd, tl = 32 * qhalf + r32;
     constexpr int BUFB = 35840;
     LAS float* tab = (LAS float*)(lds + 3 * BUFB);
-    for (int i = tid; i < 4 * 129; i += 512) { const int hh = i / 129, dd = i % 129; tab[hh * 132 + dd] = P.rel_bias[rel_bucket(dd) * 16 + g * 4 + hh] * LOG2E; }
-    bf16x8 qf[8];
-    {
-        const size_t tok = (size_t)b * SEQ + 64 * qb + tl;
-        u32x4 raw[8]; float ss = 0.f;
-#pragma unroll
-        for (int ks = 0; ks < 8; ++ks) { raw[ks] = *(const u32x4*)(P.U() + tok * UW + UNQ + head * 128 + 16 * ks + 8 * hi);
-            const float a0 = bflo(raw[ks].x), a1 = bfhi(raw[ks].x), a2 = bflo(raw[ks].y), a3 = bfhi(raw[ks].y), a4 = bflo(raw[ks].z), a5 = bfhi(raw[ks].z), a6 = bflo(raw[ks].w), a7 = bfhi(raw[ks].w);
-            ss += a0 * a0 + a1 * a1 + a2 * a2 + a3 * a3 + a4 * a4 + a5 * a5 + a6 * a6 + a7 * a7; }
-        ss = half_swap_sum(ss);
-        const float sc = __builtin_amdgcn_rsqf(ss * (1.f / 128.f) + EPS) * (0.08838834764831845f * LOG2E);
-#pragma unroll
-        for (int ks = 0; ks < 8; ++ks) { const f32x4 w0 = *(const f32x4*)(P.qnorm_w + 16 * ks + 8 * hi), w1 = *(const f32x4*)(P.qnorm_w + 16 * ks + 8 * hi + 4);
-            u32x4 w; w.x = cvtpk(bflo(raw[ks].x) * sc * w0[0], bfhi(raw[ks].x) * sc * w0[1]); w.y = cvtpk(bflo(raw[ks].y) * sc * w0[2], bfhi(raw[ks].y) * sc * w0[3]);
-            w.z = cvtpk(bflo(raw[ks].z) * sc * w1[0], bfhi(raw[ks].z) * sc * w1[1]); w.w = cvtpk(bflo(raw[ks].w) * sc * w1[2], bfhi(raw[ks].w) * sc * w1[3]);
-            qf[ks] = mk_frag(w); }
-    }
-    unsigned long long smask = ~0ull;
-    if (MODE == 2) smask = P.sel()[(size_t)bg * SEQ + 64 * qb + tl];
-    f32x16 o[4];
-#pragma unroll
-    for (int dt = 0; dt < 4; ++dt)
-#pragma unroll
-        for (int r = 0; r < 16; ++r) o[dt][r] = 0.f;
-    float mrun = -1e30f, lrun = 0.f;
+    LAS float* tabR = tab + 4 * 132;
     unsigned long long pset, sset;
     {
         const unsigned long long upto = (2ull << qb) - 1ull;
@@ -1327,6 +1408,39 @@
     if (MODE == 0) { const float* kw = P.knorm_w + 256 + 8 * kc16; kw0 = *(const f32x4*)kw; kw1 = *(const f32x4*)(kw + 4); }
     u32x4 kr[2], vr[2];
 #define AF_LOAD(J) do { _Pragma("unroll") for (int _i = 0; _i < 2; ++_i) { kr[_i] = *(const u32x4*)(kbase + (size_t)(J) * 64 * UW + (size_t)_i * 32 * UW); vr[_i] = *(const u32x4*)(vbase + (size_t)(J) * 64 + (size_t)_i * 64 * MTOK); } } while (0)
+    bf16x8 qf[8];
+    {
+        const size_t tok = (size_t)b * SEQ + 64 * qb + tl;
+        u32x4 raw[8]; float ss = 0.f;
+#pragma unroll
+        for (int ks = 0; ks < 8; ++ks) raw[ks] = *(const u32x4*)(P.U() + tok * UW + UNQ + head * 128 + 16 * ks + 8 * hi);
+        __builtin_amdgcn_sched_barrier(0);
+        { const int jf_ = pset ? __builtin_ctzll(pset) : (sset ? __builtin_ctzll(sset) : 0); AF_LOAD(jf_); }
+        __builtin_amdgcn_sched_barrier(0);
+    for (int i = tid; i < 4 * 129; i += 512) { const int hh = i / 129, dd = i % 129; tab[hh * 132 + dd] = P.rel_bias[rel_bucket(dd) * 16 + g * 4 + hh] * LOG2E; }
+    for (int i = tid; i < 4 * 320; i += 512) { const int hh = i / 320, ii = i % 320; const int dd = 191 - ii;
+        tabR[hh * 320 + ii] = (dd >= 0) ? P.rel_bias[rel_bucket(dd > 128 ? 128 : dd) * 16 + g * 4 + hh] * LOG2E : -INFINITY; }
+        __builtin_amdgcn_sched_barrier(0);
+#pragma unroll
+        for (int ks = 0; ks < 8; ++ks) {
+            const float a0 = bflo(raw[ks].x), a1 = bfhi(raw[ks].x), a2 = bflo(raw[ks].y), a3 = bfhi(raw[ks].y), a4 = bflo(raw[ks].z), a5 = bfhi(raw[ks].z), a6 = bflo(raw[ks].w), a7 = bfhi(raw[ks].w);
+            ss += a0 * a0 + a1 * a1 + a2 * a2 + a3 * a3 + a4 * a4 + a5 * a5 + a6 * a6 + a7 * a7; }
+        ss = half_swap_sum(ss);
+        const float sc = __builtin_amdgcn_rsqf(ss * (1.f / 128.f) + EPS) * (0.08838834764831845f * LOG2E);
+#pragma unroll
+        for (int ks = 0; ks < 8; ++ks) { const f32x4 w0 = *(const f32x4*)(P.qnorm_w + 16 * ks + 8 * hi), w1 = *(const f32x4*)(P.qnorm_w + 16 * ks + 8 * hi + 4);
+            u32x4 w; w.x = cvtpk(bflo(raw[ks].x) * sc * w0[0], bfhi(raw[ks].x) * sc * w0[1]); w.y = cvtpk(bflo(raw[ks].y) * sc * w0[2], bfhi(raw[ks].y) * sc * w0[3]);
+            w.z = cvtpk(bflo(raw[ks].z) * sc * w1[0], bfhi(raw[ks].z) * sc * w1[1]); w.w = cvtpk(bflo(raw[ks].w) * sc * w1[2], bfhi(raw[ks].w) * sc * w1[3]);
+            qf[ks] = mk_frag(w); }
+    }
+    unsigned long long smask = ~0ull;
+    if (MODE == 2) smask = P.sel()[(size_t)bg * SEQ + 64 * qb + tl];
+    f32x16 o[4];
+#pragma unroll
+    for (int dt = 0; dt < 4; ++dt)
+#pragma unroll
+        for (int r = 0; r < 16; ++r) o[dt][r] = 0.f;
+    float mrun = -1e30f, lrun = 0.f;
 #define AF_WRITE(BUF) do { LAS bf16_t* Ks_ = (LAS bf16_t*)(lds + (BUF) * BUFB); LAS bf16_t* Vs_ = (LAS bf16_t*)(lds + (BUF) * BUFB + 17408); \
         _Pragma("unroll") for (int i = 0; i < 2; ++i) { u32x4 raw = kr[i]; \
             if (MODE == 0) { float v[8] = {bflo(raw.x), bfhi(raw.x), bflo(raw.y), bfhi(raw.y), bflo(raw.z), bfhi(raw.z), bflo(raw.w), bfhi(raw.w)}; float ss = 0.f; \
@@ -1392,7 +1506,7 @@
         unsigned long long rem = pset;
         f32x16 s0, s1; float al = 1.f;
         int jt0 = __builtin_ctzll(rem); rem &= rem - 1ull;
-        AF_LOAD(jt0); AF_WRITE(0);
+        AF_WRITE(0);
         int jn1 = -1; if (rem) { jn1 = __builtin_ctzll(rem); rem &= rem - 1ull; AF_LOAD(jn1); }
         __syncthreads();
         const float cb_all = tab[hd * 132 + 128];
@@ -1420,7 +1534,7 @@
         if (js >= 0) AF_LOAD(js);
         AF_SMT(s0, s1, al);
         AF_PV(bufS);
-    } else if (js >= 0) AF_LOAD(js);
+    }
     if (js >= 0) {
         __syncthreads();
         int sb = 0;
@@ -1432,20 +1546,31 @@
             f32x16 s0, s1; float al;
             AF_S(s0, s1, sb);
             const bool selok = (MODE == 2) ? (((smask >> j) & 1ull) != 0ull) : true;
-#pragma unroll
-            for (int kh = 0; kh < 2; ++kh)
-#pragma unroll
-                for (int rq = 0; rq < 4; ++rq) {
-                    float tb[4];
-#pragma unroll
-                    for (int e = 0; e < 4; ++e) { const int kl = 32 * kh + 8 * rq + 4 * hi + e; const int dist = 64 * (qb - j) + tl - kl;
-                        const int di = dist < 0 ? 0 : (dist > 128 ? 128 : dist); tb[e] = tab[hd * 132 + di]; }
-                    asm volatile("" : "+v"(tb[0]), "+v"(tb[1]), "+v"(tb[2]), "+v"(tb[3]));
-#pragma unroll
-                    for (int e = 0; e < 4; ++e) { const int kl = 32 * kh + 8 * rq + 4 * hi + e; const int dist = 64 * (qb - j) + tl - kl;
-                        bool ok = dist >= 0 && selok; if (MODE == 0) ok = ok && dist < 512;
-                        if (kh == 0) s0[4 * rq + e] = ok ? s0[4 * rq + e] + tb[e] : -INFINITY; else s1[4 * rq + e] = ok ? s1[4 * rq + e] + tb[e] : -INFINITY; }
-                }
+            if (MODE == 0 && qb - j == 8) {
+                const float cbe = tab[hd * 132 + 128];
+#pragma unroll
+                for (int kh = 0; kh < 2; ++kh)
+#pragma unroll
+                    for (int rq = 0; rq < 4; ++rq)
+#pragma unroll
+                        for (int e2 = 0; e2 < 4; ++e2) { const int kl = 32 * kh + 8 * rq + 4 * hi + e2; const bool ok = (512 + tl - kl) < 512;
+                            if (kh == 0) s0[4 * rq + e2] = ok ? s0[4 * rq + e2] + cbe : -INFINITY; else s1[4 * rq + e2] = ok ? s1[4 * rq + e2] + cbe : -INFINITY; }
+            } else {
+                int bi = 191 - 64 * (qb - j) - tl + 4 * hi;
+                if (MODE == 2 && !selok) bi = 256;
+                const LAS float* tp = tabR + hd * 320 + bi;
+#pragma unroll
+                for (int kh = 0; kh < 2; ++kh)
+#pragma unroll
+                    for (int rq = 0; rq < 4; ++rq) {
+                        float tb[4];
+#pragma unroll
+                        for (int e2 = 0; e2 < 4; ++e2) tb[e2] = tp[32 * kh + 8 * rq + e2];
+                        asm volatile("" : "+v"(tb[0]), "+v"(tb[1]), "+v"(tb[2]), "+v"(tb[3]));
+#pragma unroll
+                        for (int e2 = 0; e2 < 4; ++e2) { if (kh == 0) s0[4 * rq + e2] += tb[e2]; else s1[4 * rq + e2] += tb[e2]; }
+                    }
+            }
             AF_SMH(s0, s1, 0.f, al);
             AF_SMT(s0, s1, al);
             AF_RESC(al);
@@ -1468,27 +1593,39 @@
 #undef AF_VP
 #undef AF_CB
     const float inv = lrun > 0.f ? 1.f / lrun : 0.f;
-    int lane2 = lane; asm volatile("" : "+v"(lane2));
-    const int hi2 = lane2 >> 5, tl2 = 32 * qhalf + (lane2 & 31);
-    const size_t tok = (size_t)b * SEQ + 64 * qb + tl2;
-    if (MODE == 0) {
+    __syncthreads();
+    {
+        int lane2 = lane; asm volatile("" : "+v"(lane2));
+        LAS bf16_t* ost = (LAS bf16_t*)lds + (size_t)(hd * 64 + 32 * qhalf + (lane2 & 31)) * 136 + 4 * (lane2 >> 5);
 #pragma unroll
         for (int dt = 0; dt < 4; ++dt)
 #pragma unroll
             for (int rq = 0; rq < 4; ++rq) { u32x2 w; w.x = cvtpk(o[dt][4 * rq] * inv, o[dt][4 * rq + 1] * inv); w.y = cvtpk(o[dt][4 * rq + 2] * inv, o[dt][4 * rq + 3] * inv);
-                *(u32x2*)(P.ow() + tok * 2048 + head * 128 + 32 * dt + 8 * rq + 4 * hi2) = w; }
-    } else {
-        const float* gp = P.small() + tok * 64 + 16 + head * 3;
-        const float g0 = sigmoidf_(gp[0]), g1 = sigmoidf_(gp[1]), g2 = sigmoidf_(gp[2]);
-#pragma unroll
-        for (int dt = 0; dt < 4; ++dt)
-#pragma unroll
-            for (int rq = 0; rq < 4; ++rq) { const int col = head * 128 + 32 * dt + 8 * rq + 4 * hi2;
-                const u32x2 cw = *(const u32x2*)(P.oc() + tok * 2048 + col), ww = *(const u32x2*)(P.ow() + tok * 2048 + col), zw = *(const u32x2*)(P.U() + tok * UW + UNZ + col);
-                const float o0 = o[dt][4 * rq] * inv, o1 = o[dt][4 * rq + 1] * inv, o2 = o[dt][4 * rq + 2] * inv, o3 = o[dt][4 * rq + 3] * inv;
-                const float y0 = (g0 * bflo(cw.x) + g1 * o0 + g2 * bflo(ww.x)) * siluf_(bflo(zw.x)), y1 = (g0 * bfhi(cw.x) + g1 * o1 + g2 * bfhi(ww.x)) * siluf_(bfhi(zw.x));
-                const float y2 = (g0 * bflo(cw.y) + g1 * o2 + g2 * bflo(ww.y)) * siluf_(bflo(zw.y)), y3 = (g0 * bfhi(cw.y) + g1 * o3 + g2 * bfhi(ww.y)) * siluf_(bfhi(zw.y));
-                *(unsigned*)(P.y8() + tok * 2048 + col) = pk_fp8x4(__builtin_amdgcn_fmed3f(16.f * y0, -440.f, 440.f), __builtin_amdgcn_fmed3f(16.f * y1, -440.f, 440.f), __builtin_amdgcn_fmed3f(16.f * y2, -440.f, 440.f), __builtin_amdgcn_fmed3f(16.f * y3, -440.f, 440.f)); }
+                *(LAS u32x2*)(ost + 32 * dt + 8 * rq) = w; }
+    }
+    __syncthreads();
+    {
+        int tid2 = tid; asm volatile("" : "+v"(tid2));
+#pragma unroll
+        for (int i = 0; i < 8; ++i) {
+            const int id = tid2 + 512 * i, R = id >> 4, c = id & 15, hd2 = R >> 6;
+            const size_t tok = (size_t)b * SEQ + 64 * qb + (R & 63); const int col = (g * 4 + hd2) * 128 + 8 * c;
+            const u32x4 ov = *(const LAS u32x4*)((const LAS bf16_t*)lds + R * 136 + 8 * c);
+            if (MODE == 0) { *(u32x4*)(P.ow() + tok * 2048 + col) = ov; }
+            else {
+                const u32x4 cw = *(const u32x4*)(P.oc() + tok * 2048 + col), ww = *(const u32x4*)(P.ow() + tok * 2048 + col), zw = *(const u32x4*)(P.U() + tok * UW + UNZ + col);
+                const float* gp = P.small() + tok * 64 + 16 + (g * 4 + hd2) * 3;
+                const float g0 = sigmoidf_(gp[0]), g1 = sigmoidf_(gp[1]), g2 = sigmoidf_(gp[2]);
+                float y[8];
+#define AF_Y(k, C, O, W, Z) y[2 * (k)] = (g0 * bflo(C) + g1 * bflo(O) + g2 * bflo(W)) * siluf_(bflo(Z)); y[2 * (k) + 1] = (g0 * bfhi(C) + g1 * bfhi(O) + g2 * bfhi(W)) * siluf_(bfhi(Z))
+                AF_Y(0, cw.x, ov.x, ww.x, zw.x); AF_Y(1, cw.y, ov.y, ww.y, zw.y); AF_Y(2, cw.z, ov.z, ww.z, zw.z); AF_Y(3, cw.w, ov.w, ww.w, zw.w);
+#undef AF_Y
+#pragma unroll
+                for (int k = 0; k < 8; ++k) y[k] = __builtin_amdgcn_fmed3f(16.f * y[k], -440.f, 440.f);
+                u32x2 q; q.x = pk_fp8x4(y[0], y[1], y[2], y[3]); q.y = pk_fp8x4(y[4], y[5], y[6], y[7]);
+                *(u32x2*)(P.y8() + tok * 2048 + col) = q;
+            }
+        }
     }
     __syncthreads();
 }
@@ -1532,9 +1669,9 @@
 #ifndef REP_P5
 #define REP_P5 1
 #endif
-constexpr int LDS_BYTES = 131072 + 1024;
-constexpr int LDS_SLOT = 131072;
-extern __shared__ __attribute__((aligned(16))) unsigned char dyn_lds[];
+constexpr int LDS_BYTES = 147456 + 1024;
+constexpr int LDS_SLOT = 147456;
+
 
 __device__ __forceinline__ int next_task(unsigned* ctr, LAS unsigned char* lds_) {
     LAS int* slot = (LAS int*)(opq(lds_) + LDS_SLOT);
@@ -1557,7 +1694,7 @@
 __device__ __forceinline__ unsigned xb_xcc_id() { return (unsigned)__builtin_amdgcn_s_getreg((3 << 11) | 20) & 0xFu; }
 #define XB_SPIN(cond, bar) do { unsigned _sp = 0; while (cond) { __builtin_amdgcn_s_sleep(1); \
     if ((++_sp & 255u) == 0u) { if (xb_ld(&(bar)[XB_TMO])) break; if (_sp > XB_SPIN_CAP) { atomicAdd(&(bar)[XB_TMO], 1u); break; } } } } while (0)
-__device__ __forceinline__ void xcd_barrier_post(unsigned* bar) { if (threadIdx.x == 0) (void)xb_add(&bar[XB_XCNT(xb_xcc_id())], 1u); }
+__device__ __forceinline__ void xcd_barrier_post(unsigned* bar) { if (opaque_tid() == 0) (void)xb_add(&bar[XB_XCNT(xb_xcc_id())], 1u); }
 __device__ __forceinline__ void xcd_barrier_complete(unsigned* bar, unsigned x, unsigned& nloc, unsigned& nx) {
     const unsigned G = gridDim.x * gridDim.y * gridDim.z;
     unsigned sum, cnt, mine, sp = 0u;
@@ -1574,7 +1711,7 @@
 __device__ __forceinline__ void xcd_barrier(unsigned* bar, volatile LAS unsigned* st) {
     asm volatile("s_waitcnt vmcnt(0)" ::: "memory");
     __syncthreads();
-    if (threadIdx.x == 0) {
+    if (opaque_tid() == 0) {
         const unsigned x = xb_xcc_id();
         __builtin_amdgcn_s_waitcnt(0);
         unsigned nloc = st[0], nx = st[1];
@@ -1606,34 +1743,41 @@
     cg::grid_group grid = cg::this_grid();
     LAS unsigned char* lds = (LAS unsigned char*)dyn_lds;
     const int bid = blockIdx.x, G = gridDim.x;
-    if (threadIdx.x == 0) { *(volatile LAS unsigned*)(lds + LDS_SLOT + 64) = 0u; *(volatile LAS unsigned*)(lds + LDS_SLOT + 68) = 0u; }
+    { const int t0 = threadIdx.x;
+      if ((t0 & 63) == 0) *(volatile LAS int*)(lds + TID_TAB_OFF + 4 * hw_wave_slot()) = t0 >> 6;
+      if (t0 == 0) { *(volatile LAS unsigned*)(lds + LDS_SLOT + 64) = 0u; *(volatile LAS unsigned*)(lds + LDS_SLOT + 68) = 0u; } }
     __syncthreads();
     xcd_barrier_post(P.ctl() + 4096);
     if (ka.out == nullptr) grid.sync();
 #define GSYNC() xcd_barrier(P.ctl() + 4096, (volatile LAS unsigned*)(opq(lds) + LDS_SLOT + 64))
 #define PH_P0 { phase0(P, lds, bid, G); GSYNC(); }
-#define PH_P1 { phase_gemm1(P, lds, bid, G); phase_gemm_pe(P, lds, bid, G); GSYNC(); }
+#define PH_P1 { phase_gemm1(P, lds, bid, G); if (G == 256) { if (bid >= 192) wg_conv_share(P, lds, bid - 192, 64, true); } else wg_conv_share(P, lds, bid, G, true); GSYNC(); }
 #define PH_P2(CB) { \
-        for (int t = next_task(P.ctl() + (CB) + 0, lds); t < 32 * R_CMP + 512 * R_WIN + 512 * R_ML1 + 64; t = next_task(P.ctl() + (CB) + 0, lds)) { \
+        for (int t = bid; t < 32 * R_CMP + 512 * R_WIN + 512 * R_ML1 + 64; t = G + next_task(P.ctl() + (CB) + 0, lds)) {        \
             if (t < 32 * R_CMP) cmp_gemm_task(P, lds, t % 32); \
-            else if (t < 32 * R_CMP + 512 * R_WIN) { const int u = (t - 32 * R_CMP) % 512; attn_fast<0>(P, lds, u & 7, 63 - (u >> 3)); } \
-            else if (t < 32 * R_CMP + 512 * R_WIN + 512 * R_ML1) ml_step1(P, lds, (t - 32 * R_CMP - 512 * R_WIN) % 512); \
-            else ksnorm_task(P, t - (32 * R_CMP + 512 * R_WIN + 512 * R_ML1)); \
+            else if (t < 32 * R_CMP + 64) ksnorm_task(P, t - 32 * R_CMP); \
+            else if (t < 32 * R_CMP + 64 + 512 * R_WIN) { const int u = (t - 32 * R_CMP - 64) % 512; attn_fast<0>(P, lds, u & 7, 63 - (u >> 3)); } \
+            else ml_step1(P, lds, (t - 32 * R_CMP - 64 - 512 * R_WIN) % 512); \
         } \
         GSYNC(); }
 #define PH_P3(CB) { \
-        for (int t = next_task(P.ctl() + (CB) + 64, lds); t < 256 * R_ML2 + 128 * R_CMP; t = next_task(P.ctl() + (CB) + 64, lds)) { \
+        for (int t = bid; t < 256 * R_ML2 + 128 * R_CMP; t = G + next_task(P.ctl() + (CB) + 64, lds)) { \
             if (t < 256 * R_ML2) { const int u = t % 256; ml_step2(P, u >> 4, u & 15); } \
             else cmp_task(P, lds, (t - 256 * R_ML2) % 128); \
         } \
         GSYNC(); }
 #define PH_P4(CB) { \
-        for (int t = next_task(P.ctl() + (CB) + 128, lds); t < 512 * R_SEL + 512 * R_ML3; t = next_task(P.ctl() + (CB) + 128, lds)) { \
+        for (int t = bid; t < 512 * R_SEL + 512 * R_ML3; t = G + next_task(P.ctl() + (CB) + 128, lds)) { \
             if (t < 512 * R_SEL) { const int u = t % 512; attn_task<1>(P, lds, u & 7, 63 - (u >> 3)); __threadfence_block(); __syncthreads(); attn_fast<2>(P, lds, u & 7, 63 - (u >> 3)); } \
             else ml_step3(P, lds, (t - 512 * R_SEL) % 512); \
         } \
         GSYNC(); }
-#define PH_P5 { phase_gemm2(P, lds, bid, G); GSYNC(); }
+#define PH_P5 { const int grp_ = bid % 3; const int npr_ = ((MTOK / 256) * (DM / 256) + G - 1) / G, a_ = grp_ * npr_ / 2;        \
+        for (int s_ = 0; s_ < 3; ++s_) { \
+            if (s_ == 1) phase_gemm2(P, lds, bid, G); \
+            else { if ((grp_ == 0) == (s_ == 2)) wg_conv_share(P, lds, bid, G, false);                                \
+                   phase_gemm_pe(P, lds, bid, G, s_ == 0 ? 0 : a_, s_ == 0 ? a_ : npr_ - a_); } } \
+        GSYNC(); }
     PH_P0
 #if REP_P0 > 1
     PH_P0
```

New measurement: 1.654 ms (median of 2 runs). -5.9%, faster.
